# Kernel tuning notes

Hardware: AMD Instinct MI355X
Metric: run time of the kernel (lower is better)

The kernel has to match this reference:

```python
"""Hybrid decoder trunk with parallel head groups (Hymba-style integration).

Each of DEPTH layers:
  x = x + W_out( concat_groups[ mLSTM(h), MoBA(h), NSA(h) ] ),  h = RMSNorm(x)
  x = x + W2( relu(W1 RMSNorm(x))^2 )
One combined input projection per layer feeds all head groups; its columns are
partitioned among the groups. All mixers are causal.
Input  x: (BATCH, SEQ, D_MODEL) float32.
Output  : (BATCH, SEQ, D_MODEL).
"""
import math
import jax, jax.numpy as jnp
from jax import lax
import numpy as np

D_MODEL = 1024
BATCH = 4
SEQ = 8192
DEPTH = 2

D_MIX = D_MODEL
HEAD_DIM = 64
M_WIDTH = D_MIX // 2
M_HEAD_DIM = 128
M_HEADS = M_WIDTH // M_HEAD_DIM
M_CHUNK = 64
CONV_W = 4
B_WIDTH = D_MIX // 4
B_HEADS = B_WIDTH // HEAD_DIM
MOBA_BLOCK = 256
MOBA_TOPK = 3
N_WIDTH = D_MIX // 4
N_HEADS = N_WIDTH // HEAD_DIM
CMP_LEN = 32
CMP_STRIDE = 16
CMP_HIDDEN = 128
SEL_BLOCK = 64
SEL_TOPK = 16
WINDOW = 512
Q_BLOCK = 64
D_FF = 4 * D_MODEL
ROPE_THETA = 500000.0
ROT_DIM = HEAD_DIM // 4
NORM_EPS = 1e-6
NEG = -1e30
BIG = 1e9

SPLITS = ((M_WIDTH,) * 4 + (M_HEADS, M_HEADS)
          + (B_WIDTH,) * 3
          + (N_WIDTH,) + (HEAD_DIM,) * 6
          + (3 * N_HEADS,))
D_IN = sum(SPLITS)
SPLIT_POINTS = tuple(int(v) for v in np.cumsum(SPLITS)[:-1])


def rmsnorm(x, g):
    xf = x.astype(jnp.float32)
    y = xf * lax.rsqrt(jnp.mean(xf * xf, axis=-1, keepdims=True) + NORM_EPS)
    return (y * g.astype(jnp.float32)).astype(x.dtype)


def partial_rope(x):
    S = x.shape[-2]
    half = ROT_DIM // 2
    inv_freq = jnp.exp(-math.log(ROPE_THETA) * jnp.arange(half, dtype=jnp.float32) * (2.0 / ROT_DIM))
    ang = jnp.arange(S, dtype=jnp.float32)[:, None] * inv_freq[None, :]
    cos, sin = jnp.cos(ang), jnp.sin(ang)
    x1, x2, rest = x[..., :half], x[..., half:ROT_DIM], x[..., ROT_DIM:]
    return jnp.concatenate([x1 * cos - x2 * sin, x2 * cos + x1 * sin, rest], axis=-1)


def causal_conv(x, w):
    S = x.shape[1]
    xp = jnp.pad(x, ((0, 0), (CONV_W - 1, 0), (0, 0)))
    return sum(xp[:, j:j + S] * w[j] for j in range(CONV_W))


def masked_softmax(s, mask):
    p = jax.nn.softmax(jnp.where(mask, s, NEG), axis=-1)
    return jnp.where(mask, p, 0.0)


def mlstm(q, k, v, o_pre, i_pre, f_pre, norm_g):
    """q,k,v,o_pre [B,S,M_WIDTH]; i_pre,f_pre [B,S,M_HEADS]  -> [B,S,M_WIDTH]"""
    B, S, _ = q.shape
    NC, L, H, D = S // M_CHUNK, M_CHUNK, M_HEADS, M_HEAD_DIM

    def to_chunks(t):
        return t.reshape(B, NC, L, H, D).transpose(1, 0, 3, 2, 4)

    qc, kc, vc = to_chunks(q), to_chunks(k) * (D ** -0.5), to_chunks(v)
    lf = jax.nn.log_sigmoid(f_pre).reshape(B, NC, L, H).transpose(1, 0, 3, 2)
    li = i_pre.reshape(B, NC, L, H).transpose(1, 0, 3, 2)
    causal = jnp.tril(jnp.ones((L, L), dtype=bool))

    def step(carry, xs):
        C, n, m = carry
        qt, kt, vt, lft, lit = xs
        b = jnp.cumsum(lft, axis=-1)
        dmat = jnp.where(causal, b[..., :, None] - b[..., None, :] + lit[..., None, :], -jnp.inf)
        inter = b + m[..., None]
        m_t = jnp.maximum(inter, jnp.max(dmat, axis=-1))
        w_intra = jnp.exp(dmat - m_t[..., None])
        w_prev = jnp.exp(inter - m_t)
        s = jnp.einsum('bhtd,bhsd->bhts', qt, kt) * w_intra
        num = jnp.einsum('bhts,bhse->bhte', s, vt) + w_prev[..., None] * jnp.einsum('bhtd,bhde->bhte', qt, C)
        den = jnp.sum(s, axis=-1) + w_prev * jnp.einsum('bhtd,bhd->bht', qt, n)
        h = num / jnp.maximum(jnp.abs(den), jnp.exp(-m_t))[..., None]
        b_last = b[..., -1]
        g = b_last[..., None] - b + lit
        m_new = jnp.maximum(b_last + m, jnp.max(g, axis=-1))
        a = jnp.exp(b_last + m - m_new)
        w_s = jnp.exp(g - m_new[..., None])
        C = a[..., None, None] * C + jnp.einsum('bhs,bhsd,bhse->bhde', w_s, kt, vt)
        n = a[..., None] * n + jnp.einsum('bhs,bhsd->bhd', w_s, kt)
        return (C, n, m_new), h

    init = (jnp.zeros((B, H, D, D), jnp.float32), jnp.zeros((B, H, D), jnp.float32),
            jnp.zeros((B, H), jnp.float32))
    _, h = lax.scan(step, init, (qc, kc, vc, lf, li))
    h = h.transpose(1, 0, 3, 2, 4).reshape(B, S, H, D)
    h = rmsnorm(h, norm_g.reshape(H, D)).reshape(B, S, M_WIDTH)
    return jax.nn.sigmoid(o_pre) * h


def moba(q, k, v, q_g, k_g):
    """MoBA block-sparse attention. q,k,v [B,S,B_WIDTH] -> [B,S,B_WIDTH]"""
    B, S, _ = q.shape
    H, D, BS = B_HEADS, HEAD_DIM, MOBA_BLOCK
    heads = lambda t: t.reshape(B, S, H, D).transpose(0, 2, 1, 3)
    q = partial_rope(rmsnorm(heads(q), q_g))
    k = partial_rope(rmsnorm(heads(k), k_g))
    v = heads(v)
    NB = -(-S // BS)
    pad = NB * BS - S
    kp = jnp.pad(k, ((0, 0), (0, 0), (0, pad), (0, 0)))
    vp = jnp.pad(v, ((0, 0), (0, 0), (0, pad), (0, 0)))
    kb = kp.reshape(B, H, NB, BS, D)
    vb = vp.reshape(B, H, NB, BS, D)
    kmean = jnp.mean(kb, axis=3)
    topk = min(MOBA_TOPK, NB)
    scale = D ** -0.5
    gather = jax.vmap(jax.vmap(lambda blocks, idx: blocks[idx]))

    def block(j):
        t0 = j * Q_BLOCK
        tq = t0 + jnp.arange(Q_BLOCK)
        qj = lax.dynamic_slice_in_dim(q, t0, Q_BLOCK, axis=2)
        own = t0 // BS
        gs = jnp.einsum('bhqd,bhnd->bhqn', qj, kmean)
        gs = jnp.where(jnp.arange(NB) < own, gs, NEG)
        _, idx = lax.top_k(gs, topk)
        gk, gv = gather(kb, idx), gather(vb, idx)
        s_sel = jnp.einsum('bhqd,bhqrkd->bhqrk', qj, gk) * scale
        s_sel = jnp.where((jnp.arange(topk) < own)[:, None], s_sel, NEG).reshape(B, H, Q_BLOCK, topk * BS)
        ko = lax.dynamic_slice_in_dim(kp, own * BS, BS, axis=2)
        vo = lax.dynamic_slice_in_dim(vp, own * BS, BS, axis=2)
        s_own = jnp.einsum('bhqd,bhkd->bhqk', qj, ko) * scale
        s_own = jnp.where(own * BS + jnp.arange(BS)[None, :] <= tq[:, None], s_own, NEG)
        p = jax.nn.softmax(jnp.concatenate([s_sel, s_own], axis=-1), axis=-1)
        p_sel = p[..., :topk * BS].reshape(B, H, Q_BLOCK, topk, BS)
        p_own = p[..., topk * BS:]
        return (jnp.einsum('bhqrk,bhqrkd->bhqd', p_sel, gv)
                + jnp.einsum('bhqk,bhkd->bhqd', p_own, vo))

    out = lax.map(block, jnp.arange(S // Q_BLOCK))
    return out.transpose(1, 0, 3, 2, 4).reshape(B, S, B_WIDTH)


def nsa(q, kc, vc, ks, vs, kw, vw, g_pre, q_g, k_g, pe, w1, w2):
    """Native sparse attention. q [B,S,N_WIDTH]; k*/v* [B,S,HEAD_DIM]; g_pre [B,S,3*N_HEADS]"""
    B, S, _ = q.shape
    H, D = N_HEADS, HEAD_DIM
    scale = D ** -0.5
    q = rmsnorm(q.reshape(B, S, H, D), q_g).transpose(0, 2, 1, 3)
    qr = partial_rope(q)
    ks = partial_rope(rmsnorm(ks, k_g[1]))
    kw = partial_rope(rmsnorm(kw, k_g[2]))

    n_sub = CMP_LEN // CMP_STRIDE
    Nc = S // CMP_STRIDE - n_sub + 1

    def compress(t, pe_, w1_, w2_):
        c = t.reshape(B, S // CMP_STRIDE, CMP_STRIDE, D)
        blocks = jnp.concatenate([c[:, r:Nc + r] for r in range(n_sub)], axis=2) + pe_
        hid = jax.nn.silu(blocks.reshape(B, Nc, CMP_LEN * D) @ w1_)
        return hid @ w2_

    Kc = rmsnorm(compress(kc, pe[0], w1[0], w2[0]), k_g[0])
    Vc = compress(vc, pe[1], w1[1], w2[1])
    c_end = jnp.arange(Nc) * CMP_STRIDE + CMP_LEN - 1

    Nsel = S // SEL_BLOCK
    c_start = np.arange(Nc) * CMP_STRIDE
    s_start = np.arange(Nsel) * SEL_BLOCK
    overlap = jnp.asarray(((c_start[:, None] < s_start[None, :] + SEL_BLOCK)
                           & (c_start[:, None] + CMP_LEN > s_start[None, :])).astype(np.float32))
    ksb = ks.reshape(B, Nsel, SEL_BLOCK, D)
    vsb = vs.reshape(B, Nsel, SEL_BLOCK, D)
    ksel = min(SEL_TOPK, Nsel)
    gather_b = jax.vmap(lambda blocks, idx: blocks[idx])
    kw_pad = jnp.pad(kw, ((0, 0), (WINDOW, 0), (0, 0)))
    vw_pad = jnp.pad(vw, ((0, 0), (WINDOW, 0), (0, 0)))
    gates = jax.nn.sigmoid(g_pre).reshape(B, S, 3, H)

    def block(j):
        t0 = j * Q_BLOCK
        tq = t0 + jnp.arange(Q_BLOCK)
        qj = lax.dynamic_slice_in_dim(q, t0, Q_BLOCK, axis=2)
        qrj = lax.dynamic_slice_in_dim(qr, t0, Q_BLOCK, axis=2)
        s_c = jnp.einsum('bhqd,bcd->bhqc', qj, Kc) * scale
        p_c = masked_softmax(s_c, c_end[None, :] <= tq[:, None])
        o_c = jnp.einsum('bhqc,bcd->bhqd', p_c, Vc)
        imp = jnp.einsum('bhqc,cn->bqn', p_c, overlap)
        blk_q = tq // SEL_BLOCK
        jn = jnp.arange(Nsel)
        causal_blk = jn[None, :] <= blk_q[:, None]
        forced = causal_blk & ((jn[None, :] == 0) | (jn[None, :] >= blk_q[:, None] - 1))
        imp = jnp.where(forced, BIG, jnp.where(causal_blk, imp, NEG))
        _, sidx = lax.top_k(imp, ksel)
        gk, gv = gather_b(ksb, sidx), gather_b(vsb, sidx)
        pos = sidx[..., None] * SEL_BLOCK + jnp.arange(SEL_BLOCK)
        mask_s = (pos <= tq[None, :, None, None])[:, None]
        s_s = jnp.where(mask_s, jnp.einsum('bhqd,bqrkd->bhqrk', qrj, gk) * scale, NEG)
        p_s = jax.nn.softmax(s_s.reshape(B, H, Q_BLOCK, ksel * SEL_BLOCK), axis=-1)
        o_s = jnp.einsum('bhqrk,bqrkd->bhqd', p_s.reshape(B, H, Q_BLOCK, ksel, SEL_BLOCK), gv)
        kwj = lax.dynamic_slice_in_dim(kw_pad, t0, WINDOW + Q_BLOCK, axis=1)
        vwj = lax.dynamic_slice_in_dim(vw_pad, t0, WINDOW + Q_BLOCK, axis=1)
        posw = t0 - WINDOW + jnp.arange(WINDOW + Q_BLOCK)
        mask_w = ((posw[None, :] <= tq[:, None]) & (posw[None, :] > tq[:, None] - WINDOW)
                  & (posw[None, :] >= 0))
        s_w = jnp.where(mask_w, jnp.einsum('bhqd,bkd->bhqk', qrj, kwj) * scale, NEG)
        o_w = jnp.einsum('bhqk,bkd->bhqd', jax.nn.softmax(s_w, axis=-1), vwj)
        gj = lax.dynamic_slice_in_dim(gates, t0, Q_BLOCK, axis=1).transpose(0, 2, 3, 1)[..., None]
        return gj[:, 0] * o_c + gj[:, 1] * o_s + gj[:, 2] * o_w

    out = lax.map(block, jnp.arange(S // Q_BLOCK))
    return out.transpose(1, 0, 3, 2, 4).reshape(B, S, N_WIDTH)


def setup_inputs(seed: int = 0) -> dict:
    key = jax.random.key(seed)
    ks = jax.random.split(key, 20)
    nrm = lambda k, shape, s: jax.random.normal(k, shape, jnp.float32) * s
    L = DEPTH
    b_i = nrm(ks[2], (L, M_HEADS), 0.1)
    b_f = jnp.linspace(3.0, 6.0, M_HEADS, dtype=jnp.float32)[None, :] + nrm(ks[3], (L, M_HEADS), 0.1)
    return {
        "x": nrm(ks[0], (BATCH, SEQ, D_MODEL), 1.0),
        "w_in": nrm(ks[1], (L, D_MODEL, D_IN), D_MODEL ** -0.5),
        "b_if": jnp.concatenate([b_i, b_f], axis=-1),
        "conv_qk": nrm(ks[4], (L, CONV_W, 2 * M_WIDTH), CONV_W ** -0.5),
        "m_norm": 1.0 + nrm(ks[5], (L, M_WIDTH), 0.02),
        "moba_qk_norm": 1.0 + nrm(ks[6], (L, 2, HEAD_DIM), 0.02),
        "nsa_q_norm": 1.0 + nrm(ks[7], (L, HEAD_DIM), 0.02),
        "nsa_k_norm": 1.0 + nrm(ks[8], (L, 3, HEAD_DIM), 0.02),
        "cmp_pe": nrm(ks[9], (L, 2, CMP_LEN, HEAD_DIM), 0.02),
        "cmp_w1": nrm(ks[10], (L, 2, CMP_LEN * HEAD_DIM, CMP_HIDDEN), (CMP_LEN * HEAD_DIM) ** -0.5),
        "cmp_w2": nrm(ks[11], (L, 2, CMP_HIDDEN, HEAD_DIM), CMP_HIDDEN ** -0.5),
        "w_out": nrm(ks[12], (L, D_MIX, D_MODEL), D_MIX ** -0.5),
        "norm_mix": 1.0 + nrm(ks[13], (L, D_MODEL), 0.02),
        "norm_ffn": 1.0 + nrm(ks[14], (L, D_MODEL), 0.02),
        "w_ff1": nrm(ks[15], (L, D_MODEL, D_FF), D_MODEL ** -0.5),
        "w_ff2": nrm(ks[16], (L, D_FF, D_MODEL), D_FF ** -0.5),
    }


def reference(x, w_in, b_if, conv_qk, m_norm, moba_qk_norm, nsa_q_norm, nsa_k_norm,
              cmp_pe, cmp_w1, cmp_w2, w_out, norm_mix, norm_ffn, w_ff1, w_ff2):
    for l in range(DEPTH):
        h = rmsnorm(x, norm_mix[l])
        proj = jnp.einsum('bsd,de->bse', h, w_in[l]).astype(jnp.float32)
        (m_q, m_k, m_v, m_o, m_i, m_f, b_q, b_k, b_v,
         n_q, n_kc, n_vc, n_ks, n_vs, n_kw, n_vw, n_g) = jnp.split(proj, SPLIT_POINTS, axis=-1)
        qk = jax.nn.silu(causal_conv(jnp.concatenate([m_q, m_k], axis=-1), conv_qk[l]))
        gif = jnp.concatenate([m_i, m_f], axis=-1) + b_if[l]
        y_m = mlstm(qk[..., :M_WIDTH], qk[..., M_WIDTH:], m_v, m_o,
                    gif[..., :M_HEADS], gif[..., M_HEADS:], m_norm[l])
        y_b = moba(b_q, b_k, b_v, moba_qk_norm[l, 0], moba_qk_norm[l, 1])
        y_n = nsa(n_q, n_kc, n_vc, n_ks, n_vs, n_kw, n_vw, n_g, nsa_q_norm[l], nsa_k_norm[l],
                  cmp_pe[l], cmp_w1[l], cmp_w2[l])
        mix = jnp.concatenate([y_m, y_b, y_n], axis=-1).astype(x.dtype)
        x = x + jnp.einsum('bse,ed->bsd', mix, w_out[l])
        h = rmsnorm(x, norm_ffn[l])
        u = jnp.square(jax.nn.relu(jnp.einsum('bsd,df->bsf', h, w_ff1[l])))
        x = x + jnp.einsum('bsf,fd->bsd', u, w_ff2[l])
    return x
```

## Files before the change

### kernel.hip

```cpp
#include <hip/hip_runtime.h>
#include <hip/hip_cooperative_groups.h>
#include <cstdio>
#include <cstdint>
namespace cg = cooperative_groups;
namespace pg8 {
#define PG8_LAS __attribute__((address_space(3)))
typedef unsigned short bf16_t;
typedef short bf16x8 __attribute__((ext_vector_type(8)));
typedef float f32x4 __attribute__((ext_vector_type(4)));
typedef unsigned u32x4 __attribute__((ext_vector_type(4)));
constexpr int BM = 256, BK = 64, HALF = 128, HTB = HALF * BK * 2  , STAGE_BYTES = 8 * HTB, NXCD = 8, WGM = 8;

__host__ __device__ __forceinline__ int lds_byte(int r, int c) { const int st = (r >> 4) * 2 + (c >> 5), rr = r & 15, cc = c & 31, ob = rr * 64 + cc * 2; return st * 1024 + (ob ^ (((ob >> 9) & 1) << 5)); }
__host__ __device__ __forceinline__ void stage_rc(int b, int& R, int& C) { const int st = b / 1024, sb = b % 1024, swz = sb ^ (((sb >> 9) & 1) << 5); R = (st >> 1) * 16 + swz / 64; C = (st & 1) * 32 + (swz % 64) / 2; }
__host__ __device__ __forceinline__ int perm32(int rho) { const int n = rho >> 4, i = rho & 15; return 8 * (i >> 2) + 4 * n + (i & 3); }

struct Unit { int pm, pn; };
struct Gemm { const bf16_t* A; const bf16_t* Bt; int M, N, K; };

struct StaticOrder {
    int nM, nN, nwg, G, c;
    __host__ __device__ void init(int M, int N, int G_, int c_) { nM = M / BM; nN = N / BM; nwg = nM * nN; G = G_; c = c_; }
    __host__ __device__ bool next(int i, Unit& u) const {
        const long L = (long)i * G + c; if (L >= nwg) return false;
        int wgid = (int)L; { const int q = nwg / NXCD, r = nwg % NXCD, xcd = wgid % NXCD, off = wgid / NXCD; wgid = (xcd < r ? xcd * (q + 1) : r * (q + 1) + (xcd - r) * q) + off; }
        const int nig = WGM * nN, gid = wgid / nig, fm = gid * WGM, gsz = (nM - fm) < WGM ? (nM - fm) : WGM;
        u.pm = fm + ((wgid % nig) % gsz); u.pn = (wgid % nig) / gsz; return true;
    }
    __device__ __forceinline__ void a_ready(const Unit&) const {}
    __device__ __forceinline__ void done(const Unit&) const {}
};

__device__ __forceinline__ unsigned f2bf_u(float f) { unsigned u = __builtin_bit_cast(unsigned, f); return (u + 0x7fffu + ((u >> 16) & 1u)) >> 16; }
__device__ __forceinline__ unsigned pk2bf(float lo, float hi) { return f2bf_u(lo) | (f2bf_u(hi) << 16); }

__device__ __forceinline__ unsigned cvtpk_bf16(float lo, float hi) { typedef float f2_ __attribute__((ext_vector_type(2))); typedef __bf16 b2_ __attribute__((ext_vector_type(2)));
    f2_ v = {lo, hi}; b2_ b = __builtin_convertvector(v, b2_); return __builtin_bit_cast(unsigned, b); }
__device__ __forceinline__ float swz_xor16(float v) { return __uint_as_float((unsigned)__builtin_amdgcn_ds_swizzle((int)__float_as_uint(v), 0x1F | (16 << 10))); }
__device__ __forceinline__ float half_sum(float v) { auto rr = __builtin_amdgcn_permlane32_swap(__float_as_uint(v), __float_as_uint(v), false, false); return __uint_as_float(rr[0]) + __uint_as_float(rr[1]); }
__device__ __forceinline__ float row_rstd(const unsigned long long* ssq, int row) { return __builtin_amdgcn_rsqf((float)ssq[row] * (1.0f / (1048576.0f * 1024.0f)) + 1e-6f); }

struct EpiProj {
    static constexpr bool PERM = true, AFTER_DRAIN = false;
    bf16_t* O; int ldc; float* gates; int gate0; const unsigned long long* ssp;
    __device__ __forceinline__ void operator()(const f32x4 (&acc)[2][2][4][2], const Unit& u, int wr, int wc, int fr, int fq) const {
        const int row0 = u.pm * BM + wr * 64 + fr; const int col0 = u.pn * BM + wc * 32 + 8 * fq;
        float rsv[2][4];
#pragma unroll
        for (int ai = 0; ai < 2; ++ai)
#pragma unroll
            for (int m = 0; m < 4; ++m) rsv[ai][m] = row_rstd(ssp, row0 + ai * HALF + m * 16);
#pragma unroll
        for (int ai = 0; ai < 2; ++ai)
#pragma unroll
            for (int m = 0; m < 4; ++m) { const int row = row0 + ai * HALF + m * 16; bf16_t* rowp = O + (size_t)row * ldc + col0; const float rs = rsv[ai][m];
#pragma unroll
                for (int bj = 0; bj < 2; ++bj) { const f32x4 v0 = acc[ai][bj][m][0] * rs, v1 = acc[ai][bj][m][1] * rs;
                    u32x4 w; w.x = cvtpk_bf16(v0[0], v0[1]); w.y = cvtpk_bf16(v0[2], v0[3]); w.z = cvtpk_bf16(v1[0], v1[1]); w.w = cvtpk_bf16(v1[2], v1[3]);
                    *(u32x4*)(rowp + bj * HALF) = w;
                    const int c = col0 + bj * HALF - gate0;
                    if (c >= 0 && c < 32) { float* g = gates + (size_t)row * 32 + c; *(f32x4*)g = v0; *(f32x4*)(g + 4) = v1; } } }
    }
};
struct EpiRelu2 {
    static constexpr bool PERM = true, AFTER_DRAIN = false;
    bf16_t* O; int ldc; const unsigned long long* ssp;
    __device__ __forceinline__ void operator()(const f32x4 (&acc)[2][2][4][2], const Unit& u, int wr, int wc, int fr, int fq) const {
        const int row0 = u.pm * BM + wr * 64 + fr; const int col0 = u.pn * BM + wc * 32 + 8 * fq;
        float rsv[2][4];
#pragma unroll
        for (int ai = 0; ai < 2; ++ai)
#pragma unroll
            for (int m = 0; m < 4; ++m) rsv[ai][m] = row_rstd(ssp, row0 + ai * HALF + m * 16);
#pragma unroll
        for (int ai = 0; ai < 2; ++ai)
#pragma unroll
            for (int m = 0; m < 4; ++m) { const int row = row0 + ai * HALF + m * 16; bf16_t* rowp = O + (size_t)row * ldc + col0; const float rs = rsv[ai][m];
#pragma unroll
                for (int bj = 0; bj < 2; ++bj) { f32x4 v0 = acc[ai][bj][m][0] * rs, v1 = acc[ai][bj][m][1] * rs;
#pragma unroll
                    for (int e = 0; e < 4; ++e) { float a = v0[e] > 0.f ? v0[e] : 0.f; v0[e] = a * a; float b = v1[e] > 0.f ? v1[e] : 0.f; v1[e] = b * b; }
                    u32x4 w; w.x = cvtpk_bf16(v0[0], v0[1]); w.y = cvtpk_bf16(v0[2], v0[3]); w.z = cvtpk_bf16(v1[0], v1[1]); w.w = cvtpk_bf16(v1[2], v1[3]);
                    *(u32x4*)(rowp + bj * HALF) = w; } }
    }
};
struct EpiResid {
    static constexpr bool PERM = false, AFTER_DRAIN = false;
    const float* base; float* out; int ldc; bf16_t* xb; unsigned long long* ssp;
    __device__ __forceinline__ void operator()(const f32x4 (&acc)[2][2][4][2], const Unit& u, int wr, int wc, int fr, int fq) const {
        const int row0 = u.pm * BM + wr * 64 + fr; const int col0 = u.pn * BM + wc * 32 + 4 * fq;
#pragma unroll
        for (int ai = 0; ai < 2; ++ai)
#pragma unroll
            for (int m = 0; m < 4; ++m) { const int row = row0 + ai * HALF + m * 16; const size_t off = (size_t)row * ldc + col0; float ss = 0.f;
#pragma unroll
                for (int bj = 0; bj < 2; ++bj)
#pragma unroll
                    for (int n = 0; n < 2; ++n) { const size_t o = off + bj * HALF + n * 16; const f32x4 b = *(const f32x4*)(base + o); const f32x4 v = b + acc[ai][bj][m][n]; *(f32x4*)(out + o) = v;
                        if (xb) { ss += (v[0] * v[0] + v[1] * v[1]) + (v[2] * v[2] + v[3] * v[3]); typedef unsigned u32x2_ __attribute__((ext_vector_type(2)));
                            u32x2_ w; w.x = cvtpk_bf16(v[0], v[1]); w.y = cvtpk_bf16(v[2], v[3]); *(u32x2_*)(xb + o) = w; } }
                if (xb) { ss += swz_xor16(ss); ss = half_sum(ss); if (fq == 0) atomicAdd(ssp + row, (unsigned long long)(ss * 1048576.0f + 0.5f)); } }
    }
};

struct EpiAny {
    static constexpr bool AFTER_DRAIN = false;
    int kind; bool perm;
    bf16_t* O; int ldc; float* gates; int gate0; const float* base; float* out; bf16_t* xb; unsigned long long* ssp;
    __device__ __forceinline__ void operator()(const f32x4 (&acc)[2][2][4][2], const Unit& u, int wr, int wc, int fr, int fq) const {
        if (kind == 0) { EpiProj e{O, ldc, gates, gate0, ssp}; e(acc, u, wr, wc, fr, fq); }
        else if (kind == 1) { EpiRelu2 e{O, ldc, ssp}; e(acc, u, wr, wc, fr, fq); }
        else { EpiResid e{base, out, ldc, xb, ssp}; e(acc, u, wr, wc, fr, fq); }
    }
};
template <class Epi, class Sched, bool ALIGN_EPI = false, bool SP2 = false>
__device__ __forceinline__ void gemm_phase(PG8_LAS unsigned char* lds, const Gemm g, const Sched& S, const Epi& E, const int tid) {
    const int wid = __builtin_amdgcn_readfirstlane(tid >> 6), lane = tid & 63, wr = wid >> 2, wc = wid & 3, fr = lane & 15, fq = lane >> 4;
    const int K = g.K, nt = K / BK;
    unsigned voffA[2], voffB[2];
#pragma unroll
    for (int i = 0; i < 2; ++i) { int R, C; stage_rc(tid * 16 + i * 8192, R, C); const int Rb = E.perm ? ((R & ~31) + perm32(R & 31)) : R;
        voffA[i] = (unsigned)(R * K + C) * 2u; voffB[i] = (unsigned)(Rb * K + C) * 2u; }
    const size_t kstep = (size_t)(BK * 2);
    const size_t hstep = (size_t)HALF * K * 2;
    const size_t tstep = 2 * hstep;
    const unsigned ldsw = (unsigned)wid * 1024u;
    const int aoff = lds_byte(wr * 64 + fr, fq * 8), boff = lds_byte(wc * 32 + fr, fq * 8);
#define PG8_SA(b, h) (((b) * 2 + (h)) * HTB)
#define PG8_SB(b, h) ((4 + (b) * 2 + (h)) * HTB)
#define PG8_STAGE(bufoff, gbase, voff) do { _Pragma("unroll") for (int _i = 0; _i < 2; ++_i) \
        __builtin_amdgcn_global_load_lds((const unsigned*)((const char*)(gbase) + (voff)[_i]), (PG8_LAS unsigned*)(lds + (bufoff) + ldsw + _i * 8192), 16, 0, 0); } while (0)
#define PG8_LDA(dst, b, h) do { _Pragma("unroll") for (int m = 0; m < 4; ++m) _Pragma("unroll") for (int k = 0; k < 2; ++k) dst[m][k] = *(const PG8_LAS bf16x8*)(lds + PG8_SA(b, h) + aoff + m * 2048 + k * 1024); } while (0)
#define PG8_LDB(dst, b, h) do { _Pragma("unroll") for (int n = 0; n < 2; ++n) _Pragma("unroll") for (int k = 0; k < 2; ++k) dst[n][k] = *(const PG8_LAS bf16x8*)(lds + PG8_SB(b, h) + boff + n * 2048 + k * 1024); } while (0)
#define PG8_MMA(ai, bj, At, Bt) do { __builtin_amdgcn_s_setprio(1); _Pragma("unroll") for (int m = 0; m < 4; ++m) _Pragma("unroll") for (int n = 0; n < 2; ++n) _Pragma("unroll") for (int k = 0; k < 2; ++k) \
        acc[ai][bj][m][n] = __builtin_amdgcn_mfma_f32_16x16x32_bf16(Bt[n][k], At[m][k], acc[ai][bj][m][n], 0, 0, 0); __builtin_amdgcn_s_setprio(0); } while (0)
#define PG8_WAIT_V(n) asm volatile("s_waitcnt vmcnt(" #n ")" ::: "memory")
#define PG8_WAIT_L(n) asm volatile("s_waitcnt lgkmcnt(" #n ")" ::: "memory")
#define PG8_BAR __builtin_amdgcn_s_barrier()
#define PG8_SCHED __builtin_amdgcn_sched_barrier(0)
    Unit cur, nxt; int ui = 0;
    if (!S.next(0, cur)) return;
    f32x4 acc[2][2][4][2];
#pragma unroll
    for (int a = 0; a < 2; ++a)
#pragma unroll
        for (int b = 0; b < 2; ++b)
#pragma unroll
            for (int m = 0; m < 4; ++m)
#pragma unroll
                for (int n = 0; n < 2; ++n) acc[a][b][m][n] = (f32x4){0.f, 0.f, 0.f, 0.f};
    bf16x8 At[4][2], B0[2][2], B1[2][2];
    const char* cA = (const char*)g.A + (size_t)cur.pm * tstep; const char* cB = (const char*)g.Bt + (size_t)cur.pn * tstep;
    S.a_ready(cur);
    if constexpr (SP2) {
        PG8_STAGE(PG8_SB(0, 0), cB, voffB); PG8_STAGE(PG8_SB(0, 1), cB + hstep, voffB); PG8_STAGE(PG8_SA(0, 0), cA, voffA); PG8_STAGE(PG8_SA(0, 1), cA + hstep, voffA);
        if (wr == 1) PG8_BAR;
        PG8_WAIT_V(2); PG8_BAR;
        PG8_STAGE(PG8_SB(1, 0), cB + kstep, voffB); PG8_STAGE(PG8_SA(1, 0), cA + kstep, voffA); PG8_STAGE(PG8_SB(1, 1), cB + hstep + kstep, voffB);
        PG8_WAIT_V(6); PG8_BAR;
    } else {
        PG8_STAGE(PG8_SB(0, 0), cB, voffB); PG8_STAGE(PG8_SA(0, 0), cA, voffA); PG8_STAGE(PG8_SB(0, 1), cB + hstep, voffB); PG8_STAGE(PG8_SA(0, 1), cA + hstep, voffA);
        if (wr == 1) PG8_BAR;
        PG8_WAIT_V(4); PG8_BAR;
        PG8_STAGE(PG8_SB(1, 0), cB + kstep, voffB); PG8_STAGE(PG8_SA(1, 0), cA + kstep, voffA); PG8_STAGE(PG8_SB(1, 1), cB + hstep + kstep, voffB);
        PG8_WAIT_V(6); PG8_BAR;
    }
    for (;;) {
        const bool has_next = S.next(ui + 1, nxt);
        const char* nA = has_next ? (const char*)g.A + (size_t)nxt.pm * tstep : cA; const char* nB = has_next ? (const char*)g.Bt + (size_t)nxt.pn * tstep : cB;
        for (int t = 0; t < nt; t += 2) {
            const bool last = (t == nt - 2);
            const char* a1 = cA + (size_t)(t + 1) * kstep;
            const char* a2 = last ? nA : cA + (size_t)(t + 2) * kstep; const char* b2 = last ? nB : cB + (size_t)(t + 2) * kstep;
            const char* a3 = a2 + kstep; const char* b3 = b2 + kstep;
            if (last && has_next) S.a_ready(nxt);
            if constexpr (SP2) {
            PG8_LDB(B0, 0, 0); PG8_LDB(B1, 0, 1); PG8_SCHED; PG8_LDA(At, 0, 0); PG8_STAGE(PG8_SA(1, 1), a1 + hstep, voffA);
            PG8_WAIT_V(8); PG8_WAIT_L(0); PG8_BAR; PG8_MMA(0, 0, At, B0); PG8_MMA(0, 1, At, B1); PG8_BAR; PG8_SCHED;
            PG8_LDA(At, 0, 1); PG8_STAGE(PG8_SB(0, 0), b2, voffB); PG8_STAGE(PG8_SB(0, 1), b2 + hstep, voffB); PG8_STAGE(PG8_SA(0, 0), a2, voffA);
            PG8_WAIT_V(8); PG8_WAIT_L(0); PG8_BAR; PG8_MMA(1, 0, At, B0); PG8_MMA(1, 1, At, B1); PG8_BAR; PG8_SCHED;
            PG8_LDB(B0, 1, 0); PG8_LDB(B1, 1, 1); PG8_SCHED; PG8_LDA(At, 1, 0); PG8_STAGE(PG8_SA(0, 1), a2 + hstep, voffA);
            PG8_WAIT_V(8); PG8_WAIT_L(0); PG8_BAR; PG8_MMA(0, 0, At, B0); PG8_MMA(0, 1, At, B1); PG8_BAR; PG8_SCHED;
            PG8_LDA(At, 1, 1); PG8_STAGE(PG8_SB(1, 0), b3, voffB); PG8_STAGE(PG8_SB(1, 1), b3 + hstep, voffB); PG8_STAGE(PG8_SA(1, 0), a3, voffA);
            PG8_WAIT_V(8); PG8_WAIT_L(0); PG8_BAR; PG8_MMA(1, 0, At, B0); PG8_MMA(1, 1, At, B1); PG8_BAR; PG8_SCHED;
            } else {
            PG8_LDB(B0, 0, 0); PG8_SCHED; PG8_LDA(At, 0, 0); PG8_STAGE(PG8_SA(1, 1), a1 + hstep, voffA);
            PG8_WAIT_L(8); PG8_BAR; PG8_WAIT_L(0); PG8_MMA(0, 0, At, B0); PG8_BAR; PG8_SCHED;
            PG8_LDB(B1, 0, 1); PG8_STAGE(PG8_SB(0, 0), b2, voffB);
            PG8_BAR; PG8_WAIT_L(0); PG8_MMA(0, 1, At, B1); PG8_BAR;
            PG8_LDA(At, 0, 1); PG8_STAGE(PG8_SA(0, 0), a2, voffA);
            PG8_BAR; PG8_WAIT_L(0); PG8_MMA(1, 0, At, B0); PG8_BAR; PG8_SCHED;
            PG8_STAGE(PG8_SB(0, 1), b2 + hstep, voffB);
            PG8_WAIT_V(6); PG8_BAR; PG8_MMA(1, 1, At, B1); PG8_BAR;
            PG8_LDB(B0, 1, 0); PG8_SCHED; PG8_LDA(At, 1, 0); PG8_STAGE(PG8_SA(0, 1), a2 + hstep, voffA);
            PG8_WAIT_L(8); PG8_BAR; PG8_WAIT_L(0); PG8_MMA(0, 0, At, B0); PG8_BAR; PG8_SCHED;
            PG8_LDB(B1, 1, 1); PG8_STAGE(PG8_SB(1, 0), b3, voffB);
            PG8_BAR; PG8_WAIT_L(0); PG8_MMA(0, 1, At, B1); PG8_BAR;
            PG8_LDA(At, 1, 1); PG8_STAGE(PG8_SA(1, 0), a3, voffA);
            PG8_BAR; PG8_WAIT_L(0); PG8_MMA(1, 0, At, B0); PG8_BAR; PG8_SCHED;
            PG8_STAGE(PG8_SB(1, 1), b3 + hstep, voffB);
            PG8_WAIT_V(6); PG8_BAR; PG8_MMA(1, 1, At, B1); PG8_BAR;
            }
        }
        if constexpr (ALIGN_EPI) { if (wr == 0) PG8_BAR; }
        if constexpr (!Epi::AFTER_DRAIN) { E(acc, cur, wr, wc, fr, fq); S.done(cur); }
        if (!has_next) break;
#pragma unroll
        for (int a = 0; a < 2; ++a)
#pragma unroll
            for (int b = 0; b < 2; ++b)
#pragma unroll
                for (int m = 0; m < 4; ++m)
#pragma unroll
                    for (int n = 0; n < 2; ++n) acc[a][b][m][n] = (f32x4){0.f, 0.f, 0.f, 0.f};
        cur = nxt; cA = nA; cB = nB; ++ui;
        if constexpr (ALIGN_EPI) { if (wr == 1) PG8_BAR; }
    }
    PG8_WAIT_V(0);
    if constexpr (!ALIGN_EPI) { if (wr == 0) PG8_BAR; }
    PG8_BAR;
    if constexpr (Epi::AFTER_DRAIN) { E.fused(acc, cur, wr, wc, fr, fq, lds, wid, lane); S.done(cur); }
#undef PG8_SA
#undef PG8_SB
#undef PG8_STAGE
#undef PG8_LDA
#undef PG8_LDB
#undef PG8_MMA
#undef PG8_WAIT_V
#undef PG8_WAIT_L
#undef PG8_BAR
#undef PG8_SCHED
}
}

typedef unsigned short bf16;
constexpr int NB = 4, SEQ = 8192, T = NB * SEQ, DM = 1024, DFF = 4096, DEPTH = 2;
constexpr int DIN = 3476, DINP = 3584;
constexpr int C_MQ = 0, C_MK = 512, C_MV = 1024, C_MO = 1536, C_BQ = 2048, C_BK = 2304, C_BV = 2560, C_NQ = 2816,
              C_NKC = 3072, C_NVC = 3136, C_NKS = 3200, C_NVS = 3264, C_NKW = 3328, C_NVW = 3392, C_GATE = 3456;
constexpr int NCMP = 511;
constexpr float EPS = 1e-6f;

__device__ __forceinline__ float bf2f(bf16 v) { return __builtin_bit_cast(float, (unsigned)v << 16); }
__device__ __forceinline__ bf16 f2bf(float f) { return (bf16)pg8::f2bf_u(f); }
template <int MASK> __device__ __forceinline__ float shx(float v) {
    if constexpr (MASK == 32) { auto rr = __builtin_amdgcn_permlane32_swap(__float_as_uint(v), __float_as_uint(v), false, false);
        return __uint_as_float(__builtin_amdgcn_mbcnt_lo(~0u, 0u) == 32u ? rr[0] : rr[1]); }
    else return __uint_as_float((unsigned)__builtin_amdgcn_ds_swizzle((int)__float_as_uint(v), 0x1F | (MASK << 10)));
}
__device__ __forceinline__ float xchg32(float v, int hi) { auto rr = __builtin_amdgcn_permlane32_swap(__float_as_uint(v), __float_as_uint(v), false, false); return __uint_as_float(hi ? rr[0] : rr[1]); }
__device__ __forceinline__ float hsum32(float v) { auto rr = __builtin_amdgcn_permlane32_swap(__float_as_uint(v), __float_as_uint(v), false, false); return __uint_as_float(rr[0]) + __uint_as_float(rr[1]); }
__device__ __forceinline__ float hmax32(float v) { auto rr = __builtin_amdgcn_permlane32_swap(__float_as_uint(v), __float_as_uint(v), false, false); return fmaxf(__uint_as_float(rr[0]), __uint_as_float(rr[1])); }
template <int MASK> __device__ __forceinline__ unsigned shxu(unsigned v) { return __float_as_uint(shx<MASK>(__uint_as_float(v))); }
__device__ __forceinline__ float wave_sum(float v) {
    v += shx<1>(v); v += shx<2>(v); v += shx<4>(v); v += shx<8>(v); v += shx<16>(v);
    auto rr = __builtin_amdgcn_permlane32_swap(__float_as_uint(v), __float_as_uint(v), false, false); return __uint_as_float(rr[0]) + __uint_as_float(rr[1]);
}
__device__ __forceinline__ float wave_max(float v) {
    v = fmaxf(v, shx<1>(v)); v = fmaxf(v, shx<2>(v)); v = fmaxf(v, shx<4>(v)); v = fmaxf(v, shx<8>(v)); v = fmaxf(v, shx<16>(v));
    auto rr = __builtin_amdgcn_permlane32_swap(__float_as_uint(v), __float_as_uint(v), false, false); return fmaxf(__uint_as_float(rr[0]), __uint_as_float(rr[1]));
}
__device__ __forceinline__ float sgprf(float c) { asm volatile("" : "+s"(c)); return c; }
#define nbg (sgprf(-1e30f))
__device__ __forceinline__ int mk_tid(int wave_s) { int t; asm volatile("v_mbcnt_lo_u32_b32 %0, -1, 0\n\tv_mbcnt_hi_u32_b32 %0, -1, %0" : "=v"(t)); return t + wave_s * 64; }
__device__ __forceinline__ float zf_() { float z = 0.f; asm volatile("" : "+v"(z)); return z; }
__device__ __forceinline__ float rcpf_(float x) { return __builtin_amdgcn_rcpf(x); }
__device__ __forceinline__ float sigmoidf_(float x) { return rcpf_(1.f + __expf(-x)); }
__device__ __forceinline__ float log_sigmoidf_(float x) { return fminf(x, 0.f) - __logf(1.f + __expf(-fabsf(x))); }
__device__ __forceinline__ void rope_cs(int pos, int f, float& c, float& s) {
    const float invf = f == 0 ? 1.0f : f == 1 ? 0.193922758102417f : f == 2 ? 0.03760603442788124f : f == 3 ? 0.007292666472494602f : f == 4 ? 0.0014142136787995696f
                     : f == 5 ? 0.00027424818836152554f : f == 6 ? 5.318298644851893e-05f : 1.031338433676865e-05f;
    const float ang = (float)pos * invf;
    const float k = rintf(ang * 0.15915493667125702f);
    float r = fmaf(-k, 6.2831854820251465f, ang); r = fmaf(-k, -1.7484555314695172e-07f, r);
    c = __cosf(r); s = __sinf(r);
}


__device__ __forceinline__ float dot64(const bf16* __restrict__ kp, const float* q) {
    const uint4* k4 = (const uint4*)kp; float a = 0.f;
#pragma unroll
    for (int j = 0; j < 8; ++j) { const uint4 w = k4[j]; const unsigned ww[4] = {w.x, w.y, w.z, w.w};
#pragma unroll
        for (int e = 0; e < 4; ++e) { a = fmaf(q[8 * j + 2 * e], __builtin_bit_cast(float, ww[e] << 16), a); a = fmaf(q[8 * j + 2 * e + 1], __builtin_bit_cast(float, ww[e] & 0xffff0000u), a); } }
    return a;
}
__device__ __forceinline__ void dot64x4(const bf16* __restrict__ kp, const float (*q)[64], float (&a)[4]) {
    const uint4* k4 = (const uint4*)kp; a[0] = a[1] = a[2] = a[3] = 0.f;
#pragma unroll
    for (int j = 0; j < 8; ++j) { const uint4 w = k4[j]; const unsigned ww[4] = {w.x, w.y, w.z, w.w};
#pragma unroll
        for (int e = 0; e < 4; ++e) { const float k0 = __builtin_bit_cast(float, ww[e] << 16), k1 = __builtin_bit_cast(float, ww[e] & 0xffff0000u);
#pragma unroll
            for (int h = 0; h < 4; ++h) { a[h] = fmaf(q[h][8 * j + 2 * e], k0, a[h]); a[h] = fmaf(q[h][8 * j + 2 * e + 1], k1, a[h]); } } }
}

__host__ __device__ __forceinline__ int win_src(int n) {
    if (n < 2048) return n;
    if (n < 3456) return n + 8;
    if (n < 3464) return n - 3456 + 2048;
    if (n < 3476) return n;
    return -1;
}


typedef unsigned u32x4p __attribute__((ext_vector_type(4)));
__device__ __forceinline__ void ph_convert_w(const float* __restrict__ W, int K, int N, int NP, bf16* __restrict__ WT, int mode, int item, bool act, int t, float* tile  , const float* __restrict__ gk = nullptr) {
    const int nbx = NP / 64; const int n0 = (item % nbx) * 64, k0 = (item / nbx) * 64, c = t & 63, r = t >> 6;
    if (act) { const int src = mode ? win_src(n0 + c) : (n0 + c);
#pragma unroll
        for (int i = 0; i < 16; ++i) { const int k = r + 4 * i; tile[k * 65 + c] = (src >= 0) ? W[(size_t)(k0 + k) * N + src] * (gk ? gk[k0 + k] : 1.f) : 0.f; } }
    __syncthreads();
    if (act) { const int n = t >> 2, kc = (t & 3) * 16;
        u32x4p w0, w1;
#pragma unroll
        for (int e = 0; e < 4; ++e) { w0[e] = pg8::cvtpk_bf16(tile[(kc + 2 * e) * 65 + n], tile[(kc + 2 * e + 1) * 65 + n]); w1[e] = pg8::cvtpk_bf16(tile[(kc + 8 + 2 * e) * 65 + n], tile[(kc + 8 + 2 * e + 1) * 65 + n]); }
        u32x4p* dst = (u32x4p*)(WT + (size_t)(n0 + n) * K + k0 + kc); dst[0] = w0; dst[1] = w1; }
    __syncthreads();
}
__device__ __forceinline__ void ph_rmsnorm_row(const float* __restrict__ x, const float* __restrict__ g, bf16* __restrict__ H, int row, int lane) {
    const float4* xr = (const float4*)(x + (size_t)row * DM) + lane;
    float4 v[4]; float s = 0.f;
#pragma unroll
    for (int j = 0; j < 4; ++j) { v[j] = xr[64 * j]; s += v[j].x * v[j].x + v[j].y * v[j].y + v[j].z * v[j].z + v[j].w * v[j].w; }
    const float rstd = rsqrtf(wave_sum(s) * (1.f / DM) + EPS);
    uint2* o = (uint2*)(H + (size_t)row * DM) + lane;
#pragma unroll
    for (int j = 0; j < 4; ++j) { const float4 gg = ((const float4*)g)[lane + 64 * j];
        uint2 w; w.x = pg8::pk2bf(v[j].x * rstd * gg.x, v[j].y * rstd * gg.y); w.y = pg8::pk2bf(v[j].z * rstd * gg.z, v[j].w * rstd * gg.w); o[64 * j] = w; }
}
__device__ __forceinline__ void ph_x_row(const float* __restrict__ x, bf16* __restrict__ XB, unsigned long long* __restrict__ ssq, int row, int lane) {
    const float4* xr = (const float4*)(x + (size_t)row * DM) + lane;
    float4 v[4]; float s = 0.f;
#pragma unroll
    for (int j = 0; j < 4; ++j) { v[j] = xr[64 * j]; s += v[j].x * v[j].x + v[j].y * v[j].y + v[j].z * v[j].z + v[j].w * v[j].w; }
    s = wave_sum(s);
    uint2* o = (uint2*)(XB + (size_t)row * DM) + lane;
#pragma unroll
    for (int j = 0; j < 4; ++j) { uint2 w; w.x = pg8::cvtpk_bf16(v[j].x, v[j].y); w.y = pg8::cvtpk_bf16(v[j].z, v[j].w); o[64 * j] = w; }
    if (lane == 0) ssq[row] = (unsigned long long)(s * 1048576.0f + 0.5f);
}
__device__ __forceinline__ void ph_prep(bf16* __restrict__ P, const float* __restrict__ tab, const float* __restrict__ moba_g, const float* __restrict__ nsa_qg, const float* __restrict__ nsa_kg,
                                        float* __restrict__ kmean, int item, bool act, int t, float* red  ) {
    const int lane = t & 63, wid = t >> 6, tb = item % 128, kind = item / 128, rg = lane >> 3, dch = lane & 7;
    if (act) {
        int col; const float* g; bool rope;
        if (kind < 4) { col = C_BQ + kind * 64; g = moba_g; rope = true; }
        else if (kind < 8) { col = C_BK + (kind - 4) * 64; g = moba_g + 64; rope = true; }
        else if (kind < 12) { col = C_NQ + (kind - 8) * 64; g = nsa_qg; rope = false; }
        else if (kind == 12) { col = C_NKS; g = nsa_kg + 64; rope = true; }
        else { col = C_NKW; g = nsa_kg + 128; rope = true; }
        float gd[8];
#pragma unroll
        for (int e = 0; e < 8; ++e) gd[e] = g[dch * 8 + e];
        const int row0 = tb * 256 + wid * 64 + rg;
        u32x4p raw[8];
#pragma unroll
        for (int it = 0; it < 8; ++it) raw[it] = *(const u32x4p*)(P + (size_t)(row0 + it * 8) * DINP + col + dch * 8);
        float ks[8];
#pragma unroll
        for (int e = 0; e < 8; ++e) ks[e] = 0.f;
#pragma unroll
        for (int it = 0; it < 8; ++it) {
            const int row = row0 + it * 8, pos = row & (SEQ - 1);
            float y[8]; float ss = 0.f;
#pragma unroll
            for (int e = 0; e < 4; ++e) { y[2 * e] = __builtin_bit_cast(float, raw[it][e] << 16); y[2 * e + 1] = __builtin_bit_cast(float, raw[it][e] & 0xffff0000u); ss += y[2 * e] * y[2 * e] + y[2 * e + 1] * y[2 * e + 1]; }
            ss += shx<1>(ss); ss += shx<2>(ss); ss += shx<4>(ss);
            const float rstd = rsqrtf(ss * (1.f / 64.f) + EPS);
#pragma unroll
            for (int e = 0; e < 8; ++e) y[e] *= rstd * gd[e];
            if (rope) {
                float o[8];
#pragma unroll
                for (int e = 0; e < 8; ++e) o[e] = shx<1>(y[e]);
                if (dch < 2) { const float4 c0 = *(const float4*)(tab + pos * 16), c1 = *(const float4*)(tab + pos * 16 + 4), s0 = *(const float4*)(tab + pos * 16 + 8), s1 = *(const float4*)(tab + pos * 16 + 12);
                    const float cs[8] = {c0.x, c0.y, c0.z, c0.w, c1.x, c1.y, c1.z, c1.w}, sn[8] = {s0.x, s0.y, s0.z, s0.w, s1.x, s1.y, s1.z, s1.w};
#pragma unroll
                    for (int e = 0; e < 8; ++e) y[e] = dch ? (y[e] * cs[e] + o[e] * sn[e]) : (y[e] * cs[e] - o[e] * sn[e]); }
            }
            u32x4p w; w[0] = pg8::pk2bf(y[0], y[1]); w[1] = pg8::pk2bf(y[2], y[3]); w[2] = pg8::pk2bf(y[4], y[5]); w[3] = pg8::pk2bf(y[6], y[7]);
            *(u32x4p*)(P + (size_t)row * DINP + col + dch * 8) = w;
#pragma unroll
            for (int e = 0; e < 8; ++e) ks[e] += y[e];
        }
        if (kind >= 4 && kind < 8) {
#pragma unroll
            for (int e = 0; e < 8; ++e) { ks[e] += shx<8>(ks[e]); ks[e] += shx<16>(ks[e]); ks[e] += shx<32>(ks[e]); }
            if (rg == 0) {
#pragma unroll
                for (int e = 0; e < 8; ++e) red[wid * 64 + dch * 8 + e] = ks[e]; }
        }
    }
    __syncthreads();
    if (act && kind >= 4 && kind < 8 && wid == 0) { const float s = red[lane] + red[64 + lane] + red[128 + lane] + red[192 + lane];
        const int b = tb >> 5, n = tb & 31; kmean[(((size_t)b * 4 + (kind - 4)) * 32 + n) * 64 + lane] = s * (1.f / 256.f); }
    __syncthreads();
}
__device__ __forceinline__ void ph_compress(const bf16* __restrict__ P, const float* __restrict__ pe, const float* __restrict__ w1, const float* __restrict__ w2, const float* __restrict__ kg0,
                                            float* __restrict__ KVc, bf16* __restrict__ KVcb, int item, bool act, int t, float* sm  ) {
    float* in = sm; float* hid = sm + 2048;
    const int i = item % NCMP, b = (item / NCMP) & 3, kv = item / (NCMP * 4);
    const int col = kv ? C_NVC : C_NKC;
    if (act) for (int e = t; e < 2048; e += 256) { const int p = e >> 6, d = e & 63; in[e] = bf2f(P[(size_t)(b * SEQ + 16 * i + p) * DINP + col + d]) + pe[(kv * 32 + p) * 64 + d]; }
    __syncthreads();
    if (act && t < 128) { const float* w = w1 + (size_t)kv * 2048 * 128 + t; float a = 0.f;
#pragma unroll 8
        for (int k = 0; k < 2048; ++k) a = fmaf(in[k], w[(size_t)k * 128], a);
        hid[t] = a * rcpf_(1.f + __expf(-a)); }
    __syncthreads();
    if (act && t < 64) { const float* ww = w2 + (size_t)kv * 128 * 64 + t; float o = 0.f;
#pragma unroll 8
        for (int j = 0; j < 128; ++j) o = fmaf(hid[j], ww[j * 64], o);
        if (kv == 0) { const float ss = wave_sum(o * o); o = o * rsqrtf(ss * (1.f / 64.f) + EPS) * kg0[t]; }
        KVc[(((size_t)kv * NB + b) * 512 + i) * 64 + t] = o; KVcb[(((size_t)kv * NB + b) * 512 + i) * 64 + t] = f2bf(o);
        if (i == NCMP - 1) KVcb[(((size_t)kv * NB + b) * 512 + NCMP) * 64 + t] = 0; }
    __syncthreads();
}
__device__ __forceinline__ float conv_silu(const bf16* __restrict__ P, const float* __restrict__ cw  , int rowbase, int t, int c) {
    float a = 0.f;
#pragma unroll
    for (int j = 0; j < 4; ++j) { const int tt = t - 3 + j; if (tt >= 0) a = fmaf(cw[j * 1024 + c], bf2f(P[(size_t)(rowbase + tt) * DINP + c]), a); }
    return a * rcpf_(1.f + __expf(-a));
}
__device__ __forceinline__ void ph_mlstm_local(const bf16* __restrict__ P, const float* __restrict__ G, const float* __restrict__ cw, const float* __restrict__ bif,
                                               float* __restrict__ Cst, float* __restrict__ nst, float* __restrict__ dec, int u, bool act, int tid, unsigned char* sm) {
    bf16 (*ks)[128] = (bf16 (*)[128])sm; bf16 (*vs)[128] = (bf16 (*)[128])(sm + 16384); float* wS = (float*)(sm + 32768); float* lf = wS + 64;
    const int c = u & 127, h = (u >> 7) & 3, b = u >> 9;
    const int rowbase = b * SEQ, t0 = c * 64;
    if (act) {
        for (int e = tid; e < 64 * 128; e += 256) { const int s = e >> 7, d = e & 127;
            ks[s][d] = f2bf(conv_silu(P, cw, rowbase, t0 + s, 512 + h * 128 + d) * 0.08838834764831845f);
            vs[s][d] = P[(size_t)(rowbase + t0 + s) * DINP + C_MV + h * 128 + d]; }
        if (tid < 64) lf[tid] = log_sigmoidf_(G[(size_t)(rowbase + t0 + tid) * 32 + 4 + h] + bif[4 + h]);
    }
    __syncthreads();
    if (act && tid == 0) { float acc = 0.f;
        for (int s = 0; s < 64; ++s) { acc += lf[s]; lf[s] = acc; }
        dec[u] = __expf(acc); }
    __syncthreads();
    if (act && tid < 64) wS[tid] = __expf(lf[63] - lf[tid] + G[(size_t)(rowbase + t0 + tid) * 32 + h] + bif[h]);
    __syncthreads();
    if (act) {
        const int d = tid >> 1, e0 = (tid & 1) * 64;
        float acc[64];
#pragma unroll
        for (int e = 0; e < 64; ++e) acc[e] = 0.f;
        float an = 0.f;
        for (int s = 0; s < 64; ++s) { const float kw = wS[s] * bf2f(ks[s][d]); an += kw;
#pragma unroll
            for (int e = 0; e < 64; ++e) acc[e] = fmaf(kw, bf2f(vs[s][e0 + e]), acc[e]); }
        float* o = Cst + ((size_t)u * 128 + d) * 128 + e0;
#pragma unroll
        for (int e = 0; e < 64; ++e) o[e] = acc[e];
        if ((tid & 1) == 0) nst[(size_t)u * 128 + d] = an;
    }
    __syncthreads();
}
__device__ __forceinline__ void ph_mlstm_scan(float* __restrict__ Cst, float* __restrict__ nst, const float* __restrict__ dec, int item, int tid) {
    const int bh = item / 65, part = item % 65;
    float* base; int stride;
    if (part < 64) { base = Cst + (size_t)bh * 128 * 16384 + part * 256 + tid; stride = 16384; }
    else { if (tid >= 128) return; base = nst + (size_t)bh * 128 * 128 + tid; stride = 128; }
    float C = 0.f;
    for (int c = 0; c < 128; ++c) { const float dC = base[(size_t)c * stride]; base[(size_t)c * stride] = C; C = dec[bh * 128 + c] * C + dC; }
}
__device__ __forceinline__ void ph_mlstm_out(const bf16* __restrict__ P, const float* __restrict__ G, const float* __restrict__ cw, const float* __restrict__ bif,
                                             const float* __restrict__ Cst, const float* __restrict__ nst, const float* __restrict__ mnorm, bf16* __restrict__ MIX, int u, bool act, int tid, unsigned char* sm) {
    bf16 (*qs)[128] = (bf16 (*)[128])sm; float* ksS = (float*)(sm + 16384); bf16 (*ks)[128] = (bf16 (*)[128])ksS; bf16 (*vs)[128] = (bf16 (*)[128])(sm + 32768);
    float* bb = (float*)(sm + 49152); float* li = bb + 64;
    const int c = u & 127, h = (u >> 7) & 3, b = u >> 9;
    const int rowbase = b * SEQ, t0 = c * 64;
    if (act) {
        for (int e = tid; e < 64 * 128; e += 256) { const int s = e >> 7, d = e & 127;
            qs[s][d] = f2bf(conv_silu(P, cw, rowbase, t0 + s, h * 128 + d));
            ks[s][d] = f2bf(conv_silu(P, cw, rowbase, t0 + s, 512 + h * 128 + d) * 0.08838834764831845f);
            vs[s][d] = P[(size_t)(rowbase + t0 + s) * DINP + C_MV + h * 128 + d]; }
        if (tid < 64) { bb[tid] = log_sigmoidf_(G[(size_t)(rowbase + t0 + tid) * 32 + 4 + h] + bif[4 + h]); li[tid] = G[(size_t)(rowbase + t0 + tid) * 32 + h] + bif[h]; }
    }
    __syncthreads();
    if (act && tid == 0) { float acc = 0.f; for (int s = 0; s < 64; ++s) { acc += bb[s]; bb[s] = acc; } }
    __syncthreads();
    const int t = tid >> 2, part = tid & 3;
    float sreg[16];
    if (act) {
        const int s0 = part * 16;
#pragma unroll
        for (int j = 0; j < 16; ++j) { const int s = s0 + j; float a = 0.f;
            if (s <= t) { for (int d = 0; d < 128; ++d) a = fmaf(bf2f(qs[t][d]), bf2f(ks[s][d]), a); a *= __expf(bb[t] - bb[s] + li[s]); }
            sreg[j] = a; }
    }
    __syncthreads();
    float* S = ksS;
    if (act) {
#pragma unroll
        for (int j = 0; j < 16; ++j) S[t * 64 + part * 16 + j] = sreg[j];
    }
    __syncthreads();
    if (act) {
        const float Ft = __expf(bb[t]);
        float den = 0.f;
        for (int s = 0; s <= t; ++s) den += S[t * 64 + s];
        { const float* np = nst + (size_t)u * 128; float a = 0.f; for (int d = 0; d < 128; ++d) a = fmaf(bf2f(qs[t][d]), np[d], a); den += Ft * a; }
        const int e0 = part * 32;
        float acc[32];
#pragma unroll
        for (int e = 0; e < 32; ++e) acc[e] = 0.f;
        { const float* Cp = Cst + (size_t)u * 16384 + e0;
          for (int d = 0; d < 128; ++d) { const float qd = bf2f(qs[t][d]);
#pragma unroll
              for (int e = 0; e < 32; ++e) acc[e] = fmaf(qd, Cp[d * 128 + e], acc[e]); } }
#pragma unroll
        for (int e = 0; e < 32; ++e) acc[e] *= Ft;
        for (int s = 0; s <= t; ++s) { const float w = S[t * 64 + s];
#pragma unroll
            for (int e = 0; e < 32; ++e) acc[e] = fmaf(w, bf2f(vs[s][e0 + e]), acc[e]); }
        const float inv = rcpf_(fmaxf(fabsf(den), 1.f));
        float ss = 0.f;
#pragma unroll
        for (int e = 0; e < 32; ++e) { acc[e] *= inv; ss += acc[e] * acc[e]; }
        ss += shx<1>(ss); ss += shx<2>(ss);
        const float rstd = rsqrtf(ss * (1.f / 128.f) + EPS);
        const size_t row = (size_t)(rowbase + t0 + t);
#pragma unroll
        for (int e = 0; e < 32; ++e) { const int cc = h * 128 + e0 + e;
            const float o = sigmoidf_(bf2f(P[row * DINP + C_MO + cc]));
            MIX[row * DM + cc] = f2bf(acc[e] * rstd * mnorm[cc] * o); }
    }
    __syncthreads();
}

__device__ __forceinline__ void ph_moba(const bf16* __restrict__ P, const float* __restrict__ kmean, bf16* __restrict__ MIX, int gw, int lane, float* q) {
    const int bh = gw >> 13, tq = gw & (SEQ - 1), b = bh >> 2, h = bh & 3, own = tq >> 8;
    const size_t row = (size_t)b * SEQ + tq;
    __builtin_amdgcn_s_waitcnt(0); __builtin_amdgcn_wave_barrier();
    q[lane] = bf2f(P[row * DINP + C_BQ + h * 64 + lane]);
    __builtin_amdgcn_s_waitcnt(0); __builtin_amdgcn_wave_barrier();
    float gs = -3.0e38f;
    if (lane < 32) { if (lane < own) { const float* km = kmean + (((size_t)b * 4 + h) * 32 + lane) * 64; float a = 0.f; for (int d = 0; d < 64; ++d) a = fmaf(q[d], km[d], a); gs = a; } else gs = -1e30f; }
    int blk[4]; bool val[4];
#pragma unroll
    for (int r = 0; r < 3; ++r) { const float m = wave_max(gs); const unsigned long long bal = __ballot(gs == m); const int idx = __ffsll((long long)bal) - 1;
        blk[r] = idx; val[r] = (r < own); if (lane == idx) gs = -3.0e38f; }
    blk[3] = own; val[3] = true;
    float s[4][4]; float mx = -1e30f;
#pragma unroll
    for (int g = 0; g < 4; ++g)
#pragma unroll
        for (int i = 0; i < 4; ++i) { float a = -1e30f;
            if (val[g]) { const int pos = blk[g] * 256 + i * 64 + lane;
                if (g < 3 || pos <= tq) { const bf16* kp = P + ((size_t)b * SEQ + pos) * DINP + C_BK + h * 64; a = dot64(kp, q) * 0.125f; } }
            s[g][i] = a; mx = fmaxf(mx, a); }
    mx = wave_max(mx);
    float l = 0.f;
#pragma unroll
    for (int g = 0; g < 4; ++g)
#pragma unroll
        for (int i = 0; i < 4; ++i) { const float p = (s[g][i] > -1e29f) ? __expf(s[g][i] - mx) : 0.f; s[g][i] = p; l += p; }
    l = wave_sum(l);
    float o = 0.f;
#pragma unroll
    for (int g = 0; g < 4; ++g) { if (!val[g]) continue;
#pragma unroll
        for (int i = 0; i < 4; ++i) { const bf16* vp = P + ((size_t)b * SEQ + blk[g] * 256 + i * 64) * DINP + C_BV + h * 64 + lane;
            for (int src = 0; src < 64; ++src) { const float p = __shfl(s[g][i], src); o = fmaf(p, bf2f(vp[(size_t)src * DINP]), o); } } }
    MIX[row * DM + 512 + h * 64 + lane] = f2bf(o * rcpf_(l));
}

__device__ __forceinline__ void ph_nsa(const bf16* __restrict__ P, const float* __restrict__ G, const float* __restrict__ tab, const float* __restrict__ KVc, bf16* __restrict__ MIX, int gw, int lane, float* sm) {
    float (*qn)[64] = (float (*)[64])sm; float (*qr)[64] = (float (*)[64])(sm + 256); float* ps = sm + 512;
    const int b = gw >> 13, tq = gw & (SEQ - 1), blkq = tq >> 6;
    const size_t row = (size_t)b * SEQ + tq;
    __builtin_amdgcn_s_waitcnt(0); __builtin_amdgcn_wave_barrier();
#pragma unroll
    for (int h = 0; h < 4; ++h) { const float x = bf2f(P[row * DINP + C_NQ + h * 64 + lane]); qn[h][lane] = x;
        float y = x; const float other = shx<8>(x);
        if (lane < 16) { const int f = lane & 7; const float c = tab[tq * 16 + f], s = tab[tq * 16 + 8 + f]; y = (lane < 8) ? (x * c - other * s) : (x * c + other * s); }
        qr[h][lane] = y; }
    __builtin_amdgcn_s_waitcnt(0); __builtin_amdgcn_wave_barrier();
    const float* Kc = KVc + (size_t)b * 512 * 64; const float* Vc = KVc + ((size_t)NB + b) * 512 * 64;
    float out[4] = {0.f, 0.f, 0.f, 0.f};
    float gate[3][4];
#pragma unroll
    for (int br = 0; br < 3; ++br)
#pragma unroll
        for (int h = 0; h < 4; ++h) gate[br][h] = sigmoidf_(G[row * 32 + 8 + br * 4 + h]);
    const int ncv = (tq >= 31) ? ((tq - 31) >> 4) + 1 : 0;
    {
        float sc[8][4]; float mx[4] = {-1e30f, -1e30f, -1e30f, -1e30f};
#pragma unroll
        for (int i = 0; i < 8; ++i) { const int c = i * 64 + lane;
            float a[4] = {-1e30f, -1e30f, -1e30f, -1e30f};
            if (c < ncv) { const float* kp = Kc + (size_t)c * 64; a[0] = a[1] = a[2] = a[3] = 0.f;
                for (int d = 0; d < 64; ++d) { const float kd = kp[d]; a[0] = fmaf(qn[0][d], kd, a[0]); a[1] = fmaf(qn[1][d], kd, a[1]); a[2] = fmaf(qn[2][d], kd, a[2]); a[3] = fmaf(qn[3][d], kd, a[3]); }
#pragma unroll
                for (int h = 0; h < 4; ++h) a[h] *= 0.125f; }
#pragma unroll
            for (int h = 0; h < 4; ++h) { sc[i][h] = a[h]; mx[h] = fmaxf(mx[h], a[h]); } }
        float l[4];
#pragma unroll
        for (int h = 0; h < 4; ++h) { mx[h] = wave_max(mx[h]); l[h] = 0.f; }
#pragma unroll
        for (int i = 0; i < 8; ++i) { const int c = i * 64 + lane;
#pragma unroll
            for (int h = 0; h < 4; ++h) { const float p = (c < ncv) ? __expf(sc[i][h] - mx[h]) : 0.f; sc[i][h] = p; l[h] += p; } }
#pragma unroll
        for (int h = 0; h < 4; ++h) { l[h] = wave_sum(l[h]); l[h] = (l[h] > 0.f) ? rcpf_(l[h]) : 0.f; }
#pragma unroll
        for (int i = 0; i < 8; ++i) { float su = 0.f;
#pragma unroll
            for (int h = 0; h < 4; ++h) { sc[i][h] *= l[h]; su += sc[i][h]; }
            ps[i * 64 + lane] = su; }
        if (lane < 4) ps[512 + lane] = 0.f;
        float oc[4] = {0.f, 0.f, 0.f, 0.f};
#pragma unroll
        for (int i = 0; i < 8; ++i) { if (i * 64 >= ncv) break; const int nn = min(64, ncv - i * 64);
            for (int src = 0; src < nn; ++src) { const float v = Vc[(size_t)(i * 64 + src) * 64 + lane];
                oc[0] = fmaf(__shfl(sc[i][0], src), v, oc[0]); oc[1] = fmaf(__shfl(sc[i][1], src), v, oc[1]);
                oc[2] = fmaf(__shfl(sc[i][2], src), v, oc[2]); oc[3] = fmaf(__shfl(sc[i][3], src), v, oc[3]); } }
#pragma unroll
        for (int h = 0; h < 4; ++h) out[h] = gate[0][h] * oc[h];
    }
    __builtin_amdgcn_s_waitcnt(0); __builtin_amdgcn_wave_barrier();
    int sidx[16];
    {
        float v0, v1;
        { const int n = lane; float im = 0.f;
#pragma unroll
          for (int j = -1; j < 4; ++j) { const int c = 4 * n + j; if (c >= 0 && c < NCMP) im += ps[c]; }
          const bool causal = n <= blkq, forced = causal && (n == 0 || n >= blkq - 1);
          v0 = forced ? 1e9f : (causal ? im : -1e30f); }
        { const int n = lane + 64; float im = 0.f;
#pragma unroll
          for (int j = -1; j < 4; ++j) { const int c = 4 * n + j; if (c >= 0 && c < NCMP) im += ps[c]; }
          const bool causal = n <= blkq, forced = causal && (n == 0 || n >= blkq - 1);
          v1 = forced ? 1e9f : (causal ? im : -1e30f); }
#pragma unroll
        for (int k = 0; k < 16; ++k) { const float m = wave_max(fmaxf(v0, v1));
            const unsigned long long b0 = __ballot(v0 == m); int idx;
            if (b0) { idx = __ffsll((long long)b0) - 1; if (lane == idx) v0 = -3.0e38f; }
            else { const unsigned long long b1 = __ballot(v1 == m); idx = __ffsll((long long)b1) - 1; if (lane == idx) v1 = -3.0e38f; idx += 64; }
            sidx[k] = idx; }
    }
    {
        float sc[16][4]; float mx[4] = {-1e30f, -1e30f, -1e30f, -1e30f};
#pragma unroll
        for (int k = 0; k < 16; ++k) { const int n = sidx[k], pos = n * 64 + lane;
            float a[4] = {-1e30f, -1e30f, -1e30f, -1e30f};
            if (n <= blkq && pos <= tq) { const bf16* kp = P + ((size_t)b * SEQ + pos) * DINP + C_NKS; dot64x4(kp, qr, a);
#pragma unroll
                for (int h = 0; h < 4; ++h) a[h] *= 0.125f; }
#pragma unroll
            for (int h = 0; h < 4; ++h) { sc[k][h] = a[h]; mx[h] = fmaxf(mx[h], a[h]); } }
        float l[4];
#pragma unroll
        for (int h = 0; h < 4; ++h) { mx[h] = wave_max(mx[h]); l[h] = 0.f; }
#pragma unroll
        for (int k = 0; k < 16; ++k)
#pragma unroll
            for (int h = 0; h < 4; ++h) { const float p = (sc[k][h] > -1e29f) ? __expf(sc[k][h] - mx[h]) : 0.f; sc[k][h] = p; l[h] += p; }
#pragma unroll
        for (int h = 0; h < 4; ++h) l[h] = rcpf_(wave_sum(l[h]));
        float os[4] = {0.f, 0.f, 0.f, 0.f};
#pragma unroll
        for (int k = 0; k < 16; ++k) { const int n = sidx[k]; if (n > blkq) continue;
            const bf16* vp = P + ((size_t)b * SEQ + n * 64) * DINP + C_NVS + lane;
            for (int src = 0; src < 64; ++src) { const float v = bf2f(vp[(size_t)src * DINP]);
                os[0] = fmaf(__shfl(sc[k][0], src), v, os[0]); os[1] = fmaf(__shfl(sc[k][1], src), v, os[1]);
                os[2] = fmaf(__shfl(sc[k][2], src), v, os[2]); os[3] = fmaf(__shfl(sc[k][3], src), v, os[3]); } }
#pragma unroll
        for (int h = 0; h < 4; ++h) out[h] += gate[1][h] * os[h] * l[h];
    }
    {
        float sc[8][4]; float mx[4] = {-1e30f, -1e30f, -1e30f, -1e30f};
#pragma unroll
        for (int i = 0; i < 8; ++i) { const int pos = tq - 511 + i * 64 + lane;
            float a[4] = {-1e30f, -1e30f, -1e30f, -1e30f};
            if (pos >= 0) { const bf16* kp = P + ((size_t)b * SEQ + pos) * DINP + C_NKW; dot64x4(kp, qr, a);
#pragma unroll
                for (int h = 0; h < 4; ++h) a[h] *= 0.125f; }
#pragma unroll
            for (int h = 0; h < 4; ++h) { sc[i][h] = a[h]; mx[h] = fmaxf(mx[h], a[h]); } }
        float l[4];
#pragma unroll
        for (int h = 0; h < 4; ++h) { mx[h] = wave_max(mx[h]); l[h] = 0.f; }
#pragma unroll
        for (int i = 0; i < 8; ++i)
#pragma unroll
            for (int h = 0; h < 4; ++h) { const float p = (sc[i][h] > -1e29f) ? __expf(sc[i][h] - mx[h]) : 0.f; sc[i][h] = p; l[h] += p; }
#pragma unroll
        for (int h = 0; h < 4; ++h) l[h] = rcpf_(wave_sum(l[h]));
        float ow[4] = {0.f, 0.f, 0.f, 0.f};
#pragma unroll
        for (int i = 0; i < 8; ++i) { const int p0 = tq - 511 + i * 64; if (p0 + 63 < 0) continue;
            const int s0 = p0 < 0 ? -p0 : 0;
            for (int src = s0; src < 64; ++src) { const float v = bf2f(P[((size_t)b * SEQ + p0 + src) * DINP + C_NVW + lane]);
                ow[0] = fmaf(__shfl(sc[i][0], src), v, ow[0]); ow[1] = fmaf(__shfl(sc[i][1], src), v, ow[1]);
                ow[2] = fmaf(__shfl(sc[i][2], src), v, ow[2]); ow[3] = fmaf(__shfl(sc[i][3], src), v, ow[3]); } }
#pragma unroll
        for (int h = 0; h < 4; ++h) out[h] += gate[2][h] * ow[h] * l[h];
    }
#pragma unroll
    for (int h = 0; h < 4; ++h) MIX[row * DM + 768 + h * 64 + lane] = f2bf(out[h]);
}


#define LAS __attribute__((address_space(3)))
typedef short bf16x8 __attribute__((ext_vector_type(8)));
typedef float f32x16 __attribute__((ext_vector_type(16)));
typedef short s16x4 __attribute__((ext_vector_type(4)));
typedef unsigned u32x4v __attribute__((ext_vector_type(4)));
typedef float f32x2_t __attribute__((ext_vector_type(2)));
typedef __bf16 bf16x2_t __attribute__((ext_vector_type(2)));
constexpr int KROW = 144, VROW = 192;
constexpr int KBUF = 64 * KROW, VBUF = 64 * VROW, STG = KBUF + VBUF;
constexpr float SCL2 = 0.125f * 1.4426950408889634f;
constexpr float NEGBIG = -1e30f;

__device__ __forceinline__ unsigned cvtpk(float lo, float hi) { f32x2_t v = {lo, hi}; bf16x2_t b = __builtin_convertvector(v, bf16x2_t); return __builtin_bit_cast(unsigned, b); }
__device__ __forceinline__ int crow(int r, int hi) { return (r & 3) + 8 * (r >> 2) + 4 * hi; }
__device__ __forceinline__ s16x4 lds_tr(LAS const unsigned char* p) { return __builtin_bit_cast(s16x4, __builtin_amdgcn_ds_read_tr16_b64_v4i16((LAS s16x4*)p)); }

__device__ __forceinline__ bf16x8 scale_frag(bf16x8 v, float s) {
    const u32x4v w = __builtin_bit_cast(u32x4v, v); u32x4v o;
#pragma unroll
    for (int e = 0; e < 4; ++e) o[e] = cvtpk(__builtin_bit_cast(float, w[e] << 16) * s, __builtin_bit_cast(float, w[e] & 0xffff0000u) * s);
    return __builtin_bit_cast(bf16x8, o);
}
struct TileSrc { const bf16* k; const bf16* v; int stride; };
__device__ __forceinline__ void tile_load(u32x4v& kr, u32x4v& vr, const TileSrc& s, int t) {
    const int key = t >> 3, ch = t & 7;
    kr = *(const u32x4v*)(s.k + (size_t)key * s.stride + ch * 8); vr = *(const u32x4v*)(s.v + (size_t)key * s.stride + ch * 8);
}
__device__ __forceinline__ void tile_store(LAS unsigned char* buf, const u32x4v& kr, const u32x4v& vr, int t) {
    const int key = t >> 3, ch = t & 7;
    *(LAS u32x4v*)(buf + key * KROW + ch * 16) = kr; *(LAS u32x4v*)(buf + KBUF + key * VROW + ch * 16) = vr;
}
__device__ __forceinline__ void qk_tile(f32x16& p0, f32x16& p1, LAS const unsigned char* kb, const bf16x8 (&qf)[4], int r32, int hi, float cinit) {
    float ci = cinit; asm volatile("" : "+v"(ci));
#pragma unroll
    for (int r = 0; r < 16; ++r) { p0[r] = ci; p1[r] = ci; }
    LAS const unsigned char* a = kb + r32 * KROW + hi * 16;
#pragma unroll
    for (int ks = 0; ks < 4; ++ks) {
        const bf16x8 a0 = *(LAS const bf16x8*)(a + ks * 32), a1 = *(LAS const bf16x8*)(a + 32 * KROW + ks * 32);
        p0 = __builtin_amdgcn_mfma_f32_32x32x16_bf16(a0, qf[ks], p0, 0, 0, 0);
        p1 = __builtin_amdgcn_mfma_f32_32x32x16_bf16(a1, qf[ks], p1, 0, 0, 0);
    }
}
__device__ __forceinline__ void pv_tile(f32x16& o0, f32x16& o1, LAS const unsigned char* vb, const f32x16& p0, const f32x16& p1, int lane) {
    const int g = lane >> 4, i = lane & 15, hi = lane >> 5;
    LAS const unsigned char* base = vb + (4 * hi + (i >> 2)) * VROW + (16 * (g & 1) + 4 * (i & 3)) * 2;
#pragma unroll
    for (int s = 0; s < 4; ++s) {
        unsigned w[4];
#pragma unroll
        for (int e = 0; e < 4; ++e) { const int r = 8 * (s & 1) + 2 * e; w[e] = (s < 2) ? cvtpk(p0[r], p0[r + 1]) : cvtpk(p1[r], p1[r + 1]); }
        const u32x4v wv = {w[0], w[1], w[2], w[3]};
        const bf16x8 pf = __builtin_bit_cast(bf16x8, wv);
#pragma unroll
        for (int mb = 0; mb < 2; ++mb) {
            const s16x4 lo = lds_tr(base + s * 16 * VROW + mb * 64), hi4 = lds_tr(base + s * 16 * VROW + 8 * VROW + mb * 64);
            const bf16x8 vt = {lo[0], lo[1], lo[2], lo[3], hi4[0], hi4[1], hi4[2], hi4[3]};
            if (mb == 0) o0 = __builtin_amdgcn_mfma_f32_32x32x16_bf16(vt, pf, o0, 0, 0, 0);
            else o1 = __builtin_amdgcn_mfma_f32_32x32x16_bf16(vt, pf, o1, 0, 0, 0);
        }
    }
}
constexpr float SM_THR = 8.0f;
__device__ __forceinline__ void softmax_tile(f32x16& p0, f32x16& p1, f32x16& o0, f32x16& o1, float& mref, float& l, bool first) {
    float a = __builtin_fmaxf(__builtin_fmaxf(p0[0], p0[1]), p1[0]), b = __builtin_fmaxf(__builtin_fmaxf(p0[2], p0[3]), p1[1]);
    a = __builtin_fmaxf(__builtin_fmaxf(a, p1[2]), p1[3]);
#pragma unroll
    for (int r = 4; r < 16; r += 4) { a = __builtin_fmaxf(__builtin_fmaxf(a, p0[r]), p0[r + 1]); b = __builtin_fmaxf(__builtin_fmaxf(b, p0[r + 2]), p0[r + 3]);
        a = __builtin_fmaxf(__builtin_fmaxf(a, p1[r]), p1[r + 1]); b = __builtin_fmaxf(__builtin_fmaxf(b, p1[r + 2]), p1[r + 3]); }
    float rm = __builtin_fmaxf(a, b);
    { auto rr = __builtin_amdgcn_permlane32_swap(__float_as_uint(rm), __float_as_uint(rm), false, false); rm = __builtin_fmaxf(__uint_as_float(rr[0]), __uint_as_float(rr[1])); }
    if (first || __any(rm > SM_THR)) {
        const float dl = first ? rm : __builtin_fmaxf(rm, 0.f);
        mref += dl;
        const float f = __builtin_amdgcn_exp2f(-dl);
        l *= f;
#pragma unroll
        for (int r = 0; r < 16; ++r) { p0[r] -= dl; p1[r] -= dl; o0[r] *= f; o1[r] *= f; }
    }
    float s0 = 0.f, s1 = 0.f;
#pragma unroll
    for (int r = 0; r < 16; ++r) { p0[r] = __builtin_amdgcn_exp2f(p0[r]); p1[r] = __builtin_amdgcn_exp2f(p1[r]); s0 += p0[r]; s1 += p1[r]; }
    l += s0 + s1;
}


constexpr int PV_OFF = 2 * KBUF, PIPE_BYTES = 2 * KBUF + 2 * VBUF;
__device__ __forceinline__ void k_store(LAS unsigned char* lds, int slot, const u32x4v& kr, int t) { *(LAS u32x4v*)(lds + slot * KBUF + (t >> 3) * KROW + (t & 7) * 16) = kr; }
__device__ __forceinline__ void v_store(LAS unsigned char* lds, int voff, const u32x4v& vr, int t) { *(LAS u32x4v*)(lds + PV_OFF + voff + (t >> 3) * VROW + (t & 7) * 16) = vr; }
__device__ __forceinline__ u32x4v kv_load(const bf16* base, int stride, int t) { return *(const u32x4v*)(base + (size_t)(t >> 3) * stride + (t & 7) * 8); }
__device__ __forceinline__ void pv_frag(f32x16& o0, f32x16& o1, LAS const unsigned char* vb, const bf16x8 (&pf)[4], int lane) {
    const int g = lane >> 4, i = lane & 15, hi = lane >> 5;
    LAS const unsigned char* base = vb + (4 * hi + (i >> 2)) * VROW + (16 * (g & 1) + 4 * (i & 3)) * 2;
#pragma unroll
    for (int s = 0; s < 4; ++s)
#pragma unroll
        for (int mb = 0; mb < 2; ++mb) {
            const s16x4 lo = lds_tr(base + s * 16 * VROW + mb * 64), hi4 = lds_tr(base + s * 16 * VROW + 8 * VROW + mb * 64);
            const bf16x8 vt = {lo[0], lo[1], lo[2], lo[3], hi4[0], hi4[1], hi4[2], hi4[3]};
            if (mb == 0) o0 = __builtin_amdgcn_mfma_f32_32x32x16_bf16(vt, pf[s], o0, 0, 0, 0);
            else o1 = __builtin_amdgcn_mfma_f32_32x32x16_bf16(vt, pf[s], o1, 0, 0, 0);
        }
}
__device__ __forceinline__ void exp_pack(f32x16& p0, f32x16& p1, float& l, bf16x8 (&pf)[4]) {
    float s0 = 0.f, s1 = 0.f;
#pragma unroll
    for (int r = 0; r < 16; ++r) { p0[r] = __builtin_amdgcn_exp2f(p0[r]); p1[r] = __builtin_amdgcn_exp2f(p1[r]); s0 += p0[r]; s1 += p1[r]; }
    l += s0 + s1;
#pragma unroll
    for (int s = 0; s < 4; ++s) { u32x4v w;
#pragma unroll
        for (int e = 0; e < 4; ++e) { const int r = 8 * (s & 1) + 2 * e; w[e] = (s < 2) ? cvtpk(p0[r], p0[r + 1]) : cvtpk(p1[r], p1[r + 1]); }
        pf[s] = __builtin_bit_cast(bf16x8, w); }
}
template <class Pol>
__device__ __forceinline__ void attn_step_gen(const Pol& pol, int t, bool doqk, LAS unsigned char* lds, const bf16x8 (&qf)[4], float negm, f32x16& pc0, f32x16& pc1,
                                              f32x16& o0, f32x16& o1, float& l, int tid, int lane, int r32, int hi) {
    const int nt = pol.nt;
    u32x4v kr, vr;
    const bool ldk = (t + 2 < nt), ldv = (t + 1 < nt);
    if (ldk) kr = kv_load(pol.kptr(t + 2), pol.stride, tid);
    if (ldv) vr = kv_load(pol.vptr(t + 1), pol.stride, tid);
    f32x16 pn0, pn1; bf16x8 pf[4];
    if (doqk) { qk_tile(pn0, pn1, lds + ((t + 1) & 1) * KBUF, qf, r32, hi, pol.rowsel(t + 1) ? negm : NEGBIG); pol.mask(t + 1, pn0, pn1); }
    exp_pack(pc0, pc1, l, pf);
    pv_frag(o0, o1, lds + PV_OFF + (t & 1) * VBUF, pf, lane);
    if (ldk) k_store(lds, t & 1, kr, tid);
    if (ldv) v_store(lds, ((t + 1) & 1) * VBUF, vr, tid);
    __syncthreads();
    if (doqk) { pc0 = pn0; pc1 = pn1; }
}
template <class Pol>
__device__ __forceinline__ void attn_step_fast(const Pol& pol, int t, LAS unsigned char* lds, const bf16x8 (&qf)[4], float negm, f32x16& pc0, f32x16& pc1, f32x16& pn0, f32x16& pn1,
                                               f32x16& o0, f32x16& o1, float& l, u32x4v& kld, u32x4v& vld, const u32x4v& kst, const u32x4v& vst,
                                               int tid, int lane, int r32, int hi) {
    const int nt = pol.nt, tk = (t + 3 < nt) ? t + 3 : nt - 1, tv = (t + 2 < nt) ? t + 2 : nt - 1;
    kld = kv_load(pol.kptr(tk), pol.stride, tid); vld = kv_load(pol.vptr(tv), pol.stride, tid);
    bf16x8 pf[4];
    qk_tile(pn0, pn1, lds + ((t + 1) & 1) * KBUF, qf, r32, hi, pol.rowsel(t + 1) ? negm : NEGBIG);
    exp_pack(pc0, pc1, l, pf);
    pv_frag(o0, o1, lds + PV_OFF + (t & 1) * VBUF, pf, lane);
    k_store(lds, t & 1, kst, tid);
    v_store(lds, ((t + 1) & 1) * VBUF, vst, tid);
    __syncthreads();
}
template <class Pol>
__device__ __forceinline__ void attn_pipe(const Pol& pol, LAS unsigned char* lds, const bf16x8 (&qf)[4], float negm, f32x16& o0, f32x16& o1, float& l, int tid) {
    const int lane = tid & 63, r32 = lane & 31, hi = lane >> 5, nt = pol.nt;
    {
        const u32x4v k0 = kv_load(pol.kptr(0), pol.stride, tid), v0 = kv_load(pol.vptr(0), pol.stride, tid);
        u32x4v k1 = k0; if (nt > 1) k1 = kv_load(pol.kptr(1), pol.stride, tid);
        k_store(lds, 0, k0, tid); v_store(lds, 0, v0, tid); if (nt > 1) k_store(lds, 1, k1, tid);
    }
    __syncthreads();
    f32x16 pc0, pc1;
    qk_tile(pc0, pc1, lds, qf, r32, hi, pol.rowsel(0) ? negm : NEGBIG); pol.mask(0, pc0, pc1);
    int t = 0;
    for (; t < nt - 1 && t + 1 < pol.nmask; ++t)
        attn_step_gen(pol, t, true, lds, qf, negm, pc0, pc1, o0, o1, l, tid, lane, r32, hi);
    if (t < nt - 1) {
        const int tk0 = (t + 2 < nt) ? t + 2 : nt - 1;
        u32x4v ka = kv_load(pol.kptr(tk0), pol.stride, tid), va = kv_load(pol.vptr(t + 1), pol.stride, tid), kb, vb;
        f32x16 pd0, pd1;
        for (; t + 1 < nt - 1; t += 2) {
            attn_step_fast(pol, t, lds, qf, negm, pc0, pc1, pd0, pd1, o0, o1, l, kb, vb, ka, va, tid, lane, r32, hi);
            attn_step_fast(pol, t + 1, lds, qf, negm, pd0, pd1, pc0, pc1, o0, o1, l, ka, va, kb, vb, tid, lane, r32, hi);
        }
        if (t < nt - 1) {
            attn_step_fast(pol, t, lds, qf, negm, pc0, pc1, pd0, pd1, o0, o1, l, kb, vb, ka, va, tid, lane, r32, hi);
            pc0 = pd0; pc1 = pd1; ++t;
        }
    }
    attn_step_gen(pol, nt - 1, false, lds, qf, negm, pc0, pc1, o0, o1, l, tid, lane, r32, hi);
}
__device__ __forceinline__ float row_negm(const bf16x8 (&qf)[4], float kmax) {
    float ss = 0.f;
#pragma unroll
    for (int ks = 0; ks < 4; ++ks) { const u32x4v w = __builtin_bit_cast(u32x4v, qf[ks]);
#pragma unroll
        for (int e = 0; e < 4; ++e) { const float a = __builtin_bit_cast(float, w[e] << 16), b = __builtin_bit_cast(float, w[e] & 0xffff0000u); ss += a * a + b * b; } }
    ss += shx<32>(ss);
    return -(__builtin_sqrtf(ss) * kmax);
}
__device__ __forceinline__ float gain_kmax(const float* g, int lane) { return wave_max(fabsf(g[lane])) * (8.0f * 1.02f); }

constexpr int MOBA_KM_OFF = PIPE_BYTES, MOBA_TL_OFF = MOBA_KM_OFF + 32 * 64 * 4, MOBA_UW_OFF = MOBA_TL_OFF + 132 * 4;
struct MobaPol {
    int nt, nmask, stride, own, tq, hi; unsigned selbits; const bf16* Pk; const bf16* Pv; LAS const int* tl;
    __device__ __forceinline__ const bf16* kptr(int i) const { return Pk + (size_t)tl[i] * 64 * DINP; }
    __device__ __forceinline__ const bf16* vptr(int i) const { return Pv + (size_t)tl[i] * 64 * DINP; }
    __device__ __forceinline__ bool rowsel(int i) const { const int blk = tl[i] >> 2; return blk == own || ((selbits >> blk) & 1u); }
    __device__ __forceinline__ void mask_(int i, f32x16& p0, f32x16& p1) const {
        const int tile = tl[i];
        if ((tile >> 2) == own) { const int kbase = tile * 64;
#pragma unroll
            for (int r = 0; r < 16; ++r) { const int k0 = kbase + crow(r, hi); p0[r] = (k0 <= tq) ? p0[r] : NEGBIG; p1[r] = (k0 + 32 <= tq) ? p1[r] : NEGBIG; } }
    }
    __device__ __forceinline__ void mask(int i, f32x16& p0, f32x16& p1) const { mask_(i, p0, p1); }
};
__device__ __forceinline__ void moba_unit(const bf16* __restrict__ P, const float* __restrict__ kmean, const float* __restrict__ kgain, bf16* __restrict__ MIX, int b, int h, int qb, int tid, LAS unsigned char* lds) {
    asm volatile("" : "+v"(tid));
    const int lane = tid & 63, wid = __builtin_amdgcn_readfirstlane(tid >> 6), r32 = lane & 31, hi = lane >> 5;
    LAS float* km = (LAS float*)(lds + MOBA_KM_OFF); LAS int* tl = (LAS int*)(lds + MOBA_TL_OFF); LAS unsigned* uw = (LAS unsigned*)(lds + MOBA_UW_OFF);
    const int own = qb, tq = qb * 256 + wid * 32 + r32;
    const size_t rowq = (size_t)b * SEQ + tq;
    const bf16* Pb = P + (size_t)b * SEQ * DINP;
    bf16x8 qf[4];
#pragma unroll
    for (int ks = 0; ks < 4; ++ks) qf[ks] = *(const bf16x8*)(P + rowq * DINP + C_BQ + h * 64 + ks * 16 + hi * 8);
    const float kmax = gain_kmax(kgain, lane);
    for (int e = tid; e < own * 64; e += 512) km[e] = kmean[(((size_t)b * 4 + h) * 32) * 64 + e];
    __syncthreads();
    unsigned mask = 0u;
    {
        float qv[32];
#pragma unroll
        for (int ks = 0; ks < 4; ++ks)
#pragma unroll
            for (int j = 0; j < 8; ++j) qv[ks * 8 + j] = bf2f((bf16)qf[ks][j]);
        float b0 = -3e38f, b1 = -3e38f, b2 = -3e38f; int i0 = -1, i1 = -1, i2 = -1;
        for (int n = 0; n < own; ++n) {
            LAS const float* kp = km + n * 64 + hi * 8; float a = 0.f;
#pragma unroll
            for (int ks = 0; ks < 4; ++ks)
#pragma unroll
                for (int j = 0; j < 8; ++j) a = fmaf(qv[ks * 8 + j], kp[ks * 16 + j], a);
            a += shx<32>(a);
            if (a > b0) { b2 = b1; i2 = i1; b1 = b0; i1 = i0; b0 = a; i0 = n; }
            else if (a > b1) { b2 = b1; i2 = i1; b1 = a; i1 = n; }
            else if (a > b2) { b2 = a; i2 = n; }
        }
        if (i0 >= 0) mask |= 1u << i0; if (i1 >= 0) mask |= 1u << i1; if (i2 >= 0) mask |= 1u << i2;
    }
    { unsigned um = mask;
      um |= shxu<1>(um); um |= shxu<2>(um); um |= shxu<4>(um); um |= shxu<8>(um); um |= shxu<16>(um); um |= shxu<32>(um);
      if (lane == 0) uw[wid] = um; }
    __syncthreads();
    if (tid == 0) { unsigned um = 0u; for (int w = 0; w < 8; ++w) um |= uw[w];
        int cnt = 0; for (int s = 0; s < 4; ++s) tl[cnt++] = own * 4 + s;
        for (int n = 0; n < own; ++n) if ((um >> n) & 1u) for (int s = 0; s < 4; ++s) tl[cnt++] = n * 4 + s;
        tl[131] = cnt; }
    __syncthreads();
#pragma unroll
    for (int ks = 0; ks < 4; ++ks) qf[ks] = scale_frag(qf[ks], SCL2);
    f32x16 o0, o1;
#pragma unroll
    for (int r = 0; r < 16; ++r) { o0[r] = zf_(); o1[r] = o0[r]; }
    float l = 0.f;
    MobaPol pol; pol.nt = tl[131]; pol.nmask = 4; pol.stride = DINP; pol.own = own; pol.tq = tq; pol.hi = hi; pol.selbits = mask; pol.Pk = Pb + C_BK + h * 64; pol.Pv = Pb + C_BV + h * 64; pol.tl = tl;
    attn_pipe(pol, lds, qf, row_negm(qf, kmax), o0, o1, l, tid);
    l += shx<32>(l);
    const float inv = rcpf_(l);
    bf16* op = MIX + rowq * DM + 512 + h * 64 + 4 * hi;
#pragma unroll
    for (int g = 0; g < 4; ++g) {
        uint2 w0, w1;
        w0.x = cvtpk(o0[4 * g] * inv, o0[4 * g + 1] * inv); w0.y = cvtpk(o0[4 * g + 2] * inv, o0[4 * g + 3] * inv);
        w1.x = cvtpk(o1[4 * g] * inv, o1[4 * g + 1] * inv); w1.y = cvtpk(o1[4 * g + 2] * inv, o1[4 * g + 3] * inv);
        *(uint2*)(op + 8 * g) = w0; *(uint2*)(op + 32 + 8 * g) = w1;
    }
}

constexpr int NSA_S4_OFF = PIPE_BYTES, NSA_L4_OFF = NSA_S4_OFF + 8 * 8 * 128 * 4, NSA_SM_OFF = NSA_L4_OFF + 8 * 8 * 128 * 4;
struct NsaCtx { const bf16* Pb; const bf16* Kcb; const bf16* Vcb; int b, jq, tid, lane, wid, r32, hi, tq; unsigned mk0, mk1, mk2, mk3; };

template <int MODE>
__device__ __forceinline__ void nsa_tiles(const NsaCtx& c, LAS unsigned char* lds, const bf16x8 (&qf)[4], int nt, f32x16& o0, f32x16& o1, float& m, float& l, float pre) {
    const int tid = c.tid, lane = c.lane, r32 = c.r32, hi = c.hi, tq = c.tq, jq = c.jq;
    const int nw = (jq < 8 ? jq : 8) + 1;
    auto tile_of = [&](int i) -> int { return MODE < 2 ? i : (i == 0 ? jq : (MODE == 2 ? i - 1 : jq - nw + i)); };
    auto src_of = [&](int t) -> TileSrc {
        if (MODE < 2) return TileSrc{c.Kcb + (size_t)t * 64 * 64, c.Vcb + (size_t)t * 64 * 64, 64};
        if (MODE == 2) return TileSrc{c.Pb + (size_t)t * 64 * DINP + C_NKS, c.Pb + (size_t)t * 64 * DINP + C_NVS, DINP};
        return TileSrc{c.Pb + (size_t)t * 64 * DINP + C_NKW, c.Pb + (size_t)t * 64 * DINP + C_NVW, DINP};
    };
    u32x4v kr, vr;
    { const TileSrc s = src_of(tile_of(0)); tile_load(kr, vr, s, tid); }
    tile_store(lds, kr, vr, tid);
    __syncthreads();
    const int ncv = (tq >= 31) ? ((tq - 31) >> 4) + 1 : 0;
    for (int i = 0; i < nt; ++i) {
        const int tile = tile_of(i);
        if (i + 1 < nt) { const TileSrc s = src_of(tile_of(i + 1)); tile_load(kr, vr, s, tid); }
        LAS const unsigned char* buf = lds + (i & 1) * STG;
        const int kbase = tile * 64;
        bool rowsel = true;
        if (MODE == 2 && tile != jq) { const unsigned w = (tile >> 5) == 0 ? c.mk0 : (tile >> 5) == 1 ? c.mk1 : (tile >> 5) == 2 ? c.mk2 : c.mk3; rowsel = (w >> (tile & 31)) & 1u; }
        if (MODE != 2 || __any(rowsel)) {
            f32x16 p0, p1;
            qk_tile(p0, p1, buf, qf, r32, hi, MODE < 2 ? 0.f : (rowsel ? -m : NEGBIG));
            if (MODE < 2) {
#pragma unroll
                for (int r = 0; r < 16; ++r) { const int k0 = kbase + crow(r, hi); p0[r] = (k0 < ncv) ? p0[r] : NEGBIG; p1[r] = (k0 + 32 < ncv) ? p1[r] : NEGBIG; }
            } else if (MODE == 2) {
                if (tile == jq) {
#pragma unroll
                    for (int r = 0; r < 16; ++r) { const int k0 = kbase + crow(r, hi); p0[r] = (k0 <= tq) ? p0[r] : NEGBIG; p1[r] = (k0 + 32 <= tq) ? p1[r] : NEGBIG; }
                }
            } else if (tile == jq || tile + 8 == jq) {
#pragma unroll
                for (int r = 0; r < 16; ++r) { const int k0 = kbase + crow(r, hi);
                    p0[r] = (k0 <= tq && k0 + 511 >= tq) ? p0[r] : NEGBIG; p1[r] = (k0 + 32 <= tq && k0 + 32 + 511 >= tq) ? p1[r] : NEGBIG; }
            }
            if (MODE == 0) {
                float tm = fmaxf(p0[0], p1[0]);
#pragma unroll
                for (int r = 1; r < 16; ++r) tm = fmaxf(tm, fmaxf(p0[r], p1[r]));
                tm = fmaxf(tm, shx<32>(tm));
                const float mn = fmaxf(m, tm); float s = 0.f;
#pragma unroll
                for (int r = 0; r < 16; ++r) { s += (p0[r] > -1e29f ? __builtin_amdgcn_exp2f(p0[r] - mn) : 0.f) + (p1[r] > -1e29f ? __builtin_amdgcn_exp2f(p1[r] - mn) : 0.f); }
                l = l * __builtin_amdgcn_exp2f(m - mn) + s; m = mn;
            } else if (MODE == 1) {
#pragma unroll
                for (int r = 0; r < 16; ++r) { p0[r] = (p0[r] > -1e29f) ? __builtin_amdgcn_exp2f(p0[r] - m) * pre : 0.f; p1[r] = (p1[r] > -1e29f) ? __builtin_amdgcn_exp2f(p1[r] - m) * pre : 0.f; }
                pv_tile(o0, o1, buf + KBUF, p0, p1, lane);
                LAS float* S4 = (LAS float*)(lds + NSA_S4_OFF) + (c.wid * 8 + (r32 & 7)) * 128; LAS float* L4 = (LAS float*)(lds + NSA_L4_OFF) + (c.wid * 8 + (r32 & 7)) * 128;
#pragma unroll
                for (int mbk = 0; mbk < 2; ++mbk)
#pragma unroll
                    for (int g = 0; g < 4; ++g) {
                        float s4 = mbk ? (p1[4 * g] + p1[4 * g + 1]) + (p1[4 * g + 2] + p1[4 * g + 3]) : (p0[4 * g] + p0[4 * g + 1]) + (p0[4 * g + 2] + p0[4 * g + 3]);
                        float la = mbk ? p1[4 * g + 3] : p0[4 * g + 3];
                        s4 += shx<8>(s4); s4 += shx<16>(s4); la += shx<8>(la); la += shx<16>(la);
                        const int gi = tile * 16 + 8 * mbk + 2 * g + hi;
                        if (r32 < 8) { S4[gi] = s4; L4[gi] = la; }
                    }
            } else {
                softmax_tile(p0, p1, o0, o1, m, l, i == 0);
                pv_tile(o0, o1, buf + KBUF, p0, p1, lane);
            }
        }
        if (i + 1 < nt) tile_store(lds + ((i + 1) & 1) * STG, kr, vr, tid);
        __syncthreads();
    }
}

struct NsaSelPol {
    int nt, nmask, stride, jq, tq, hi; unsigned long long mlo, mhi; const bf16* Pk; const bf16* Pv;
    __device__ __forceinline__ int tile_of(int i) const { return i == 0 ? jq : i - 1; }
    __device__ __forceinline__ const bf16* kptr(int i) const { return Pk + (size_t)tile_of(i) * 64 * DINP; }
    __device__ __forceinline__ const bf16* vptr(int i) const { return Pv + (size_t)tile_of(i) * 64 * DINP; }
    __device__ __forceinline__ bool rowsel(int i) const { if (i == 0) return true; const int tile = i - 1; const unsigned long long w = tile < 64 ? mlo : mhi; return (w >> (tile & 63)) & 1ull; }
    __device__ __forceinline__ void mask(int i, f32x16& p0, f32x16& p1) const {
        if (i == 0) { const int kbase = jq * 64;
#pragma unroll
            for (int r = 0; r < 16; ++r) { const int k0 = kbase + crow(r, hi); p0[r] = (k0 <= tq) ? p0[r] : NEGBIG; p1[r] = (k0 + 32 <= tq) ? p1[r] : NEGBIG; } }
    }
};
struct NsaWinPol {
    int nt, nmask, stride, jq, tq, hi; const bf16* Pk; const bf16* Pv;
    __device__ __forceinline__ int tile_of(int i) const { return i == 0 ? jq : jq - nt + i; }
    __device__ __forceinline__ const bf16* kptr(int i) const { return Pk + (size_t)tile_of(i) * 64 * DINP; }
    __device__ __forceinline__ const bf16* vptr(int i) const { return Pv + (size_t)tile_of(i) * 64 * DINP; }
    __device__ __forceinline__ bool rowsel(int) const { return true; }
    __device__ __forceinline__ void mask(int i, f32x16& p0, f32x16& p1) const {
        const int tile = tile_of(i);
        if (tile == jq || tile + 8 == jq) { const int kbase = tile * 64;
#pragma unroll
            for (int r = 0; r < 16; ++r) { const int k0 = kbase + crow(r, hi);
                p0[r] = (k0 <= tq && k0 + 511 >= tq) ? p0[r] : NEGBIG; p1[r] = (k0 + 32 <= tq && k0 + 32 + 511 >= tq) ? p1[r] : NEGBIG; } }
    }
};
__device__ __forceinline__ void nsa_unit(const bf16* __restrict__ P, const float* __restrict__ G, const float* __restrict__ tab, const bf16* __restrict__ KVcb, const float* __restrict__ kgain  , bf16* __restrict__ MIX,
                                         int b, int jq, int tid, LAS unsigned char* lds) {
    asm volatile("" : "+v"(tid));
    NsaCtx c; c.b = b; c.jq = jq; c.tid = tid; c.lane = tid & 63; c.wid = __builtin_amdgcn_readfirstlane(tid >> 6); c.r32 = c.lane & 31; c.hi = c.lane >> 5;
    const int qi = c.r32 & 7, hh = c.r32 >> 3, hi = c.hi, lane = c.lane;
    c.tq = jq * 64 + c.wid * 8 + qi;
    c.Pb = P + (size_t)b * SEQ * DINP; c.Kcb = KVcb + (size_t)b * 512 * 64; c.Vcb = KVcb + ((size_t)NB + b) * 512 * 64;
    c.mk0 = c.mk1 = c.mk2 = c.mk3 = 0u;
    const size_t rowq = (size_t)b * SEQ + c.tq;
    bf16x8 qf[4];
#pragma unroll
    for (int ks = 0; ks < 4; ++ks) qf[ks] = scale_frag(*(const bf16x8*)(P + rowq * DINP + C_NQ + hh * 64 + ks * 16 + hi * 8), SCL2);
    const float g0 = sigmoidf_(G[rowq * 32 + 8 + hh]);
    { LAS float* gl = (LAS float*)(lds + NSA_SM_OFF + 1024); gl[tid] = sigmoidf_(G[rowq * 32 + 12 + hh]); gl[512 + tid] = sigmoidf_(G[rowq * 32 + 16 + hh]); }
    f32x16 a0, a1;
    {
        const int ncvmax = min(4 * jq + 3, NCMP), nct = (ncvmax + 63) >> 6;
        f32x16 o0, o1;
#pragma unroll
        for (int r = 0; r < 16; ++r) { o0[r] = zf_(); o1[r] = o0[r]; }
        float m = NEGBIG, l = 0.f;
        nsa_tiles<0>(c, lds, qf, nct, o0, o1, m, l, 0.f);
        l += shx<32>(l);
        const float pre = (l > 0.f) ? rcpf_(l) : 0.f;
        nsa_tiles<1>(c, lds, qf, nct, o0, o1, m, l, pre);
#pragma unroll
        for (int r = 0; r < 16; ++r) { a0[r] = g0 * o0[r]; a1[r] = g0 * o1[r]; }
    }
    {
        LAS unsigned* sm = (LAS unsigned*)(lds + NSA_SM_OFF);
        for (int q = 0; q < 8; ++q) {
            LAS const float* S4 = (LAS const float*)(lds + NSA_S4_OFF) + (c.wid * 8 + q) * 128; LAS const float* L4 = (LAS const float*)(lds + NSA_L4_OFF) + (c.wid * 8 + q) * 128;
            float v0, v1;
            { const int n = lane; const bool causal = n <= jq, forced = causal && (n == 0 || n >= jq - 1);
              float im = 0.f; if (causal) { im = S4[n]; if (n > 0) im += L4[n - 1]; }
              v0 = forced ? 1e9f : (causal ? im : -1e30f); }
            { const int n = lane + 64; const bool causal = n <= jq, forced = causal && (n >= jq - 1);
              float im = 0.f; if (causal) { im = S4[n] + L4[n - 1]; }
              v1 = forced ? 1e9f : (causal ? im : -1e30f); }
            const unsigned b0_ = __float_as_uint(v0), b1_ = __float_as_uint(v1);
            const unsigned u0 = b0_ ^ ((b0_ >> 31) ? 0xFFFFFFFFu : 0x80000000u), u1 = b1_ ^ ((b1_ >> 31) ? 0xFFFFFFFFu : 0x80000000u);
            unsigned T = 0u;
#pragma unroll
            for (int bit = 31; bit >= 0; --bit) { const unsigned cand = T | (1u << bit);
                const int cn = __popcll(__ballot(u0 >= cand)) + __popcll(__ballot(u1 >= cand));
                if (cn >= 16) T = cand; }
            const unsigned long long g0b = __ballot(u0 > T), g1b = __ballot(u1 > T), e0b = __ballot(u0 == T), e1b = __ballot(u1 == T);
            const int rem = 16 - (__popcll(g0b) + __popcll(g1b));
            const unsigned long long ltm = (1ull << lane) - 1ull;
            const unsigned long long sel0 = g0b | __ballot(u0 == T && __popcll(e0b & ltm) < rem);
            const unsigned long long sel1 = g1b | __ballot(u1 == T && __popcll(e0b) + __popcll(e1b & ltm) < rem);
            if (lane == 0) { sm[(c.wid * 8 + q) * 4 + 0] = (unsigned)sel0; sm[(c.wid * 8 + q) * 4 + 1] = (unsigned)(sel0 >> 32); sm[(c.wid * 8 + q) * 4 + 2] = (unsigned)sel1; sm[(c.wid * 8 + q) * 4 + 3] = (unsigned)(sel1 >> 32); }
        }
        __builtin_amdgcn_s_waitcnt(0xc07f); __builtin_amdgcn_wave_barrier();
        c.mk0 = sm[(c.wid * 8 + qi) * 4 + 0]; c.mk1 = sm[(c.wid * 8 + qi) * 4 + 1]; c.mk2 = sm[(c.wid * 8 + qi) * 4 + 2]; c.mk3 = sm[(c.wid * 8 + qi) * 4 + 3];
    }
    LAS float* stash = (LAS float*)(lds + NSA_S4_OFF) + c.wid * 1024 + lane;
    LAS float* stash2 = (LAS float*)(lds + NSA_L4_OFF) + c.wid * 1024 + lane;
#pragma unroll
    for (int r = 0; r < 16; ++r) { stash[r * 64] = a0[r]; stash2[r * 64] = a1[r]; }
    {
        const u32x4v qw = __builtin_bit_cast(u32x4v, qf[0]); u32x4v w;
#pragma unroll
        for (int e = 0; e < 4; ++e) {
            float y[2];
#pragma unroll
            for (int k = 0; k < 2; ++k) { const int j = 2 * e + k; const float x = k ? __builtin_bit_cast(float, qw[e] & 0xffff0000u) : __builtin_bit_cast(float, qw[e] << 16); const float other = shx<32>(x);
                const float cs = tab[c.tq * 16 + j], sn = tab[c.tq * 16 + 8 + j]; y[k] = hi ? (x * cs + other * sn) : (x * cs - other * sn); }
            w[e] = cvtpk(y[0], y[1]);
        }
        qf[0] = __builtin_bit_cast(bf16x8, w);
    }
    {
        f32x16 o0, o1;
#pragma unroll
        for (int r = 0; r < 16; ++r) { o0[r] = zf_(); o1[r] = o0[r]; }
        float l = 0.f;
        NsaSelPol pol; pol.nt = jq + 1; pol.nmask = 1; pol.stride = DINP; pol.jq = jq; pol.tq = c.tq; pol.hi = hi; pol.mlo = (unsigned long long)c.mk0 | ((unsigned long long)c.mk1 << 32); pol.mhi = (unsigned long long)c.mk2 | ((unsigned long long)c.mk3 << 32); pol.Pk = c.Pb + C_NKS; pol.Pv = c.Pb + C_NVS;
        attn_pipe(pol, lds, qf, row_negm(qf, gain_kmax(kgain + 64, lane)), o0, o1, l, tid);
        l += shx<32>(l);
        int t2 = tid; asm volatile("" : "+v"(t2));
        const float sc = ((LAS const float*)(lds + NSA_SM_OFF + 1024))[t2] * rcpf_(l);
        LAS float* st1 = (LAS float*)(lds + NSA_S4_OFF) + (t2 >> 6) * 1024 + (t2 & 63); LAS float* st2 = (LAS float*)(lds + NSA_L4_OFF) + (t2 >> 6) * 1024 + (t2 & 63);
#pragma unroll
        for (int r = 0; r < 16; ++r) { st1[r * 64] = fmaf(sc, o0[r], st1[r * 64]); st2[r * 64] = fmaf(sc, o1[r], st2[r * 64]); }
    }
    {
        f32x16 o0, o1;
#pragma unroll
        for (int r = 0; r < 16; ++r) { o0[r] = zf_(); o1[r] = o0[r]; }
        float l = 0.f;
        NsaWinPol pol; pol.nt = (jq < 8 ? jq : 8) + 1; pol.nmask = 2; pol.stride = DINP; pol.jq = jq; pol.tq = c.tq; pol.hi = hi; pol.Pk = c.Pb + C_NKW; pol.Pv = c.Pb + C_NVW;
        attn_pipe(pol, lds, qf, row_negm(qf, gain_kmax(kgain + 128, lane)), o0, o1, l, tid);
        l += shx<32>(l);
        int t2 = tid; asm volatile("" : "+v"(t2));
        const float sc = ((LAS const float*)(lds + NSA_SM_OFF + 1024))[512 + t2] * rcpf_(l);
        LAS const float* st1 = (LAS const float*)(lds + NSA_S4_OFF) + (t2 >> 6) * 1024 + (t2 & 63); LAS const float* st2 = (LAS const float*)(lds + NSA_L4_OFF) + (t2 >> 6) * 1024 + (t2 & 63);
#pragma unroll
        for (int r = 0; r < 16; ++r) { a0[r] = fmaf(sc, o0[r], st1[r * 64]); a1[r] = fmaf(sc, o1[r], st2[r * 64]); }
    }
    int t3 = tid; asm volatile("" : "+v"(t3));
    const int ln3 = t3 & 63, r3 = ln3 & 31;
    bf16* op = MIX + ((size_t)b * SEQ + jq * 64 + (t3 >> 6) * 8 + (r3 & 7)) * DM + 768 + (r3 >> 3) * 64 + 4 * (ln3 >> 5);
#pragma unroll
    for (int g = 0; g < 4; ++g) {
        uint2 w0, w1;
        w0.x = cvtpk(a0[4 * g], a0[4 * g + 1]); w0.y = cvtpk(a0[4 * g + 2], a0[4 * g + 3]);
        w1.x = cvtpk(a1[4 * g], a1[4 * g + 1]); w1.y = cvtpk(a1[4 * g + 2], a1[4 * g + 3]);
        *(uint2*)(op + 8 * g) = w0; *(uint2*)(op + 32 + 8 * g) = w1;
    }
}


constexpr int MQ_PITCH = 272, MV_PITCH = 320;
constexpr int ML_G_OFF = 0;
constexpr int ML_Q_OFF = 4096;
constexpr int ML_K_OFF = ML_Q_OFF + 64 * MQ_PITCH;
constexpr int ML_V_OFF = ML_K_OFF + 64 * MV_PITCH;
constexpr int ML_END = ML_V_OFF + 64 * MV_PITCH;
static_assert(ML_END <= 131072, "mlstm LDS");
constexpr float KSCALE = 0.08838834764831845f;

__device__ __forceinline__ void qk2_rows(const bf16* __restrict__ P, const float* __restrict__ cw, bf16* __restrict__ QK2, int bid, int G, int tid) {
    asm volatile("" : "+v"(tid));
    const int ch = tid & 127, c0 = ch * 8;
    float tp[4][8];
#pragma unroll
    for (int j = 0; j < 4; ++j) { const float4 a = *(const float4*)(cw + j * 1024 + c0), b4 = *(const float4*)(cw + j * 1024 + c0 + 4);
        tp[j][0] = a.x; tp[j][1] = a.y; tp[j][2] = a.z; tp[j][3] = a.w; tp[j][4] = b4.x; tp[j][5] = b4.y; tp[j][6] = b4.z; tp[j][7] = b4.w; }
    const float sc = (c0 >= 512) ? KSCALE : 1.f;
    for (int row0 = bid * 4 + (tid >> 7); row0 < T; row0 += G * 16) {
        u32x4v w[4][4];
#pragma unroll
        for (int q = 0; q < 4; ++q) { const int row = row0 + q * G * 4, t = row & (SEQ - 1);
#pragma unroll
            for (int j = 0; j < 4; ++j) { w[q][j] = u32x4v{0u, 0u, 0u, 0u}; if (row < T && t - 3 + j >= 0) w[q][j] = *(const u32x4v*)(P + (size_t)(row - 3 + j) * DINP + c0); } }
#pragma unroll
        for (int q = 0; q < 4; ++q) { const int row = row0 + q * G * 4;
            float y[8];
#pragma unroll
            for (int e = 0; e < 8; ++e) y[e] = 0.f;
#pragma unroll
            for (int j = 0; j < 4; ++j)
#pragma unroll
                for (int e = 0; e < 4; ++e) { y[2 * e] = fmaf(tp[j][2 * e], __builtin_bit_cast(float, w[q][j][e] << 16), y[2 * e]); y[2 * e + 1] = fmaf(tp[j][2 * e + 1], __builtin_bit_cast(float, w[q][j][e] & 0xffff0000u), y[2 * e + 1]); }
#pragma unroll
            for (int e = 0; e < 8; ++e) y[e] = y[e] * rcpf_(1.f + __expf(-y[e])) * sc;
            u32x4v o; o[0] = cvtpk(y[0], y[1]); o[1] = cvtpk(y[2], y[3]); o[2] = cvtpk(y[4], y[5]); o[3] = cvtpk(y[6], y[7]);
            if (row < T) *(u32x4v*)(QK2 + (size_t)row * 1024 + c0) = o; }
    }
}

struct MlRaw { u32x4v q[2], k[2], v[2]; float gf, gi; };
template <bool WITH_Q> __device__ __forceinline__ void ml_load(MlRaw& r, const bf16* __restrict__ P, const bf16* __restrict__ QK2, const float* __restrict__ G, const float* __restrict__ bif, int u, int tid) {
    const int c = u & 127, h = (u >> 7) & 3, b = u >> 9, row0 = b * SEQ + c * 64, s = tid >> 3;
#pragma unroll
    for (int pass = 0; pass < 2; ++pass) { const int ch = (tid & 7) + 8 * pass;
        if (WITH_Q) r.q[pass] = *(const u32x4v*)(QK2 + (size_t)(row0 + s) * 1024 + h * 128 + ch * 8);
        r.k[pass] = *(const u32x4v*)(QK2 + (size_t)(row0 + s) * 1024 + 512 + h * 128 + ch * 8);
        r.v[pass] = *(const u32x4v*)(P + (size_t)(row0 + s) * DINP + C_MV + h * 128 + ch * 8); }
    if (tid < 64) { r.gf = G[(size_t)(row0 + tid) * 32 + 4 + h] + bif[4 + h]; r.gi = G[(size_t)(row0 + tid) * 32 + h] + bif[h]; }
}
__device__ __forceinline__ void mlstm_gates(const MlRaw& r, int tid, LAS float* gs) {
    if (tid < 64) { gs[tid] = log_sigmoidf_(r.gf); gs[128 + tid] = r.gi; }
    __syncthreads();
    if (tid < 64) { float a = 0.f; for (int s = 0; s <= tid; ++s) a += gs[s]; gs[64 + tid] = a; }
    __syncthreads();
}

__device__ __forceinline__ void mlstm_m1_phase(const bf16* __restrict__ P, const bf16* __restrict__ QK2, const float* __restrict__ G, const float* __restrict__ bif,
                                               bf16* __restrict__ CT, float* __restrict__ nst, float* __restrict__ dec, int bid, int Gd, int tid, LAS unsigned char* lds) {
    asm volatile("" : "+v"(tid));
    const int lane = tid & 63, wid = __builtin_amdgcn_readfirstlane(tid >> 6), hi = lane >> 5;
    LAS float* gs = (LAS float*)(lds + ML_G_OFF);
    MlRaw raw;
    if (bid < 2048) ml_load<false>(raw, P, QK2, G, bif, bid, tid);
    for (int u = bid; u < 2048; u += Gd) {
        mlstm_gates(raw, tid, gs);
        if (tid == 0) dec[u] = __expf(gs[64 + 63]);
        {
            const int s = tid >> 3; const float ws = __expf(gs[64 + 63] - gs[64 + s] + gs[128 + s]);
#pragma unroll
            for (int pass = 0; pass < 2; ++pass) { const int ch = (tid & 7) + 8 * pass; u32x4v w;
#pragma unroll
                for (int e = 0; e < 4; ++e) w[e] = cvtpk(__builtin_bit_cast(float, raw.k[pass][e] << 16) * ws, __builtin_bit_cast(float, raw.k[pass][e] & 0xffff0000u) * ws);
                *(LAS u32x4v*)(lds + ML_K_OFF + s * MV_PITCH + ch * 16) = w;
                *(LAS u32x4v*)(lds + ML_V_OFF + s * MV_PITCH + ch * 16) = raw.v[pass]; }
        }
        if (u + Gd < 2048) ml_load<false>(raw, P, QK2, G, bif, u + Gd, tid);
        __syncthreads();
        const int g = lane >> 4, i = lane & 15;
        const int mb = wid >> 1, nb0 = 2 * (wid & 1);
        f32x16 acc0, acc1;
#pragma unroll
        for (int r = 0; r < 16; ++r) { acc0[r] = zf_(); acc1[r] = acc0[r]; }
        LAS const unsigned char* trb = lds + (4 * hi + (i >> 2)) * MV_PITCH + (16 * (g & 1) + 4 * (i & 3)) * 2;
#pragma unroll
        for (int ks = 0; ks < 4; ++ks) {
            const s16x4 alo = lds_tr(trb + ML_K_OFF + ks * 16 * MV_PITCH + mb * 64), ahi = lds_tr(trb + ML_K_OFF + ks * 16 * MV_PITCH + 8 * MV_PITCH + mb * 64);
            const bf16x8 af = {alo[0], alo[1], alo[2], alo[3], ahi[0], ahi[1], ahi[2], ahi[3]};
            const s16x4 b0lo = lds_tr(trb + ML_V_OFF + ks * 16 * MV_PITCH + nb0 * 64), b0hi = lds_tr(trb + ML_V_OFF + ks * 16 * MV_PITCH + 8 * MV_PITCH + nb0 * 64);
            const s16x4 b1lo = lds_tr(trb + ML_V_OFF + ks * 16 * MV_PITCH + (nb0 + 1) * 64), b1hi = lds_tr(trb + ML_V_OFF + ks * 16 * MV_PITCH + 8 * MV_PITCH + (nb0 + 1) * 64);
            const bf16x8 bf0 = {b0lo[0], b0lo[1], b0lo[2], b0lo[3], b0hi[0], b0hi[1], b0hi[2], b0hi[3]}, bf1 = {b1lo[0], b1lo[1], b1lo[2], b1lo[3], b1hi[0], b1hi[1], b1hi[2], b1hi[3]};
            acc0 = __builtin_amdgcn_mfma_f32_32x32x16_bf16(af, bf0, acc0, 0, 0, 0);
            acc1 = __builtin_amdgcn_mfma_f32_32x32x16_bf16(af, bf1, acc1, 0, 0, 0);
        }
        bf16* ct = CT + (size_t)u * 16384;
#pragma unroll
        for (int gq = 0; gq < 4; ++gq) { const int d0 = 32 * mb + 8 * gq + 4 * hi;
            uint2 w0, w1; w0.x = cvtpk(acc0[4 * gq], acc0[4 * gq + 1]); w0.y = cvtpk(acc0[4 * gq + 2], acc0[4 * gq + 3]); w1.x = cvtpk(acc1[4 * gq], acc1[4 * gq + 1]); w1.y = cvtpk(acc1[4 * gq + 2], acc1[4 * gq + 3]);
            *(uint2*)(ct + (size_t)(32 * nb0 + (lane & 31)) * 128 + d0) = w0; *(uint2*)(ct + (size_t)(32 * (nb0 + 1) + (lane & 31)) * 128 + d0) = w1; }
        if (tid < 128) { float a = 0.f; for (int s = 0; s < 64; ++s) a += bf2f(*(LAS const bf16*)(lds + ML_K_OFF + s * MV_PITCH + tid * 2)); nst[(size_t)u * 128 + tid] = a; }
        __syncthreads();
    }
}
__device__ __forceinline__ void mlstm_scan(bf16* __restrict__ CT, float* __restrict__ nst, const float* __restrict__ dec, int item, int tid) {
    asm volatile("" : "+v"(tid));
    const int bh = item / 9, part = item % 9;
    if (part < 8) {
        bf16* base = CT + (size_t)bh * 128 * 16384 + (part * 512 + tid) * 4;
        float C[4] = {0.f, 0.f, 0.f, 0.f};
        for (int c0 = 0; c0 < 128; c0 += 16) {
            uint2 w[16];
#pragma unroll
            for (int k = 0; k < 16; ++k) w[k] = *(const uint2*)(base + (size_t)(c0 + k) * 16384);
#pragma unroll
            for (int k = 0; k < 16; ++k) { const float a = dec[bh * 128 + c0 + k];
                uint2 o; o.x = cvtpk(C[0], C[1]); o.y = cvtpk(C[2], C[3]); *(uint2*)(base + (size_t)(c0 + k) * 16384) = o;
                C[0] = fmaf(a, C[0], __builtin_bit_cast(float, w[k].x << 16)); C[1] = fmaf(a, C[1], __builtin_bit_cast(float, w[k].x & 0xffff0000u));
                C[2] = fmaf(a, C[2], __builtin_bit_cast(float, w[k].y << 16)); C[3] = fmaf(a, C[3], __builtin_bit_cast(float, w[k].y & 0xffff0000u)); }
        }
    } else if (tid < 128) {
        float* base = nst + (size_t)bh * 128 * 128 + tid; float C = 0.f;
        for (int c = 0; c < 128; ++c) { const float dC = base[(size_t)c * 128]; base[(size_t)c * 128] = C; C = dec[bh * 128 + c] * C + dC; }
    }
}

__device__ __forceinline__ void mlstm_m3_phase(const bf16* __restrict__ P, const bf16* __restrict__ QK2, const float* __restrict__ G, const float* __restrict__ bif,
                                               const bf16* __restrict__ CT, const float* __restrict__ nst, const float* __restrict__ mnorm, bf16* __restrict__ MIX, int bid, int Gd, int tid, LAS unsigned char* lds) {
    asm volatile("" : "+v"(tid));
    const int lane = tid & 63, wid = __builtin_amdgcn_readfirstlane(tid >> 6), hi = lane >> 5, r32 = lane & 31;
    LAS float* gs = (LAS float*)(lds + ML_G_OFF);
    MlRaw raw;
    if (bid < 2048) ml_load<true>(raw, P, QK2, G, bif, bid, tid);
    for (int u = bid; u < 2048; u += Gd) {
    const int c = u & 127, h = (u >> 7) & 3, b = u >> 9, t0 = c * 64;
    const int tb = wid & 1, eb = wid >> 1, t = 32 * tb + r32;
    bf16x8 cf[8]; uint2 opre[4]; float npv = 0.f;
    { const bf16* ctp = CT + (size_t)u * 16384 + (size_t)(32 * eb + r32) * 128 + hi * 8;
#pragma unroll
      for (int ks = 0; ks < 8; ++ks) cf[ks] = *(const bf16x8*)(ctp + ks * 16);
      const size_t row_ = (size_t)b * SEQ + t0 + t;
#pragma unroll
      for (int gq = 0; gq < 4; ++gq) opre[gq] = *(const uint2*)(P + row_ * DINP + C_MO + h * 128 + 32 * eb + 8 * gq + 4 * hi);
      if (tid >= 128 && tid < 256) npv = nst[(size_t)u * 128 + tid - 128]; }
    if (tid >= 128 && tid < 256) gs[256 + tid - 128] = npv;
    mlstm_gates(raw, tid, gs);
    {
        const int s = tid >> 3;
#pragma unroll
        for (int pass = 0; pass < 2; ++pass) { const int ch = (tid & 7) + 8 * pass;
            *(LAS u32x4v*)(lds + ML_Q_OFF + s * MQ_PITCH + ch * 16) = raw.q[pass];
            *(LAS u32x4v*)(lds + ML_K_OFF + s * MQ_PITCH + ch * 16) = raw.k[pass];
            *(LAS u32x4v*)(lds + ML_V_OFF + s * MV_PITCH + ch * 16) = raw.v[pass]; }
    }
    if (u + Gd < 2048) ml_load<true>(raw, P, QK2, G, bif, u + Gd, tid);
    __syncthreads();
    bf16x8 qf[8];
#pragma unroll
    for (int ks = 0; ks < 8; ++ks) qf[ks] = *(LAS const bf16x8*)(lds + ML_Q_OFF + t * MQ_PITCH + ks * 32 + hi * 16);
    f32x16 ni;
#pragma unroll
    for (int r = 0; r < 16; ++r) ni[r] = zf_();
#pragma unroll
    for (int ks = 0; ks < 8; ++ks) ni = __builtin_amdgcn_mfma_f32_32x32x16_bf16(cf[ks], qf[ks], ni, 0, 0, 0);
    f32x16 p0, p1;
#pragma unroll
    for (int r = 0; r < 16; ++r) { p0[r] = zf_(); p1[r] = p0[r]; }
    { LAS const unsigned char* ka = lds + ML_K_OFF + r32 * MQ_PITCH + hi * 16;
#pragma unroll
      for (int ks = 0; ks < 8; ++ks) { const bf16x8 a0 = *(LAS const bf16x8*)(ka + ks * 32); p0 = __builtin_amdgcn_mfma_f32_32x32x16_bf16(a0, qf[ks], p0, 0, 0, 0); }
      if (tb == 1) {
#pragma unroll
          for (int ks = 0; ks < 8; ++ks) { const bf16x8 a1 = *(LAS const bf16x8*)(ka + 32 * MQ_PITCH + ks * 32); p1 = __builtin_amdgcn_mfma_f32_32x32x16_bf16(a1, qf[ks], p1, 0, 0, 0); } } }
    const float bt = gs[64 + t], Ft = __expf(bt);
    float dsum = 0.f;
#pragma unroll
    for (int r = 0; r < 16; ++r) { const int s0 = crow(r, hi);
        { const float w = (s0 <= t) ? __expf(bt - gs[64 + s0] + gs[128 + s0]) : 0.f; p0[r] *= w; dsum += p0[r]; }
        { const int s1 = s0 + 32; const float w = (s1 <= t) ? __expf(bt - gs[64 + s1] + gs[128 + s1]) : 0.f; p1[r] *= w; dsum += p1[r]; } }
    float qn = 0.f;
#pragma unroll
    for (int ks = 0; ks < 8; ++ks)
#pragma unroll
        for (int j = 0; j < 8; ++j) qn = fmaf(bf2f((bf16)qf[ks][j]), gs[256 + ks * 16 + hi * 8 + j], qn);
    dsum += shx<32>(dsum); qn += shx<32>(qn);
    const float den = dsum + Ft * qn, inv = rcpf_(fmaxf(fabsf(den), 1.f));
    f32x16 na;
#pragma unroll
    for (int r = 0; r < 16; ++r) na[r] = zf_();
    { const int g = lane >> 4, i = lane & 15;
      LAS const unsigned char* trb = lds + ML_V_OFF + (4 * hi + (i >> 2)) * MV_PITCH + (16 * (g & 1) + 4 * (i & 3)) * 2 + eb * 64;
#pragma unroll
      for (int ss = 0; ss < 4; ++ss) { if (ss >= 2 && tb == 0) break;
          unsigned w[4];
#pragma unroll
          for (int e = 0; e < 4; ++e) { const int r = 8 * (ss & 1) + 2 * e; w[e] = (ss < 2) ? cvtpk(p0[r], p0[r + 1]) : cvtpk(p1[r], p1[r + 1]); }
          const u32x4v wv = {w[0], w[1], w[2], w[3]}; const bf16x8 pf = __builtin_bit_cast(bf16x8, wv);
          const s16x4 lo = lds_tr(trb + ss * 16 * MV_PITCH), hi4 = lds_tr(trb + ss * 16 * MV_PITCH + 8 * MV_PITCH);
          const bf16x8 vt = {lo[0], lo[1], lo[2], lo[3], hi4[0], hi4[1], hi4[2], hi4[3]};
          na = __builtin_amdgcn_mfma_f32_32x32x16_bf16(vt, pf, na, 0, 0, 0); } }
    float ssq = 0.f;
#pragma unroll
    for (int r = 0; r < 16; ++r) { na[r] = (na[r] + Ft * ni[r]) * inv; ssq += na[r] * na[r]; }
    ssq += shx<32>(ssq);
    if (hi == 0) gs[384 + eb * 64 + t] = ssq;
    __syncthreads();
    const float rstd = rsqrtf((gs[384 + t] + gs[384 + 64 + t] + gs[384 + 128 + t] + gs[384 + 192 + t]) * (1.f / 128.f) + EPS);
    const size_t row = (size_t)b * SEQ + t0 + t;
#pragma unroll
    for (int gq = 0; gq < 4; ++gq) { const int cc = h * 128 + 32 * eb + 8 * gq + 4 * hi;
        const uint2 ow = opre[gq]; const float4 mn = *(const float4*)(mnorm + cc);
        const float o0 = sigmoidf_(__builtin_bit_cast(float, ow.x << 16)), o1 = sigmoidf_(__builtin_bit_cast(float, ow.x & 0xffff0000u)), o2 = sigmoidf_(__builtin_bit_cast(float, ow.y << 16)), o3 = sigmoidf_(__builtin_bit_cast(float, ow.y & 0xffff0000u));
        uint2 w; w.x = cvtpk(na[4 * gq] * rstd * mn.x * o0, na[4 * gq + 1] * rstd * mn.y * o1); w.y = cvtpk(na[4 * gq + 2] * rstd * mn.z * o2, na[4 * gq + 3] * rstd * mn.w * o3);
        *(uint2*)(MIX + row * DM + cc) = w; }
    __syncthreads();
    }
}


typedef float f32x4v __attribute__((ext_vector_type(4)));
__device__ __forceinline__ void compress_item(const bf16* __restrict__ P, const bf16* __restrict__ w1t  , const float* __restrict__ c1  , const float* __restrict__ w2  ,
                                              const float* __restrict__ kg0, bf16* __restrict__ KVcb, int item, int tid, LAS unsigned char* lds) {
    asm volatile("" : "+v"(tid));
    const int lane = tid & 63, wid = __builtin_amdgcn_readfirstlane(tid >> 6), hi = lane >> 5, r32 = lane & 31;
    const int kv = item >> 6, b = (item >> 4) & 3, i0 = (item & 15) * 32;
    const int cb = wid & 3, kh = wid >> 2;
    const int irow = min(i0 + r32, NCMP - 1);
    const bf16* xa = P + ((size_t)b * SEQ + 16 * irow + 16 * kh) * DINP + (kv ? C_NVC : C_NKC) + hi * 8;
    const bf16* wb = w1t + ((size_t)kv * 128 + 32 * cb + r32) * 2048 + kh * 1024 + hi * 8;
    f32x16 acc;
#pragma unroll
    for (int r = 0; r < 16; ++r) acc[r] = zf_();
    for (int p0 = 0; p0 < 16; p0 += 4) {
        bf16x8 af[16], bfr[16];
#pragma unroll
        for (int q = 0; q < 16; ++q) { const int p = p0 + (q >> 2), dq = q & 3;
            af[q] = *(const bf16x8*)(xa + (size_t)p * DINP + dq * 16); bfr[q] = *(const bf16x8*)(wb + p * 64 + dq * 16); }
#pragma unroll
        for (int q = 0; q < 16; ++q) acc = __builtin_amdgcn_mfma_f32_32x32x16_bf16(af[q], bfr[q], acc, 0, 0, 0);
    }
    LAS float* hid = (LAS float*)lds + kh * 32 * 132;
    { LAS f32x4v* w2s = (LAS f32x4v*)(lds + 2 * 32 * 132 * 4); const f32x4v* w2g = (const f32x4v*)(w2 + (size_t)kv * 128 * 64);
#pragma unroll
      for (int q = 0; q < 4; ++q) w2s[tid + 512 * q] = w2g[tid + 512 * q]; }
#pragma unroll
    for (int r = 0; r < 16; ++r) hid[crow(r, hi) * 132 + 32 * cb + r32] = acc[r];
    __syncthreads();
    {
        const int il = tid >> 4, d0 = (tid & 15) * 4;
        float o[4] = {0.f, 0.f, 0.f, 0.f};
        LAS const float* ha = (LAS const float*)lds + il * 132; LAS const float* hb = ha + 32 * 132;
        LAS const float* wp = (LAS const float*)(lds + 2 * 32 * 132 * 4) + d0;
        const float* cj = c1 + kv * 128;
#pragma unroll 8
        for (int j = 0; j < 128; ++j) { const float a = ha[j] + hb[j] + cj[j]; const float hv = a * rcpf_(1.f + __expf(-a)); const f32x4v wa = *(LAS const f32x4v*)(wp + j * 64);
            o[0] = fmaf(hv, wa[0], o[0]); o[1] = fmaf(hv, wa[1], o[1]); o[2] = fmaf(hv, wa[2], o[2]); o[3] = fmaf(hv, wa[3], o[3]); }
        if (kv == 0) { float ss = o[0] * o[0] + o[1] * o[1] + o[2] * o[2] + o[3] * o[3];
            ss += shx<1>(ss); ss += shx<2>(ss); ss += shx<4>(ss); ss += shx<8>(ss);
            const float rstd = rsqrtf(ss * (1.f / 64.f) + EPS);
#pragma unroll
            for (int e = 0; e < 4; ++e) o[e] *= rstd * kg0[d0 + e]; }
        const int i = i0 + il;
        if (i >= NCMP) { o[0] = o[1] = o[2] = o[3] = 0.f; }
        uint2 w; w.x = cvtpk(o[0], o[1]); w.y = cvtpk(o[2], o[3]);
        *(uint2*)(KVcb + (((size_t)kv * NB + b) * 512 + i) * 64 + d0) = w;
    }
    __syncthreads();
}
__device__ __forceinline__ void cmp_c1_item(const float* __restrict__ pe, const float* __restrict__ w1, float* __restrict__ c1, int item, int tid, LAS unsigned char* lds) {
    const int lk = item >> 4, j0 = (item & 15) * 8, jj = tid & 7, kk = tid >> 3;
    const float* pp = pe + (size_t)lk * 2048; const float* ww = w1 + (size_t)lk * 2048 * 128 + j0 + jj;
    float a = 0.f;
#pragma unroll 8
    for (int k = kk; k < 2048; k += 64) a = fmaf(pp[k], ww[(size_t)k * 128], a);
    LAS float* red = (LAS float*)lds;
    red[tid] = a;
    __syncthreads();
    if (tid < 8) { float s = 0.f; for (int q = 0; q < 64; ++q) s += red[q * 8 + tid]; c1[lk * 128 + j0 + tid] = s; }
    __syncthreads();
}

#define XB_TMO      128
#define XB_XCNT(j)  (256  + 64 * (j))
#define XB_XSUB(j)  (1280 + 64 * (j))
#define XB_XGEN(j)  (2304 + 64 * (j))
#define XB_TOP      3328
#define XB_TOPGEN   3392
#define XCD_BAR_WORDS 3456
#define XB_SPIN_CAP (1u << 22)

__device__ __forceinline__ unsigned xb_ld(unsigned* p)              { return __hip_atomic_load(p, __ATOMIC_RELAXED, __HIP_MEMORY_SCOPE_AGENT); }
__device__ __forceinline__ unsigned xb_add(unsigned* p, unsigned v) { return __hip_atomic_fetch_add(p, v, __ATOMIC_RELAXED, __HIP_MEMORY_SCOPE_AGENT); }
__device__ __forceinline__ unsigned xb_xcc_id() { return (unsigned)__builtin_amdgcn_s_getreg((3 << 11) | 20) & 0xFu; }
#define XB_SPIN(cond, bar) do { unsigned _sp = 0; while (cond) { __builtin_amdgcn_s_sleep(1); \
    if ((++_sp & 255u) == 0u) { if (xb_ld(&(bar)[XB_TMO])) break; if (_sp > XB_SPIN_CAP) { atomicAdd(&(bar)[XB_TMO], 1u); break; } } } } while (0)

struct XcdBarrier {
    unsigned* bar; unsigned x;
    volatile LAS unsigned* st;
};

__device__ __forceinline__ XcdBarrier xcd_barrier_post(unsigned* bar, volatile LAS unsigned* st) {
    XcdBarrier b; b.bar = bar; b.x = xb_xcc_id(); b.st = st;
    if (threadIdx.x == 0) (void)xb_add(&bar[XB_XCNT(b.x)], 1u);
    return b;
}
__device__ __forceinline__ void xcd_barrier_complete(unsigned* bar, unsigned x, unsigned& nloc, unsigned& nx) {
    const unsigned G = gridDim.x * gridDim.y * gridDim.z;
    unsigned sum, cnt, mine, sp = 0u;
    for (;;) {
        sum = 0u; cnt = 0u; mine = 0u;
#pragma unroll
        for (unsigned j = 0; j < 16; ++j) { const unsigned c = xb_ld(&bar[XB_XCNT(j)]); sum += c; cnt += (c > 0u) ? 1u : 0u; mine = (j == x) ? c : mine; }
        if (sum == G) break;
        __builtin_amdgcn_s_sleep(1);
        if ((++sp & 255u) == 0u) { if (xb_ld(&bar[XB_TMO])) break; if (sp > XB_SPIN_CAP) { atomicAdd(&bar[XB_TMO], 1u); break; } }
    }
    nloc = mine > 0u ? mine : 1u; nx = cnt > 0u ? cnt : 1u;
}

__device__ __forceinline__ void xcd_barrier(const XcdBarrier& b) {
    asm volatile("s_waitcnt vmcnt(0)" ::: "memory");
    __syncthreads();
    if (threadIdx.x == 0) {
        unsigned* bar = b.bar;
        __builtin_amdgcn_s_waitcnt(0);
        unsigned nloc = b.st[0], nx = b.st[1];
        if (nloc == 0u) { xcd_barrier_complete(bar, b.x, nloc, nx); b.st[0] = nloc; b.st[1] = nx; }
        const unsigned old = xb_add(&bar[XB_XSUB(b.x)], 1u);
        const unsigned gen = old / nloc;
        if (old + 1u == (gen + 1u) * nloc) {
            __builtin_amdgcn_fence(__ATOMIC_RELEASE, "agent");
            asm volatile("s_waitcnt vmcnt(0)" ::: "memory");
            const unsigned og = xb_add(&bar[XB_TOP], 1u);
            const unsigned tg = og / nx;
            if (og + 1u == (tg + 1u) * nx) xb_add(&bar[XB_TOPGEN], 1u);
            else XB_SPIN(xb_ld(&bar[XB_TOPGEN]) == tg, bar);
            __builtin_amdgcn_fence(__ATOMIC_ACQUIRE, "agent");
            xb_add(&bar[XB_XGEN(b.x)], 1u);
            asm volatile("s_waitcnt vmcnt(0)" ::: "memory");
        } else {
            XB_SPIN(xb_ld(&bar[XB_XGEN(b.x)]) == gen, bar);
            __builtin_amdgcn_fence(__ATOMIC_ACQUIRE, "agent");
            asm volatile("s_waitcnt vmcnt(0)" ::: "memory");
        }
    }
    __syncthreads();
}


constexpr size_t MiB = 1u << 20;
constexpr size_t W_LAYER = (size_t)(DINP + DM + DFF) * DM + (size_t)DM * DFF;
constexpr size_t WS_W = 0;
constexpr size_t WS_HM = 52 * MiB;
constexpr size_t WS_G = 116 * MiB;
constexpr size_t WS_SMALL = 120 * MiB;
constexpr size_t WS_TAB = WS_SMALL, WS_KMEAN = WS_SMALL + 512 * 1024, WS_KVC = WS_SMALL + 1 * MiB, WS_NST = WS_SMALL + 2 * MiB, WS_DEC = WS_SMALL + 3 * MiB, WS_KVCB = WS_SMALL + 3 * MiB + 512 * 1024;
constexpr size_t WS_SSP = 476 * MiB;
constexpr size_t WS_BAR = WS_SMALL + 3 * MiB + 64 * 1024;
constexpr size_t WS_W1T = 50 * MiB, WS_C1 = WS_SMALL + 3 * MiB + 16 * 1024;
constexpr size_t WS_P = 124 * MiB;
constexpr size_t WS_C = 348 * MiB;
constexpr size_t WS_U = WS_P;
constexpr size_t WS_END = 478 * MiB;
static_assert(W_LAYER * 2 * DEPTH <= 50 * MiB && WS_W1T + (size_t)DEPTH * 2 * 128 * 2048 * 2 <= 52 * MiB, "weights");
static_assert((size_t)T * DINP * 2 == 224 * MiB && (size_t)T * DFF * 2 == 256 * MiB, "sizes");

#ifndef DUP_PRO
#define DUP_PRO 1
#endif
#ifndef DUP_QK2
#define DUP_QK2 1
#endif
#ifndef DUP_GEMM
#define DUP_GEMM 1
#endif
#ifndef DUP_M1
#define DUP_M1 1
#endif
#ifndef DUP_MOBA
#define DUP_MOBA 1
#endif
#ifndef DUP_NSA
#define DUP_NSA 1
#endif
#ifndef DUP_M3
#define DUP_M3 1
#endif
#ifndef DUP_CMP
#define DUP_CMP 1
#endif
struct Params { const float* in[16]; float* out; unsigned char* ws; };
static_assert(sizeof(Params) == 18 * 8, "kernarg layout: in[k] at 8k, out at 128, ws at 136");
constexpr int LDS_BYTES = 147456;

__global__ void __launch_bounds__(512, 2) hybrid_fwd(Params prm) {
    extern __shared__ __attribute__((aligned(16))) unsigned char lds[];
    cg::grid_group grid = cg::this_grid();
    constexpr int NPH = 1 + DEPTH * 8;
    volatile LAS unsigned* xst = (volatile LAS unsigned*)((LAS unsigned char*)lds + 131072 + 1024);
    if (threadIdx.x < 2) xst[threadIdx.x] = 0u;
    __syncthreads();
    (void)xcd_barrier_post((unsigned*)(prm.ws + WS_BAR), xst);
    for (int ph = 0; ph < NPH; ++ph) {
        int tid = threadIdx.x; asm volatile("" : "+v"(tid));
        int G = gridDim.x, bid = blockIdx.x; asm volatile("" : "+s"(G), "+s"(bid));
#define PH_LOCALS const int half = tid >> 8, t256 = tid & 255, lane = tid & 63, wid = __builtin_amdgcn_readfirstlane(tid >> 6); unsigned char* smh = lds + half * 65536; \
        const int vb = bid * 2 + half, NVB = G * 2, gwv = bid * 8 + wid, NGW = G * 8; (void)lane; (void)smh; (void)vb; (void)NVB; (void)gwv; (void)NGW; (void)t256;
        const __attribute__((address_space(4))) unsigned char* ka = (const __attribute__((address_space(4))) unsigned char*)__builtin_amdgcn_kernarg_segment_ptr(); asm volatile("" : "+s"(ka));
#define KARG(T_, off) (*(T_ const __attribute__((address_space(4)))*)(ka + (off)))
#define IN(k) KARG(const float*, 8 * (k))
        unsigned char* ws = KARG(unsigned char*, 8 * 17); float* out = KARG(float*, 8 * 16);
        bf16* Wb = (bf16*)(ws + WS_W); bf16* HM = (bf16*)(ws + WS_HM); float* Gt = (float*)(ws + WS_G); float* tab = (float*)(ws + WS_TAB); float* kmean = (float*)(ws + WS_KMEAN);
        float* KVc = (float*)(ws + WS_KVC); float* nst = (float*)(ws + WS_NST); float* dec = (float*)(ws + WS_DEC); bf16* KVcb = (bf16*)(ws + WS_KVCB); bf16* W1t = (bf16*)(ws + WS_W1T); float* C1 = (float*)(ws + WS_C1); bf16* P = (bf16*)(ws + WS_P); bf16* CT = (bf16*)(ws + WS_C); bf16* QK2 = (bf16*)(ws + WS_C + 64 * MiB); bf16* XB = QK2  ; unsigned long long* SSA = (unsigned long long*)(ws + WS_SSP); unsigned long long* SSB = SSA + T;     bf16* U = (bf16*)(ws + WS_U);
        const int l = ph == 0 ? 0 : (ph - 1) / 8, j = ph == 0 ? -1 : (ph - 1) % 8;
        const float* x = IN(0);
        const float* xin = l == 0 ? x : out;
        const bf16* WinT = Wb + l * W_LAYER; const bf16* WoT = WinT + (size_t)DINP * DM; const bf16* W1T = WoT + (size_t)DM * DM; const bf16* W2T = W1T + (size_t)DFF * DM;
        if (ph == 0) {
            PH_LOCALS
            const float* w_in = IN(1); const float* w_out = IN(11); const float* w_ff1 = IN(14); const float* w_ff2 = IN(15);
            for (int rep = 0; rep < DUP_PRO; ++rep) {
            for (int ll = 0; ll < DEPTH; ++ll) {
                bf16* WinT_ = Wb + ll * W_LAYER; bf16* WoT_ = WinT_ + (size_t)DINP * DM; bf16* W1T_ = WoT_ + (size_t)DM * DM; bf16* W2T_ = W1T_ + (size_t)DFF * DM;
                for (int mt = 0; mt < 4; ++mt) {
                    const float* W; int K, N, NP, mode; bf16* WT;
                    const float* gk = nullptr;
                    if (mt == 0) { W = w_in + (size_t)ll * DM * DIN; K = DM; N = DIN; NP = DINP; WT = WinT_; mode = 1; gk = IN(12) + ll * DM; }
                    else if (mt == 1) { W = w_out + (size_t)ll * DM * DM; K = DM; N = DM; NP = DM; WT = WoT_; mode = 0; }
                    else if (mt == 2) { W = w_ff1 + (size_t)ll * DM * DFF; K = DM; N = DFF; NP = DFF; WT = W1T_; mode = 0; gk = IN(13) + ll * DM; }
                    else { W = w_ff2 + (size_t)ll * DFF * DM; K = DFF; N = DM; NP = DM; WT = W2T_; mode = 0; }
                    const int nit = (NP / 64) * (K / 64);
                    for (int it0 = 0; it0 < nit; it0 += NVB) { const int it = it0 + vb; ph_convert_w(W, K, N, NP, WT, mode, it, it < nit, t256, (float*)smh, gk); }
                }
            }
            for (int lk = 0; lk < DEPTH * 2; ++lk) {
                const int nit = 2 * 32;
                for (int it0 = 0; it0 < nit; it0 += NVB) { const int it = it0 + vb; ph_convert_w(IN(9) + (size_t)lk * 2048 * 128, 2048, 128, 128, W1t + (size_t)lk * 128 * 2048, 0, it, it < nit, t256, (float*)smh); }
            }
            for (int it = bid; it < 64; it += G) cmp_c1_item(IN(8), IN(9), C1, it, tid, (LAS unsigned char*)lds);
            for (int i = bid * 512 + tid; i < SEQ * 8; i += G * 512) { const int pos = i >> 3, f = i & 7;
                float c_, s_; rope_cs(pos, f, c_, s_);
                tab[pos * 16 + f] = c_; tab[pos * 16 + 8 + f] = s_; }
            for (int row = gwv; row < T; row += 2 * NGW) { ph_x_row(x, XB, SSA, row, lane); if (row + NGW < T) ph_x_row(x, XB, SSA, row + NGW, lane); }
            }
        } else if (j == 0 || j >= 5) {
            pg8::Gemm g; pg8::EpiAny E; int N; const bool last = (l + 1 == DEPTH);
            if (j == 0) { g = pg8::Gemm{XB, WinT, T, DINP, DM}; N = DINP; E = pg8::EpiAny{0, true, P, DINP, Gt, C_GATE, nullptr, nullptr, nullptr, SSA}; }
            else if (j == 5) { g = pg8::Gemm{HM, WoT, T, DM, DM}; N = DM; E = pg8::EpiAny{2, false, nullptr, DM, nullptr, 0, xin, out, XB, SSB}; }
            else if (j == 6) { g = pg8::Gemm{XB, W1T, T, DFF, DM}; N = DFF; E = pg8::EpiAny{1, true, U, DFF, nullptr, 0, nullptr, nullptr, nullptr, SSB}; }
            else { g = pg8::Gemm{U, W2T, T, DM, DFF}; N = DM; E = pg8::EpiAny{2, false, nullptr, DM, nullptr, 0, out, out, last ? nullptr : XB, SSA}; }
            pg8::StaticOrder S; S.init(T, N, G, bid);
            for (int rep = 0; rep < ((j == 0 || j == 6) ? DUP_GEMM : 1); ++rep) pg8::gemm_phase<pg8::EpiAny, pg8::StaticOrder, true, true>((PG8_LAS unsigned char*)lds, g, S, E, tid);
        } else if (j == 1) {
            PH_LOCALS
            for (int rep = 0; rep < DUP_CMP; ++rep) for (int it = bid; it < 128; it += G) compress_item(P, W1t + (size_t)l * 2 * 128 * 2048, C1 + l * 256, IN(10) + (size_t)l * 2 * 128 * 64, IN(7) + l * 192, KVcb, it, tid, (LAS unsigned char*)lds);
            for (int it0 = 0; it0 < 128 * 14; it0 += NVB) { const int it = it0 + vb; ph_prep(P, tab, IN(5) + l * 128, IN(6) + l * 64, IN(7) + l * 192, kmean, it, it < 128 * 14, t256, (float*)smh); }
            for (int rep = 0; rep < DUP_QK2; ++rep) qk2_rows(P, IN(3) + (size_t)l * 4 * 1024, QK2, bid, G, tid);
            { unsigned long long z64 = 0ull; asm volatile("" : "+v"(z64)); for (int i = bid * 512 + tid; i < 2 * T; i += G * 512) SSA[i] = z64; }
        } else if (j == 2) {
            for (int rep = 0; rep < DUP_M1; ++rep) mlstm_m1_phase(P, QK2, Gt, IN(2) + l * 8, CT, nst, dec, bid, G, tid, (LAS unsigned char*)lds);
            for (int rep = 0; rep < DUP_MOBA; ++rep) for (int pu = bid; pu < 256; pu += G) { const int bh = pu >> 4, s = pu & 15;
                moba_unit(P, kmean, IN(5) + l * 128 + 64, HM, bh >> 2, bh & 3, 31 - s, tid, (LAS unsigned char*)lds); moba_unit(P, kmean, IN(5) + l * 128 + 64, HM, bh >> 2, bh & 3, s, tid, (LAS unsigned char*)lds); }
        } else if (j == 3) {
            for (int it = bid; it < 16 * 9; it += G) mlstm_scan(CT, nst, dec, it, tid);
            for (int rep = 0; rep < DUP_NSA; ++rep) for (int pu = bid; pu < 256; pu += G) { const int b_ = pu >> 6, s = pu & 63;
                nsa_unit(P, Gt, tab, KVcb, IN(7) + l * 192, HM, b_, 127 - s, tid, (LAS unsigned char*)lds); nsa_unit(P, Gt, tab, KVcb, IN(7) + l * 192, HM, b_, s, tid, (LAS unsigned char*)lds); }
        } else {
            for (int rep = 0; rep < DUP_M3; ++rep) mlstm_m3_phase(P, QK2, Gt, IN(2) + l * 8, CT, nst, IN(4) + l * 512, HM, bid, G, tid, (LAS unsigned char*)lds);
        }
        if (ph + 1 < NPH) { if (ph == 0) grid.sync(); else { XcdBarrier xbar; xbar.bar = (unsigned*)(ws + WS_BAR); xbar.x = xb_xcc_id(); xbar.st = xst; xcd_barrier(xbar); } }
    }
#undef IN
#undef KARG
#undef PH_LOCALS
}

extern "C" void kernel_launch(void* const* d_in, const int* in_sizes, int n_in, void* d_out, int out_size, void* d_ws, size_t ws_size, hipStream_t stream) {
    static int grid = 0;
    if (grid == 0) {
        if (n_in != 16 || in_sizes[0] != T * DM || out_size != T * DM || ws_size < WS_END) { fprintf(stderr, "kernel_launch: unexpected shapes / workspace %zu < %zu\n", ws_size, (size_t)WS_END); grid = -1; return; }
        int dev = 0, cus = 0, per_cu = 0;
        if (hipGetDevice(&dev) != hipSuccess || hipDeviceGetAttribute(&cus, hipDeviceAttributeMultiprocessorCount, dev) != hipSuccess) { grid = -1; return; }
        if (hipFuncSetAttribute((const void*)hybrid_fwd, hipFuncAttributeMaxDynamicSharedMemorySize, LDS_BYTES) != hipSuccess) { fprintf(stderr, "kernel_launch: hipFuncSetAttribute failed\n"); grid = -1; return; }
        if (hipOccupancyMaxActiveBlocksPerMultiprocessor(&per_cu, (const void*)hybrid_fwd, 512, LDS_BYTES) != hipSuccess || per_cu < 1) { fprintf(stderr, "kernel_launch: occupancy query failed (%d)\n", per_cu); grid = -1; return; }
        grid = cus * per_cu;
        fprintf(stderr, "kernel_launch: grid %d (%d CUs x %d)\n", grid, cus, per_cu);
    }
    if (grid < 0) return;
    if (hipMemsetAsync((char*)d_ws + WS_BAR, 0, XCD_BAR_WORDS * 4, stream) != hipSuccess) { fprintf(stderr, "kernel_launch: memset failed\n"); return; }
    Params p{};
    for (int i = 0; i < 16; ++i) p.in[i] = (const float*)d_in[i];
    p.out = (float*)d_out; p.ws = (unsigned char*)d_ws;
    void* args[] = {&p};
    hipError_t e = hipLaunchCooperativeKernel((const void*)hybrid_fwd, dim3(grid), dim3(512), args, LDS_BYTES, stream);
    if (e != hipSuccess) fprintf(stderr, "kernel_launch: cooperative launch failed: %s (grid %d)\n", hipGetErrorString(e), grid);
}
```

Measured before the change: 3.390 ms.

## Split MoBA into gate, per-KV-block partial attention, and merge phases; add 256-chunk mLSTM

MoBA attention is restructured into three passes across phases. A gating pass records each query's selected blocks and builds per-block query lists. A KV-centric pass loads each selected key block once into LDS and computes unnormalized partial outputs for all queries that chose it, writing them into spare projection-buffer space. A merge pass computes the own-block causal attention and adds the stored partials. The change also swaps the mLSTM chunk phases for new 256-row variants and replaces a few zero initializers with zf_(). The aim is to balance MoBA work and reuse K/V tiles across queries, at the cost of extra global traffic for partials and more workspace.

```diff
diff --git a/kernel.hip b/kernel.hip
--- a/kernel.hip
+++ b/kernel.hip
@@ -890,40 +890,26 @@
 }
 __device__ __forceinline__ float gain_kmax(const float* g, int lane) { return wave_max(fabsf(g[lane])) * (8.0f * 1.02f); }
 
-constexpr int MOBA_KM_OFF = PIPE_BYTES, MOBA_TL_OFF = MOBA_KM_OFF + 32 * 64 * 4, MOBA_UW_OFF = MOBA_TL_OFF + 132 * 4;
-struct MobaPol {
-    int nt, nmask, stride, own, tq, hi; unsigned selbits; const bf16* Pk; const bf16* Pv; LAS const int* tl;
-    __device__ __forceinline__ const bf16* kptr(int i) const { return Pk + (size_t)tl[i] * 64 * DINP; }
-    __device__ __forceinline__ const bf16* vptr(int i) const { return Pv + (size_t)tl[i] * 64 * DINP; }
-    __device__ __forceinline__ bool rowsel(int i) const { const int blk = tl[i] >> 2; return blk == own || ((selbits >> blk) & 1u); }
-    __device__ __forceinline__ void mask_(int i, f32x16& p0, f32x16& p1) const {
-        const int tile = tl[i];
-        if ((tile >> 2) == own) { const int kbase = tile * 64;
-#pragma unroll
-            for (int r = 0; r < 16; ++r) { const int k0 = kbase + crow(r, hi); p0[r] = (k0 <= tq) ? p0[r] : NEGBIG; p1[r] = (k0 + 32 <= tq) ? p1[r] : NEGBIG; } }
-    }
-    __device__ __forceinline__ void mask(int i, f32x16& p0, f32x16& p1) const { mask_(i, p0, p1); }
-};
-__device__ __forceinline__ void moba_unit(const bf16* __restrict__ P, const float* __restrict__ kmean, const float* __restrict__ kgain, bf16* __restrict__ MIX, int b, int h, int qb, int tid, LAS unsigned char* lds) {
+
+constexpr int MK_KM_OFF = 0, MK_MSK_OFF = 8192, MK_CNT_OFF = MK_MSK_OFF + 1024, MK_END = MK_CNT_OFF + 512;
+__device__ __forceinline__ void moba_gate_item(const bf16* __restrict__ P, const float* __restrict__ kmean, unsigned* __restrict__ SELB, int* __restrict__ CNTQ, unsigned char* __restrict__ LISTG,
+                                               int b, int h, int qb, int tid, LAS unsigned char* lds) {
     asm volatile("" : "+v"(tid));
-    const int lane = tid & 63, wid = __builtin_amdgcn_readfirstlane(tid >> 6), r32 = lane & 31, hi = lane >> 5;
-    LAS float* km = (LAS float*)(lds + MOBA_KM_OFF); LAS int* tl = (LAS int*)(lds + MOBA_TL_OFF); LAS unsigned* uw = (LAS unsigned*)(lds + MOBA_UW_OFF);
-    const int own = qb, tq = qb * 256 + wid * 32 + r32;
-    const size_t rowq = (size_t)b * SEQ + tq;
-    const bf16* Pb = P + (size_t)b * SEQ * DINP;
-    bf16x8 qf[4];
-#pragma unroll
-    for (int ks = 0; ks < 4; ++ks) qf[ks] = *(const bf16x8*)(P + rowq * DINP + C_BQ + h * 64 + ks * 16 + hi * 8);
-    const float kmax = gain_kmax(kgain, lane);
-    for (int e = tid; e < own * 64; e += 512) km[e] = kmean[(((size_t)b * 4 + h) * 32) * 64 + e];
-    __syncthreads();
-    unsigned mask = 0u;
+    const int lane = tid & 63, wid = __builtin_amdgcn_readfirstlane(tid >> 6), r32 = lane & 31, hi = lane >> 5, bh = b * 4 + h;
+    LAS float* km = (LAS float*)(lds + MK_KM_OFF); LAS unsigned* msk = (LAS unsigned*)(lds + MK_MSK_OFF); LAS int* cnts = (LAS int*)(lds + MK_CNT_OFF);
+    const int own = qb;
+    const size_t rowq = (size_t)b * SEQ + qb * 256 + wid * 32 + r32;
+    bf16x8 qg[4];
+#pragma unroll
+    for (int ks = 0; ks < 4; ++ks) qg[ks] = *(const bf16x8*)(P + rowq * DINP + C_BQ + h * 64 + ks * 16 + hi * 8);
+    for (int e = tid; e < own * 64; e += 512) km[e] = kmean[((size_t)bh * 32) * 64 + e];
+    __syncthreads();
     {
-        float qv[32];
+        unsigned mask = 0u; float qv[32];
 #pragma unroll
         for (int ks = 0; ks < 4; ++ks)
 #pragma unroll
-            for (int j = 0; j < 8; ++j) qv[ks * 8 + j] = bf2f((bf16)qf[ks][j]);
+            for (int j = 0; j < 8; ++j) qv[ks * 8 + j] = bf2f((bf16)qg[ks][j]);
         float b0 = -3e38f, b1 = -3e38f, b2 = -3e38f; int i0 = -1, i1 = -1, i2 = -1;
         for (int n = 0; n < own; ++n) {
             LAS const float* kp = km + n * 64 + hi * 8; float a = 0.f;
@@ -937,27 +923,114 @@
             else if (a > b2) { b2 = a; i2 = n; }
         }
         if (i0 >= 0) mask |= 1u << i0; if (i1 >= 0) mask |= 1u << i1; if (i2 >= 0) mask |= 1u << i2;
-    }
-    { unsigned um = mask;
-      um |= shxu<1>(um); um |= shxu<2>(um); um |= shxu<4>(um); um |= shxu<8>(um); um |= shxu<16>(um); um |= shxu<32>(um);
-      if (lane == 0) uw[wid] = um; }
-    __syncthreads();
-    if (tid == 0) { unsigned um = 0u; for (int w = 0; w < 8; ++w) um |= uw[w];
-        int cnt = 0; for (int s = 0; s < 4; ++s) tl[cnt++] = own * 4 + s;
-        for (int n = 0; n < own; ++n) if ((um >> n) & 1u) for (int s = 0; s < 4; ++s) tl[cnt++] = n * 4 + s;
-        tl[131] = cnt; }
-    __syncthreads();
-#pragma unroll
-    for (int ks = 0; ks < 4; ++ks) qf[ks] = scale_frag(qf[ks], SCL2);
+        if (hi == 0) { msk[wid * 32 + r32] = mask; SELB[(size_t)bh * SEQ + qb * 256 + wid * 32 + r32] = mask; }
+    }
+    __syncthreads();
+    unsigned mym = 0u;
+    if (wid < 4) { mym = msk[wid * 64 + lane];
+        for (int n = 0; n < own; ++n) { const unsigned long long bal = __ballot((mym >> n) & 1u); if (lane == 0) cnts[n * 4 + wid] = __popcll(bal); } }
+    __syncthreads();
+    if (wid < 4) {
+        unsigned char* lg = LISTG + ((size_t)bh * 32 + qb) * 32 * 256;
+        for (int n = 0; n < own; ++n) { const unsigned long long bal = __ballot((mym >> n) & 1u);
+            int off = 0; for (int w = 0; w < wid; ++w) off += cnts[n * 4 + w];
+            if ((mym >> n) & 1u) lg[n * 256 + off + __popcll(bal & ((1ull << lane) - 1ull))] = (unsigned char)(wid * 64 + lane); }
+    } else if (wid == 4) {
+        if (lane < 32) CNTQ[((size_t)bh * 32 + qb) * 32 + lane] = (lane < own) ? (cnts[lane * 4] + cnts[lane * 4 + 1] + cnts[lane * 4 + 2] + cnts[lane * 4 + 3]) : 0;
+    }
+    __syncthreads();
+}
+__device__ __forceinline__ unsigned char* moba_part(bf16* P, size_t token, int h, int slot) { return (unsigned char*)(P + token * DINP) + h * 512 + slot * 136; }
+constexpr int MK_TAB_OFF = 4 * STG;
+__device__ __forceinline__ void moba_kv_chunk(bf16* __restrict__ P, const unsigned* __restrict__ SELB, const int* __restrict__ CNTQ, const unsigned char* __restrict__ LISTG, float kmax,
+                                              int bh, int n, int c, int tid, LAS unsigned char* lds) {
+    asm volatile("" : "+v"(tid));
+    const int lane = tid & 63, wid = __builtin_amdgcn_readfirstlane(tid >> 6), r32 = lane & 31, hi = lane >> 5, b = bh >> 2, h = bh & 3;
+    bf16* Pb = P + (size_t)b * SEQ * DINP;
+    LAS int* tab = (LAS int*)(lds + MK_TAB_OFF);
+    {
+        const bf16* ksrc = Pb + (size_t)(n * 256) * DINP + C_BK + h * 64; const bf16* vsrc = Pb + (size_t)(n * 256) * DINP + C_BV + h * 64;
+        u32x4v kr[4], vr[4];
+#pragma unroll
+        for (int s = 0; s < 4; ++s) { kr[s] = kv_load(ksrc + (size_t)s * 64 * DINP, DINP, tid); vr[s] = kv_load(vsrc + (size_t)s * 64 * DINP, DINP, tid); }
+        if (tid < 32) { const int cq = (tid > n) ? CNTQ[((size_t)bh * 32 + tid) * 32 + n] : 0; tab[tid] = (cq + 31) >> 5; tab[32 + tid] = cq; }
+#pragma unroll
+        for (int s = 0; s < 4; ++s) { *(LAS u32x4v*)(lds + s * STG + (tid >> 3) * KROW + (tid & 7) * 16) = kr[s]; *(LAS u32x4v*)(lds + s * STG + KBUF + (tid >> 3) * VROW + (tid & 7) * 16) = vr[s]; }
+    }
+    __syncthreads();
+    if (tid < 16) { const int ord = 16 * c + tid; int qb = -1, j = 0, acc = 0;
+        for (int q = n + 1; q < 32; ++q) { const int t = tab[q]; if (qb < 0 && ord < acc + t) { qb = q; j = ord - acc; } acc += t; }
+        tab[64 + tid] = qb < 0 ? -1 : ((qb << 8) | j); }
+    __syncthreads();
+    for (int r = 0; r < 2; ++r) {
+        const int ord = 16 * c + 8 * r + wid;
+        const int code = tab[64 + 8 * r + wid];
+        if (code < 0) continue;
+        const int qb = code >> 8, j = code & 255; (void)ord;
+        const int cnt = tab[32 + qb], idx = j * 32 + r32; const bool valid = idx < cnt;
+        const int row = LISTG[(((size_t)bh * 32 + qb) * 32 + n) * 256 + (valid ? idx : cnt - 1)];
+        const size_t token = (size_t)b * SEQ + qb * 256 + row;
+        bf16x8 qf[4];
+#pragma unroll
+        for (int ks = 0; ks < 4; ++ks) qf[ks] = scale_frag(*(const bf16x8*)(P + token * DINP + C_BQ + h * 64 + ks * 16 + hi * 8), SCL2);
+        const unsigned mrow = SELB[(size_t)bh * SEQ + qb * 256 + row];
+        const float negm = row_negm(qf, kmax);
+        f32x16 o0, o1; float l = 0.f;
+#pragma unroll
+        for (int q = 0; q < 16; ++q) { o0[q] = zf_(); o1[q] = o0[q]; }
+#pragma unroll
+        for (int s = 0; s < 4; ++s) { f32x16 p0, p1; bf16x8 pf[4];
+            qk_tile(p0, p1, lds + s * STG, qf, r32, hi, negm);
+            exp_pack(p0, p1, l, pf);
+            pv_frag(o0, o1, lds + s * STG + KBUF, pf, lane); }
+        l += shx<32>(l);
+        if (valid) { unsigned char* pp = moba_part(P, token, h, __popc(mrow & ((1u << n) - 1u)));
+#pragma unroll
+            for (int g = 0; g < 4; ++g) { uint2 w0, w1;
+                w0.x = cvtpk(o0[4 * g], o0[4 * g + 1]); w0.y = cvtpk(o0[4 * g + 2], o0[4 * g + 3]); w1.x = cvtpk(o1[4 * g], o1[4 * g + 1]); w1.y = cvtpk(o1[4 * g + 2], o1[4 * g + 3]);
+                *(uint2*)(pp + (8 * g + 4 * hi) * 2) = w0; *(uint2*)(pp + (32 + 8 * g + 4 * hi) * 2) = w1; }
+            if (hi == 0) *(float*)(pp + 128) = l; }
+    }
+    __syncthreads();
+}
+struct MobaOwnPol {
+    int nt, nmask, stride, own, tq, hi; const bf16* Pk; const bf16* Pv;
+    __device__ __forceinline__ const bf16* kptr(int i) const { return Pk + (size_t)(own * 4 + i) * 64 * DINP; }
+    __device__ __forceinline__ const bf16* vptr(int i) const { return Pv + (size_t)(own * 4 + i) * 64 * DINP; }
+    __device__ __forceinline__ bool rowsel(int) const { return true; }
+    __device__ __forceinline__ void mask(int i, f32x16& p0, f32x16& p1) const { const int kbase = (own * 4 + i) * 64;
+#pragma unroll
+        for (int r = 0; r < 16; ++r) { const int k0 = kbase + crow(r, hi); p0[r] = (k0 <= tq) ? p0[r] : nbg; p1[r] = (k0 + 32 <= tq) ? p1[r] : nbg; } }
+};
+__device__ __forceinline__ void moba_merge_unit(bf16* __restrict__ P, const unsigned* __restrict__ SELB, float kmax, bf16* __restrict__ MIX, int b, int h, int qb, int tid, LAS unsigned char* lds) {
+    asm volatile("" : "+v"(tid));
+    const int lane = tid & 63, wid = __builtin_amdgcn_readfirstlane(tid >> 6), r32 = lane & 31, hi = lane >> 5, bh = b * 4 + h;
+    const int tq = qb * 256 + wid * 32 + r32;
+    const size_t rowq = (size_t)b * SEQ + tq;
+    const bf16* Pb = P + (size_t)b * SEQ * DINP;
+    bf16x8 qf[4];
+#pragma unroll
+    for (int ks = 0; ks < 4; ++ks) qf[ks] = scale_frag(*(const bf16x8*)(P + rowq * DINP + C_BQ + h * 64 + ks * 16 + hi * 8), SCL2);
     f32x16 o0, o1;
 #pragma unroll
     for (int r = 0; r < 16; ++r) { o0[r] = zf_(); o1[r] = o0[r]; }
     float l = 0.f;
-    MobaPol pol; pol.nt = tl[131]; pol.nmask = 4; pol.stride = DINP; pol.own = own; pol.tq = tq; pol.hi = hi; pol.selbits = mask; pol.Pk = Pb + C_BK + h * 64; pol.Pv = Pb + C_BV + h * 64; pol.tl = tl;
-    attn_pipe(pol, lds, qf, row_negm(qf, kmax), o0, o1, l, tid);
+    { MobaOwnPol pol; pol.nt = 4; pol.nmask = 4; pol.stride = DINP; pol.own = qb; pol.tq = tq; pol.hi = hi; pol.Pk = Pb + C_BK + h * 64; pol.Pv = Pb + C_BV + h * 64;
+      attn_pipe(pol, lds, qf, row_negm(qf, kmax), o0, o1, l, tid); }
     l += shx<32>(l);
+    int t2 = tid; asm volatile("" : "+v"(t2));
+    const int l2 = t2 & 63, r2 = l2 & 31, h2 = l2 >> 5, w2 = t2 >> 6;
+    const size_t token = (size_t)b * SEQ + qb * 256 + w2 * 32 + r2;
+    const int ns = __popc(SELB[(size_t)bh * SEQ + qb * 256 + w2 * 32 + r2]);
+    for (int s = 0; s < 3; ++s) { if (!__any(s < ns)) break;
+        if (s < ns) { const unsigned char* pp = moba_part(P, token, h, s);
+#pragma unroll
+            for (int g = 0; g < 4; ++g) { const uint2 w0 = *(const uint2*)(pp + (8 * g + 4 * h2) * 2), w1 = *(const uint2*)(pp + (32 + 8 * g + 4 * h2) * 2);
+                o0[4 * g] += __builtin_bit_cast(float, w0.x << 16); o0[4 * g + 1] += __builtin_bit_cast(float, w0.x & 0xffff0000u); o0[4 * g + 2] += __builtin_bit_cast(float, w0.y << 16); o0[4 * g + 3] += __builtin_bit_cast(float, w0.y & 0xffff0000u);
+                o1[4 * g] += __builtin_bit_cast(float, w1.x << 16); o1[4 * g + 1] += __builtin_bit_cast(float, w1.x & 0xffff0000u); o1[4 * g + 2] += __builtin_bit_cast(float, w1.y << 16); o1[4 * g + 3] += __builtin_bit_cast(float, w1.y & 0xffff0000u); }
+            l += *(const float*)(pp + 128); } }
     const float inv = rcpf_(l);
-    bf16* op = MIX + rowq * DM + 512 + h * 64 + 4 * hi;
+    bf16* op = MIX + token * DM + 512 + h * 64 + 4 * h2;
 #pragma unroll
     for (int g = 0; g < 4; ++g) {
         uint2 w0, w1;
@@ -965,6 +1038,35 @@
         w1.x = cvtpk(o1[4 * g] * inv, o1[4 * g + 1] * inv); w1.y = cvtpk(o1[4 * g + 2] * inv, o1[4 * g + 3] * inv);
         *(uint2*)(op + 8 * g) = w0; *(uint2*)(op + 32 + 8 * g) = w1;
     }
+}
+constexpr int MK_ENUM_OFF = 4 * STG + 512;
+__device__ __forceinline__ void moba_kv_phase(bf16* __restrict__ P, const unsigned* __restrict__ SELB, const int* __restrict__ CNTQ, const unsigned char* __restrict__ LISTG, const float* __restrict__ kgain,
+                                              int bid, int G, int tid, LAS unsigned char* lds) {
+    asm volatile("" : "+v"(tid));
+    LAS int* nch = (LAS int*)(lds + MK_ENUM_OFF);
+    const float kmax = gain_kmax(kgain, tid & 63);
+    { const int bh = tid >> 5, n = tid & 31; int T = 0;
+      for (int q = n + 1; q < 32; ++q) T += (CNTQ[((size_t)bh * 32 + q) * 32 + n] + 31) >> 5;
+      nch[tid] = (T + 15) >> 4; }
+    __syncthreads();
+    if (tid < 64) {
+        int v[8], s = 0;
+#pragma unroll
+        for (int k = 0; k < 8; ++k) { s += nch[tid * 8 + k]; v[k] = s; }
+        int incl = s;
+#pragma unroll
+        for (int o = 1; o < 64; o <<= 1) { const int t = __shfl_up(incl, o); if (tid >= o) incl += t; }
+        const int base = incl - s;
+#pragma unroll
+        for (int k = 0; k < 8; ++k) nch[tid * 8 + k] = v[k] + base; }
+    __syncthreads();
+    const int total = nch[511];
+    for (int cid = bid; cid < total; cid += G) {
+        int lo = 0, hi_ = 511; while (lo < hi_) { const int mid = (lo + hi_) >> 1; if (nch[mid] > cid) hi_ = mid; else lo = mid + 1; }
+        const int pair = lo, c = cid - (pair ? nch[pair - 1] : 0);
+        moba_kv_chunk(P, SELB, CNTQ, LISTG, kmax, pair >> 5, pair & 31, c, tid, lds);
+    }
+    __syncthreads();
 }
 
 constexpr int NSA_S4_OFF = PIPE_BYTES, NSA_L4_OFF = NSA_S4_OFF + 8 * 8 * 128 * 4, NSA_SM_OFF = NSA_L4_OFF + 8 * 8 * 128 * 4;
@@ -1288,7 +1390,7 @@
     const int bh = item / 9, part = item % 9;
     if (part < 8) {
         bf16* base = CT + (size_t)bh * 128 * 16384 + (part * 512 + tid) * 4;
-        float C[4] = {0.f, 0.f, 0.f, 0.f};
+        float C[4]; C[0] = zf_(); C[1] = C[0]; C[2] = C[0]; C[3] = C[0];
         for (int c0 = 0; c0 < 128; c0 += 16) {
             uint2 w[16];
 #pragma unroll
@@ -1441,7 +1543,7 @@
 #pragma unroll
             for (int e = 0; e < 4; ++e) o[e] *= rstd * kg0[d0 + e]; }
         const int i = i0 + il;
-        if (i >= NCMP) { o[0] = o[1] = o[2] = o[3] = 0.f; }
+        if (i >= NCMP) { o[0] = zf_(); o[1] = o[0]; o[2] = o[0]; o[3] = o[0]; }
         uint2 w; w.x = cvtpk(o[0], o[1]); w.y = cvtpk(o[2], o[3]);
         *(uint2*)(KVcb + (((size_t)kv * NB + b) * 512 + i) * 64 + d0) = w;
     }
@@ -1529,6 +1631,201 @@
 }
 
 
+constexpr int M2_G_OFF = 0, M2_STG_OFF = 4096, M2_KIMG = 64 * MQ_PITCH, M2_VIMG = 64 * MV_PITCH, M2_STG = M2_KIMG + M2_VIMG;
+static_assert(M2_STG_OFF + 2 * M2_STG <= 131072, "mlstm256 LDS");
+__device__ __forceinline__ void ml256_gates(const float* __restrict__ G, const float* __restrict__ bif, int row0, int h, int tid, LAS float* gs) {
+    if (tid < 256) { gs[tid] = log_sigmoidf_(G[(size_t)(row0 + tid) * 32 + 4 + h] + bif[4 + h]); gs[512 + tid] = G[(size_t)(row0 + tid) * 32 + h] + bif[h]; }
+    __syncthreads();
+    if (tid < 256) { float a = 0.f;
+#pragma unroll 8
+        for (int s = 0; s <= tid; ++s) a += gs[s];
+        gs[256 + tid] = a; }
+    __syncthreads();
+}
+struct Ml2Raw { u32x4v k[2], v[2]; };
+__device__ __forceinline__ void ml2_load(Ml2Raw& r, const bf16* __restrict__ P, const bf16* __restrict__ QK2, int row0, int h, int tid) {
+    const int s = tid >> 3;
+#pragma unroll
+    for (int pass = 0; pass < 2; ++pass) { const int ch = (tid & 7) + 8 * pass;
+        r.k[pass] = *(const u32x4v*)(QK2 + (size_t)(row0 + s) * 1024 + 512 + h * 128 + ch * 8);
+        r.v[pass] = *(const u32x4v*)(P + (size_t)(row0 + s) * DINP + C_MV + h * 128 + ch * 8); }
+}
+__device__ __forceinline__ void ml256_m1_phase(const bf16* __restrict__ P, const bf16* __restrict__ QK2, const float* __restrict__ G, const float* __restrict__ bif,
+                                               bf16* __restrict__ CT, float* __restrict__ nst, float* __restrict__ dec, int bid, int Gd, int tid, LAS unsigned char* lds) {
+    asm volatile("" : "+v"(tid));
+    const int lane = tid & 63, wid = __builtin_amdgcn_readfirstlane(tid >> 6), hi = lane >> 5;
+    LAS float* gs = (LAS float*)(lds + M2_G_OFF);
+    for (int u = bid; u < 512; u += Gd) {
+        const int sc = u & 31, h = (u >> 5) & 3, b = u >> 7, row0 = b * SEQ + sc * 256;
+        Ml2Raw raw; ml2_load(raw, P, QK2, row0, h, tid);
+        ml256_gates(G, bif, row0, h, tid, gs);
+        if (tid == 0) dec[u] = __expf(gs[256 + 255]);
+        const int g = lane >> 4, i = lane & 15;
+        const int mb = wid >> 1, nb0 = 2 * (wid & 1);
+        f32x16 acc0, acc1;
+#pragma unroll
+        for (int r = 0; r < 16; ++r) { acc0[r] = zf_(); acc1[r] = acc0[r]; }
+        float an = 0.f;
+        for (int st = 0; st < 4; ++st) {
+            LAS unsigned char* stg = lds + M2_STG_OFF + (st & 1) * (2 * M2_VIMG);
+            { const int s = tid >> 3; const float ws = __expf(gs[256 + 255] - gs[256 + st * 64 + s] + gs[512 + st * 64 + s]);
+#pragma unroll
+              for (int pass = 0; pass < 2; ++pass) { const int ch = (tid & 7) + 8 * pass; u32x4v w;
+#pragma unroll
+                  for (int e = 0; e < 4; ++e) w[e] = cvtpk(__builtin_bit_cast(float, raw.k[pass][e] << 16) * ws, __builtin_bit_cast(float, raw.k[pass][e] & 0xffff0000u) * ws);
+                  *(LAS u32x4v*)(stg + s * MV_PITCH + ch * 16) = w;
+                  *(LAS u32x4v*)(stg + M2_VIMG + s * MV_PITCH + ch * 16) = raw.v[pass]; } }
+            if (st + 1 < 4) ml2_load(raw, P, QK2, row0 + (st + 1) * 64, h, tid);
+            __syncthreads();
+            LAS const unsigned char* trb = stg + (4 * hi + (i >> 2)) * MV_PITCH + (16 * (g & 1) + 4 * (i & 3)) * 2;
+#pragma unroll
+            for (int ks = 0; ks < 4; ++ks) {
+                const s16x4 alo = lds_tr(trb + ks * 16 * MV_PITCH + mb * 64), ahi = lds_tr(trb + ks * 16 * MV_PITCH + 8 * MV_PITCH + mb * 64);
+                const bf16x8 af = {alo[0], alo[1], alo[2], alo[3], ahi[0], ahi[1], ahi[2], ahi[3]};
+                const s16x4 b0lo = lds_tr(trb + M2_VIMG + ks * 16 * MV_PITCH + nb0 * 64), b0hi = lds_tr(trb + M2_VIMG + ks * 16 * MV_PITCH + 8 * MV_PITCH + nb0 * 64);
+                const s16x4 b1lo = lds_tr(trb + M2_VIMG + ks * 16 * MV_PITCH + (nb0 + 1) * 64), b1hi = lds_tr(trb + M2_VIMG + ks * 16 * MV_PITCH + 8 * MV_PITCH + (nb0 + 1) * 64);
+                const bf16x8 bf0 = {b0lo[0], b0lo[1], b0lo[2], b0lo[3], b0hi[0], b0hi[1], b0hi[2], b0hi[3]}, bf1 = {b1lo[0], b1lo[1], b1lo[2], b1lo[3], b1hi[0], b1hi[1], b1hi[2], b1hi[3]};
+                acc0 = __builtin_amdgcn_mfma_f32_32x32x16_bf16(af, bf0, acc0, 0, 0, 0);
+                acc1 = __builtin_amdgcn_mfma_f32_32x32x16_bf16(af, bf1, acc1, 0, 0, 0);
+            }
+            if (tid < 128) { for (int s = 0; s < 64; ++s) an += bf2f(*(LAS const bf16*)(stg + s * MV_PITCH + tid * 2)); }
+        }
+        bf16* ct = CT + (size_t)u * 16384;
+#pragma unroll
+        for (int gq = 0; gq < 4; ++gq) { const int d0 = 32 * mb + 8 * gq + 4 * hi;
+            uint2 w0, w1; w0.x = cvtpk(acc0[4 * gq], acc0[4 * gq + 1]); w0.y = cvtpk(acc0[4 * gq + 2], acc0[4 * gq + 3]); w1.x = cvtpk(acc1[4 * gq], acc1[4 * gq + 1]); w1.y = cvtpk(acc1[4 * gq + 2], acc1[4 * gq + 3]);
+            *(uint2*)(ct + (size_t)(32 * nb0 + (lane & 31)) * 128 + d0) = w0; *(uint2*)(ct + (size_t)(32 * (nb0 + 1) + (lane & 31)) * 128 + d0) = w1; }
+        if (tid < 128) nst[(size_t)u * 128 + tid] = an;
+        __syncthreads();
+    }
+}
+__device__ __forceinline__ void ml256_scan(bf16* __restrict__ CT, float* __restrict__ nst, const float* __restrict__ dec, int item, int tid) {
+    asm volatile("" : "+v"(tid));
+    const int bh = item / 9, part = item % 9;
+    if (part < 8) {
+        bf16* base = CT + (size_t)bh * 32 * 16384 + (part * 512 + tid) * 4;
+        float C[4]; C[0] = zf_(); C[1] = C[0]; C[2] = C[0]; C[3] = C[0];
+        for (int c0 = 0; c0 < 32; c0 += 16) {
+            uint2 w[16];
+#pragma unroll
+            for (int k = 0; k < 16; ++k) w[k] = *(const uint2*)(base + (size_t)(c0 + k) * 16384);
+#pragma unroll
+            for (int k = 0; k < 16; ++k) { const float a = dec[bh * 32 + c0 + k];
+                uint2 o; o.x = cvtpk(C[0], C[1]); o.y = cvtpk(C[2], C[3]); *(uint2*)(base + (size_t)(c0 + k) * 16384) = o;
+                C[0] = fmaf(a, C[0], __builtin_bit_cast(float, w[k].x << 16)); C[1] = fmaf(a, C[1], __builtin_bit_cast(float, w[k].x & 0xffff0000u));
+                C[2] = fmaf(a, C[2], __builtin_bit_cast(float, w[k].y << 16)); C[3] = fmaf(a, C[3], __builtin_bit_cast(float, w[k].y & 0xffff0000u)); }
+        }
+    } else if (tid < 128) {
+        float* base = nst + (size_t)bh * 32 * 128 + tid; float C = 0.f;
+        for (int c = 0; c < 32; ++c) { const float dC = base[(size_t)c * 128]; base[(size_t)c * 128] = C; C = dec[bh * 32 + c] * C + dC; }
+    }
+}
+__device__ __forceinline__ void ml256_m3_phase(const bf16* __restrict__ P, const bf16* __restrict__ QK2, const float* __restrict__ G, const float* __restrict__ bif,
+                                               const bf16* __restrict__ CT, const float* __restrict__ nst, const float* __restrict__ mnorm, bf16* __restrict__ MIX, int bid, int Gd, int tid, LAS unsigned char* lds) {
+    asm volatile("" : "+v"(tid));
+    const int lane = tid & 63, wid = __builtin_amdgcn_readfirstlane(tid >> 6), hi = lane >> 5, r32 = lane & 31;
+    LAS float* gs = (LAS float*)(lds + M2_G_OFF);
+    for (int u = bid; u < 512; u += Gd) {
+        const int sc = u & 31, h = (u >> 5) & 3, b = u >> 7, row0 = b * SEQ + sc * 256;
+        const int t = 32 * wid + r32; const size_t rowt = (size_t)row0 + t;
+        auto stage_load = [&](int kt, u32x4v (&kk)[2], u32x4v (&vv)[2]) { const int s = tid >> 3;
+#pragma unroll
+            for (int pass = 0; pass < 2; ++pass) { const int ch = (tid & 7) + 8 * pass;
+                kk[pass] = *(const u32x4v*)(QK2 + (size_t)(row0 + kt * 64 + s) * 1024 + 512 + h * 128 + ch * 8);
+                vv[pass] = *(const u32x4v*)(P + (size_t)(row0 + kt * 64 + s) * DINP + C_MV + h * 128 + ch * 8); } };
+        auto stage_store = [&](int kt, const u32x4v (&kk)[2], const u32x4v (&vv)[2]) { LAS unsigned char* stg = lds + M2_STG_OFF + (kt & 1) * M2_STG; const int s = tid >> 3;
+#pragma unroll
+            for (int pass = 0; pass < 2; ++pass) { const int ch = (tid & 7) + 8 * pass;
+                *(LAS u32x4v*)(stg + s * MQ_PITCH + ch * 16) = kk[pass]; *(LAS u32x4v*)(stg + M2_KIMG + s * MV_PITCH + ch * 16) = vv[pass]; } };
+        u32x4v kk[2], vv[2]; stage_load(0, kk, vv);
+        bf16x8 qf[8];
+#pragma unroll
+        for (int ks = 0; ks < 8; ++ks) qf[ks] = *(const bf16x8*)(QK2 + rowt * 1024 + h * 128 + ks * 16 + hi * 8);
+        if (tid >= 256 && tid < 384) gs[768 + tid - 256] = nst[(size_t)u * 128 + tid - 256];
+        ml256_gates(G, bif, row0, h, tid, gs);
+        stage_store(0, kk, vv);
+        __syncthreads();
+        f32x16 N0, N1, N2, N3;
+#pragma unroll
+        for (int r = 0; r < 16; ++r) { N0[r] = zf_(); N1[r] = N0[r]; N2[r] = N0[r]; N3[r] = N0[r]; }
+        const float bt = gs[256 + t], Ft = __expf(bt);
+        float dsum = 0.f;
+        const int ktmax = wid >> 1;
+        for (int kt = 0; kt < 4; ++kt) {
+            if (kt + 1 < 4) stage_load(kt + 1, kk, vv);
+            if (kt <= ktmax) {
+                LAS const unsigned char* stg = lds + M2_STG_OFF + (kt & 1) * M2_STG;
+                f32x16 p0, p1;
+#pragma unroll
+                for (int r = 0; r < 16; ++r) { p0[r] = zf_(); p1[r] = p0[r]; }
+                LAS const unsigned char* ka = stg + r32 * MQ_PITCH + hi * 16;
+#pragma unroll
+                for (int ks = 0; ks < 8; ++ks) { const bf16x8 a0 = *(LAS const bf16x8*)(ka + ks * 32), a1 = *(LAS const bf16x8*)(ka + 32 * MQ_PITCH + ks * 32);
+                    p0 = __builtin_amdgcn_mfma_f32_32x32x16_bf16(a0, qf[ks], p0, 0, 0, 0); p1 = __builtin_amdgcn_mfma_f32_32x32x16_bf16(a1, qf[ks], p1, 0, 0, 0); }
+#pragma unroll
+                for (int r = 0; r < 16; ++r) { const int s0 = kt * 64 + crow(r, hi), s1 = s0 + 32;
+                    { const float w = (s0 <= t) ? __expf(bt - gs[256 + s0] + gs[512 + s0]) : 0.f; p0[r] *= w; dsum += p0[r]; }
+                    { const float w = (s1 <= t) ? __expf(bt - gs[256 + s1] + gs[512 + s1]) : 0.f; p1[r] *= w; dsum += p1[r]; } }
+                bf16x8 pf[4];
+#pragma unroll
+                for (int s = 0; s < 4; ++s) { u32x4v w;
+#pragma unroll
+                    for (int e = 0; e < 4; ++e) { const int r = 8 * (s & 1) + 2 * e; w[e] = (s < 2) ? cvtpk(p0[r], p0[r + 1]) : cvtpk(p1[r], p1[r + 1]); }
+                    pf[s] = __builtin_bit_cast(bf16x8, w); }
+                const int g = lane >> 4, i = lane & 15;
+                LAS const unsigned char* trb = stg + M2_KIMG + (4 * hi + (i >> 2)) * MV_PITCH + (16 * (g & 1) + 4 * (i & 3)) * 2;
+#pragma unroll
+                for (int s = 0; s < 4; ++s) {
+#pragma unroll
+                    for (int eb = 0; eb < 4; ++eb) {
+                        const s16x4 lo = lds_tr(trb + s * 16 * MV_PITCH + eb * 64), hi4 = lds_tr(trb + s * 16 * MV_PITCH + 8 * MV_PITCH + eb * 64);
+                        const bf16x8 vt = {lo[0], lo[1], lo[2], lo[3], hi4[0], hi4[1], hi4[2], hi4[3]};
+                        if (eb == 0) N0 = __builtin_amdgcn_mfma_f32_32x32x16_bf16(vt, pf[s], N0, 0, 0, 0);
+                        else if (eb == 1) N1 = __builtin_amdgcn_mfma_f32_32x32x16_bf16(vt, pf[s], N1, 0, 0, 0);
+                        else if (eb == 2) N2 = __builtin_amdgcn_mfma_f32_32x32x16_bf16(vt, pf[s], N2, 0, 0, 0);
+                        else N3 = __builtin_amdgcn_mfma_f32_32x32x16_bf16(vt, pf[s], N3, 0, 0, 0);
+                    } }
+            }
+            if (kt + 1 < 4) stage_store(kt + 1, kk, vv);
+            __syncthreads();
+        }
+        float qn = 0.f;
+#pragma unroll
+        for (int ks = 0; ks < 8; ++ks)
+#pragma unroll
+            for (int j = 0; j < 8; ++j) qn = fmaf(bf2f((bf16)qf[ks][j]), gs[768 + ks * 16 + hi * 8 + j], qn);
+        dsum += shx<32>(dsum); qn += shx<32>(qn);
+        const float den = dsum + Ft * qn, inv = rcpf_(fmaxf(fabsf(den), 1.f));
+        float ssq = 0.f;
+#pragma unroll
+        for (int eb = 0; eb < 4; ++eb) {
+            const bf16* ctp = CT + (size_t)u * 16384 + (size_t)(32 * eb + r32) * 128 + hi * 8;
+            bf16x8 cf[8];
+#pragma unroll
+            for (int ks = 0; ks < 8; ++ks) cf[ks] = *(const bf16x8*)(ctp + ks * 16);
+            f32x16 ni;
+#pragma unroll
+            for (int r = 0; r < 16; ++r) ni[r] = zf_();
+#pragma unroll
+            for (int ks = 0; ks < 8; ++ks) ni = __builtin_amdgcn_mfma_f32_32x32x16_bf16(cf[ks], qf[ks], ni, 0, 0, 0);
+            f32x16& Nx = eb == 0 ? N0 : eb == 1 ? N1 : eb == 2 ? N2 : N3;
+#pragma unroll
+            for (int r = 0; r < 16; ++r) { Nx[r] = (Nx[r] + Ft * ni[r]) * inv; ssq += Nx[r] * Nx[r]; }
+        }
+        ssq += shx<32>(ssq);
+        const float rstd = rsqrtf(ssq * (1.f / 128.f) + EPS);
+#pragma unroll
+        for (int eb = 0; eb < 4; ++eb) { const f32x16& Nx = eb == 0 ? N0 : eb == 1 ? N1 : eb == 2 ? N2 : N3;
+#pragma unroll
+            for (int gq = 0; gq < 4; ++gq) { const int cc = h * 128 + 32 * eb + 8 * gq + 4 * hi;
+                const uint2 ow = *(const uint2*)(P + rowt * DINP + C_MO + cc); const float4 mn = *(const float4*)(mnorm + cc);
+                const float o0 = sigmoidf_(__builtin_bit_cast(float, ow.x << 16)), o1 = sigmoidf_(__builtin_bit_cast(float, ow.x & 0xffff0000u)), o2 = sigmoidf_(__builtin_bit_cast(float, ow.y << 16)), o3 = sigmoidf_(__builtin_bit_cast(float, ow.y & 0xffff0000u));
+                uint2 w; w.x = cvtpk(Nx[4 * gq] * rstd * mn.x * o0, Nx[4 * gq + 1] * rstd * mn.y * o1); w.y = cvtpk(Nx[4 * gq + 2] * rstd * mn.z * o2, Nx[4 * gq + 3] * rstd * mn.w * o3);
+                *(uint2*)(MIX + rowt * DM + cc) = w; } }
+        __syncthreads();
+    }
+}
+
 constexpr size_t MiB = 1u << 20;
 constexpr size_t W_LAYER = (size_t)(DINP + DM + DFF) * DM + (size_t)DM * DFF;
 constexpr size_t WS_W = 0;
@@ -1542,7 +1839,8 @@
 constexpr size_t WS_P = 124 * MiB;
 constexpr size_t WS_C = 348 * MiB;
 constexpr size_t WS_U = WS_P;
-constexpr size_t WS_END = 478 * MiB;
+constexpr size_t WS_SELB = 478 * MiB, WS_CNTQ = WS_SELB + 512 * 1024, WS_LISTG = WS_CNTQ + 64 * 1024;
+constexpr size_t WS_END = 484 * MiB;
 static_assert(W_LAYER * 2 * DEPTH <= 50 * MiB && WS_W1T + (size_t)DEPTH * 2 * 128 * 2048 * 2 <= 52 * MiB, "weights");
 static_assert((size_t)T * DINP * 2 == 224 * MiB && (size_t)T * DFF * 2 == 256 * MiB, "sizes");
 
@@ -1592,7 +1890,7 @@
 #define IN(k) KARG(const float*, 8 * (k))
         unsigned char* ws = KARG(unsigned char*, 8 * 17); float* out = KARG(float*, 8 * 16);
         bf16* Wb = (bf16*)(ws + WS_W); bf16* HM = (bf16*)(ws + WS_HM); float* Gt = (float*)(ws + WS_G); float* tab = (float*)(ws + WS_TAB); float* kmean = (float*)(ws + WS_KMEAN);
-        float* KVc = (float*)(ws + WS_KVC); float* nst = (float*)(ws + WS_NST); float* dec = (float*)(ws + WS_DEC); bf16* KVcb = (bf16*)(ws + WS_KVCB); bf16* W1t = (bf16*)(ws + WS_W1T); float* C1 = (float*)(ws + WS_C1); bf16* P = (bf16*)(ws + WS_P); bf16* CT = (bf16*)(ws + WS_C); bf16* QK2 = (bf16*)(ws + WS_C + 64 * MiB); bf16* XB = QK2  ; unsigned long long* SSA = (unsigned long long*)(ws + WS_SSP); unsigned long long* SSB = SSA + T;     bf16* U = (bf16*)(ws + WS_U);
+        float* KVc = (float*)(ws + WS_KVC); float* nst = (float*)(ws + WS_NST); float* dec = (float*)(ws + WS_DEC); bf16* KVcb = (bf16*)(ws + WS_KVCB); bf16* W1t = (bf16*)(ws + WS_W1T); float* C1 = (float*)(ws + WS_C1); bf16* P = (bf16*)(ws + WS_P); bf16* CT = (bf16*)(ws + WS_C); unsigned* SELB = (unsigned*)(ws + WS_SELB); int* CNTQ = (int*)(ws + WS_CNTQ); unsigned char* LISTG = ws + WS_LISTG; bf16* QK2 = (bf16*)(ws + WS_C + 64 * MiB); bf16* XB = QK2  ; unsigned long long* SSA = (unsigned long long*)(ws + WS_SSP); unsigned long long* SSB = SSA + T;     bf16* U = (bf16*)(ws + WS_U);
         const int l = ph == 0 ? 0 : (ph - 1) / 8, j = ph == 0 ? -1 : (ph - 1) % 8;
         const float* x = IN(0);
         const float* xin = l == 0 ? x : out;
@@ -1639,15 +1937,18 @@
             for (int rep = 0; rep < DUP_QK2; ++rep) qk2_rows(P, IN(3) + (size_t)l * 4 * 1024, QK2, bid, G, tid);
             { unsigned long long z64 = 0ull; asm volatile("" : "+v"(z64)); for (int i = bid * 512 + tid; i < 2 * T; i += G * 512) SSA[i] = z64; }
         } else if (j == 2) {
-            for (int rep = 0; rep < DUP_M1; ++rep) mlstm_m1_phase(P, QK2, Gt, IN(2) + l * 8, CT, nst, dec, bid, G, tid, (LAS unsigned char*)lds);
-            for (int rep = 0; rep < DUP_MOBA; ++rep) for (int pu = bid; pu < 256; pu += G) { const int bh = pu >> 4, s = pu & 15;
-                moba_unit(P, kmean, IN(5) + l * 128 + 64, HM, bh >> 2, bh & 3, 31 - s, tid, (LAS unsigned char*)lds); moba_unit(P, kmean, IN(5) + l * 128 + 64, HM, bh >> 2, bh & 3, s, tid, (LAS unsigned char*)lds); }
+            for (int rep = 0; rep < DUP_M1; ++rep) ml256_m1_phase(P, QK2, Gt, IN(2) + l * 8, CT, nst, dec, bid, G, tid, (LAS unsigned char*)lds);
+            for (int u = bid; u < 512; u += G) moba_gate_item(P, kmean, SELB, CNTQ, LISTG, u >> 7, (u >> 5) & 3, u & 31, tid, (LAS unsigned char*)lds);
         } else if (j == 3) {
-            for (int it = bid; it < 16 * 9; it += G) mlstm_scan(CT, nst, dec, it, tid);
+            for (int it = bid; it < 16 * 9; it += G) ml256_scan(CT, nst, dec, it, tid);
+            for (int rep = 0; rep < DUP_MOBA; ++rep) moba_kv_phase(P, SELB, CNTQ, LISTG, IN(5) + l * 128 + 64, bid, G, tid, (LAS unsigned char*)lds);
             for (int rep = 0; rep < DUP_NSA; ++rep) for (int pu = bid; pu < 256; pu += G) { const int b_ = pu >> 6, s = pu & 63;
                 nsa_unit(P, Gt, tab, KVcb, IN(7) + l * 192, HM, b_, 127 - s, tid, (LAS unsigned char*)lds); nsa_unit(P, Gt, tab, KVcb, IN(7) + l * 192, HM, b_, s, tid, (LAS unsigned char*)lds); }
         } else {
-            for (int rep = 0; rep < DUP_M3; ++rep) mlstm_m3_phase(P, QK2, Gt, IN(2) + l * 8, CT, nst, IN(4) + l * 512, HM, bid, G, tid, (LAS unsigned char*)lds);
+            { const float kmx = gain_kmax(IN(5) + l * 128 + 64, tid & 63);
+              for (int pu = bid; pu < 256; pu += G) { const int bh = pu >> 4, s = pu & 15;
+                  moba_merge_unit(P, SELB, kmx, HM, bh >> 2, bh & 3, 31 - s, tid, (LAS unsigned char*)lds); moba_merge_unit(P, SELB, kmx, HM, bh >> 2, bh & 3, s, tid, (LAS unsigned char*)lds); } }
+            for (int rep = 0; rep < DUP_M3; ++rep) ml256_m3_phase(P, QK2, Gt, IN(2) + l * 8, CT, nst, IN(4) + l * 512, HM, bid, G, tid, (LAS unsigned char*)lds);
         }
         if (ph + 1 < NPH) { if (ph == 0) grid.sync(); else { XcdBarrier xbar; xbar.bar = (unsigned*)(ws + WS_BAR); xbar.x = xb_xcc_id(); xbar.st = xst; xcd_barrier(xbar); } }
     }
```

Result: faster. 3.175 ms (-6.3%).
